# Optimization experiments

Measured on AMD Instinct MI355X. Metric: run time of the kernel, lower is better.

The kernel has to match this reference:

```python
"""One inference step of a 2-layer hybrid decoder trunk with Hymba-style parallel head groups.

Per layer (post-norm, DeepNorm residual scaling, adaLN conditioning):
  shift1, scale1, gate1, shift2, scale2, gate2 = split(silu(c) @ W_ada + b_ada)
  u = x * (1 + scale1) + shift1
  one combined input projection u @ W_in whose columns are split between
    - an mLSTM head group (4 heads x 128): q, k, v, output gate, exp input gate, sigmoid forget gate,
      chunkwise-parallel matrix memory with running-max stabiliser, headwise LayerNorm, output gate
    - a native-sparse-attention head group (8 query heads x 64, 2 KV heads per branch): compressed-block,
      selected-block top-k (gathered) and sliding-window (banded) branches, each with its own K/V columns,
      mixed by per-head sigmoid gates; T5 relative-position bias (one table for all layers) on every logit
  concat(mLSTM heads, NSA heads) @ W_out ;  x = LN(alpha * x + gate1 * mix)
  u2 = x * (1 + scale2) + shift2 ;  x = LN(alpha * x + gate2 * (relu(u2 @ W_up)^2 @ W_down))

Inputs: x_prompt (BATCH, SEQ, D_MODEL), x_sample (DEC_BATCH, DEC_SEQ, D_MODEL),
  cache_cmp_kv, cache_slc_kv: (DEPTH, N_PHYS, PAGE_SIZE, 2, KV_HEADS, NSA_HD) paged raw k/v rows (index 0 = k, 1 = v),
  cache_win_kv: (DEPTH, DEC_BATCH, min(WINDOW, PAST_LEN), 2, KV_HEADS, NSA_HD),
  state_mlstm_C: (DEPTH, DEC_BATCH, ML_HEADS, ML_HD, ML_HD), state_mlstm_n: (DEPTH, DEC_BATCH, ML_HEADS, ML_HD),
  state_mlstm_m: (DEPTH, DEC_BATCH, ML_HEADS), page_table: (DEC_BATCH, PAST_LEN // PAGE_SIZE) int32,
  c_prompt: (BATCH, D_MODEL), c_sample: (DEC_BATCH, D_MODEL), then the weights.
Returns (y_prompt (BATCH, SEQ, D_MODEL), y_sample (DEC_BATCH, DEC_SEQ, D_MODEL),
  cmp_rows_prompt (DEPTH, BATCH, SEQ, 2, KV_HEADS, NSA_HD), cmp_rows_sample (DEPTH, DEC_BATCH, DEC_SEQ, 2, KV_HEADS, NSA_HD),
  slc_rows_prompt, slc_rows_sample (same shapes as the cmp rows),
  win_prompt (DEPTH, BATCH, min(WINDOW, SEQ), 2, KV_HEADS, NSA_HD), win_sample (DEPTH, DEC_BATCH, min(WINDOW, PAST_LEN), 2, KV_HEADS, NSA_HD),
  C_prompt (DEPTH, BATCH, ML_HEADS, ML_HD, ML_HD), C_sample (DEPTH, DEC_BATCH, ML_HEADS, ML_HD, ML_HD),
  n_prompt (DEPTH, BATCH, ML_HEADS, ML_HD), n_sample (DEPTH, DEC_BATCH, ML_HEADS, ML_HD),
  m_prompt (DEPTH, BATCH, ML_HEADS), m_sample (DEPTH, DEC_BATCH, ML_HEADS)).
"""
import math
import jax, jax.numpy as jnp
from jax import lax
import numpy as np

D_MODEL = 1024
BATCH = 2
SEQ = 8192
DEPTH = 2
DEC_BATCH = 128
DEC_SEQ = 4
PAST_LEN = 2048
PAGE_SIZE = 128

MIX_W = D_MODEL
ML_W = MIX_W // 2
ML_HEADS = 4
ML_HD = ML_W // ML_HEADS
ML_CHUNK = 64
NSA_W = MIX_W - ML_W
NSA_HEADS = 8
NSA_HD = NSA_W // NSA_HEADS
KV_HEADS = 2
Q_PER_KV = NSA_HEADS // KV_HEADS
KV_W = KV_HEADS * NSA_HD
CMP_BLOCK = 32
CMP_STRIDE = 16
CMP_HIDDEN = 256
SEL_BLOCK = 64
N_SELECT = 16
WINDOW = 512
Q_BLOCK = 128
NUM_BUCKETS = 32
REL_MAX_DIST = 128
D_FF = 4 * D_MODEL
ALPHA = (2 * DEPTH) ** 0.25
BETA = (8 * DEPTH) ** -0.25
LN_EPS = 1e-5
NEG = -1e30
FORCE = 1e9
IN_SIZES = (ML_W, ML_W, ML_W, ML_W, ML_HEADS, ML_HEADS, NSA_W, KV_W, KV_W, KV_W, KV_W, KV_W, KV_W, 3 * NSA_HEADS)
N_IN = sum(IN_SIZES)


def layer_norm(x, g, b):
    xf = x.astype(jnp.float32)
    mu = xf.mean(-1, keepdims=True)
    var = jnp.square(xf - mu).mean(-1, keepdims=True)
    return ((xf - mu) * lax.rsqrt(var + LN_EPS) * g + b).astype(x.dtype)


def head_norm(h, g):
    mu = h.mean(-1, keepdims=True)
    var = jnp.square(h - mu).mean(-1, keepdims=True)
    return (h - mu) * lax.rsqrt(var + LN_EPS) * g.reshape(ML_HEADS, ML_HD).astype(jnp.float32)


def rel_bucket(dist):
    n = jnp.maximum(dist, 0)
    max_exact = NUM_BUCKETS // 2
    nf = jnp.maximum(n, 1).astype(jnp.float32)
    large = max_exact + (jnp.log(nf / max_exact) / math.log(REL_MAX_DIST / max_exact)
                         * (NUM_BUCKETS - max_exact)).astype(jnp.int32)
    large = jnp.minimum(large, NUM_BUCKETS - 1)
    return jnp.where(n < max_exact, n, large)


def masked_softmax(s, mask):
    return jax.nn.softmax(jnp.where(mask, s, NEG), axis=-1) * mask


def mlstm_chunk(carry, inputs):
    C, n, m0 = carry
    q, k, v, ig, lf = inputs
    T = q.shape[1]
    F = jnp.cumsum(lf, axis=1)
    m = F + jnp.maximum(m0[:, None], lax.cummax(ig - F, axis=1))
    causal = (jnp.arange(T)[:, None] >= jnp.arange(T)[None, :])[None, :, :, None]
    log_d = F[:, :, None] - F[:, None, :] + ig[:, None, :] - m[:, :, None]
    dmat = jnp.exp(jnp.where(causal, log_d, NEG))
    w = jnp.einsum('bthd,bshd->btsh', q, k) * dmat
    decay = jnp.exp(F + m0[:, None] - m)
    num = jnp.einsum('btsh,bshd->bthd', w, v) + jnp.einsum('bthk,bhkv->bthv', q, C) * decay[..., None]
    den = w.sum(axis=2) + jnp.einsum('bthk,bhk->bth', q, n) * decay
    h = num / jnp.maximum(jnp.abs(den), jnp.exp(-m))[..., None]
    m_end = m[:, -1]
    f_end = F[:, -1]
    w_end = jnp.exp(f_end[:, None] - F + ig - m_end[:, None])
    carry_decay = jnp.exp(f_end + m0 - m_end)
    C_new = carry_decay[..., None, None] * C + jnp.einsum('bth,bthk,bthv->bhkv', w_end, k, v)
    n_new = carry_decay[..., None] * n + jnp.einsum('bth,bthk->bhk', w_end, k)
    return (C_new, n_new, m_end), h


def mlstm_prompt(q, k, v, ig, lf):
    B, S = q.shape[0], q.shape[1]
    nc = S // ML_CHUNK
    chunks = tuple(a.reshape(B, nc, ML_CHUNK, *a.shape[2:]).swapaxes(0, 1) for a in (q, k, v, ig, lf))
    carry0 = (jnp.zeros((B, ML_HEADS, ML_HD, ML_HD), jnp.float32),
              jnp.zeros((B, ML_HEADS, ML_HD), jnp.float32),
              jnp.zeros((B, ML_HEADS), jnp.float32))
    carry, h = lax.scan(mlstm_chunk, carry0, chunks)
    return h.swapaxes(0, 1).reshape(B, S, ML_HEADS, ML_HD), carry


def mlstm_sample(q, k, v, ig, lf, C, n, m):
    carry = (C.astype(jnp.float32), n.astype(jnp.float32), m.astype(jnp.float32))
    carry, h = mlstm_chunk(carry, (q, k, v, ig, lf))
    return h, carry


def compress_kv(kv, pe, w1, w2):
    L = kv.shape[1]
    n_cmp = (L - CMP_BLOCK) // CMP_STRIDE + 1
    idx = (jnp.arange(n_cmp) * CMP_STRIDE)[:, None] + jnp.arange(CMP_BLOCK)[None, :]
    blocks = kv[:, idx] + pe.transpose(1, 0, 2)[:, :, None, :]
    w1r = w1.reshape(2, CMP_BLOCK, NSA_HD, CMP_HIDDEN)
    hid = jax.nn.gelu(jnp.einsum('bncsgd,scdh->bnsgh', blocks, w1r))
    return jnp.einsum('bnsgh,shd->bnsgd', hid, w2)


def nsa_attend(q, qpos, kc, vc, ks, vs, kw, vw, wpos, gates, rel_bias):
    B, T = q.shape[0], q.shape[1]
    scale = NSA_HD ** -0.5
    tbl = rel_bias.reshape(NUM_BUCKETS, KV_HEADS, Q_PER_KV)
    n_cmp = kc.shape[1]
    c_start = jnp.arange(n_cmp) * CMP_STRIDE
    dist_c = qpos[:, None] - (c_start + CMP_BLOCK - 1)[None, :]
    bias_c = tbl[rel_bucket(dist_c)].transpose(0, 2, 3, 1)[None]
    s_c = jnp.einsum('btgrd,bngd->btgrn', q, kc).astype(jnp.float32) * scale + bias_c
    p_c = masked_softmax(s_c, (dist_c >= 0)[None, :, None, None, :])
    o_c = jnp.einsum('btgrn,bngd->btgrd', p_c.astype(vc.dtype), vc)
    n_sel = ks.shape[1] // SEL_BLOCK
    s_start = jnp.arange(n_sel) * SEL_BLOCK
    cover = ((c_start[:, None] < s_start[None, :] + SEL_BLOCK)
             & (c_start[:, None] + CMP_BLOCK > s_start[None, :])).astype(jnp.float32)
    imp = jnp.einsum('btgrn,nj->btgj', p_c, cover)
    cur = qpos // SEL_BLOCK
    jb = jnp.arange(n_sel)
    forced = (jb[None] == 0) | (jb[None] == cur[:, None]) | (jb[None] == cur[:, None] - 1)
    future = s_start[None, :] > qpos[:, None]
    score = jnp.where(forced[None, :, None, :], FORCE, jnp.where(future[None, :, None, :], -FORCE, imp))
    n_top = min(N_SELECT, n_sel)
    _, top = lax.top_k(score, n_top)
    pos = (top[..., None] * SEL_BLOCK + jnp.arange(SEL_BLOCK)).reshape(B, T, KV_HEADS, n_top * SEL_BLOCK)
    bi = jnp.arange(B)[:, None, None, None]
    gi = jnp.arange(KV_HEADS)[None, None, :, None]
    k_sel = ks[bi, pos, gi]
    v_sel = vs[bi, pos, gi]
    dist_s = qpos[None, :, None, None] - pos
    bias_s = tbl.transpose(1, 0, 2)[gi, rel_bucket(dist_s)]
    s_s = jnp.einsum('btgrd,btgkd->btgrk', q, k_sel).astype(jnp.float32) * scale + jnp.swapaxes(bias_s, -1, -2)
    p_s = masked_softmax(s_s, (dist_s >= 0)[:, :, :, None, :])
    o_s = jnp.einsum('btgrk,btgkd->btgrd', p_s.astype(v_sel.dtype), v_sel)
    dist_w = qpos[:, None] - wpos[None, :]
    valid_w = ((dist_w >= 0) & (dist_w < WINDOW) & (wpos[None, :] >= 0))[None, :, None, None, :]
    bias_w = tbl[rel_bucket(dist_w)].transpose(0, 2, 3, 1)[None]
    s_w = jnp.einsum('btgrd,bwgd->btgrw', q, kw).astype(jnp.float32) * scale + bias_w
    p_w = masked_softmax(s_w, valid_w)
    o_w = jnp.einsum('btgrw,bwgd->btgrd', p_w.astype(vw.dtype), vw)
    return gates[..., 0:1] * o_c + gates[..., 1:2] * o_s + gates[..., 2:3] * o_w


def nsa_prompt(q, kv_c, kv_s, kv_w, gates, pe, w1, w2, rel_bias):
    B, S = q.shape[0], q.shape[1]
    ckv = compress_kv(kv_c, pe, w1, w2)
    kwp = jnp.pad(kv_w, ((0, 0), (WINDOW, 0), (0, 0), (0, 0), (0, 0)))

    def query_block(blk):
        t0 = blk * Q_BLOCK
        qpos = t0 + jnp.arange(Q_BLOCK)
        kw = lax.dynamic_slice_in_dim(kwp, t0, WINDOW + Q_BLOCK, axis=1)
        wpos = t0 - WINDOW + jnp.arange(WINDOW + Q_BLOCK)
        return nsa_attend(lax.dynamic_slice_in_dim(q, t0, Q_BLOCK, axis=1), qpos,
                          ckv[:, :, 0], ckv[:, :, 1], kv_s[:, :, 0], kv_s[:, :, 1],
                          kw[:, :, 0], kw[:, :, 1], wpos,
                          lax.dynamic_slice_in_dim(gates, t0, Q_BLOCK, axis=1), rel_bias)

    o = lax.map(query_block, jnp.arange(S // Q_BLOCK))
    o = jnp.moveaxis(o, 0, 1).reshape(B, S, KV_HEADS, Q_PER_KV, NSA_HD)
    win = min(WINDOW, S)
    return o, (kv_c, kv_s, kv_w[:, S - win:])


def gather_pages(pool, page_table):
    rows = pool[page_table]
    return rows.reshape(page_table.shape[0], page_table.shape[1] * PAGE_SIZE, *pool.shape[2:])


def nsa_sample(q, kv_c, kv_s, kv_w, gates, pool_c, pool_s, win_buf, page_table, pe, w1, w2, rel_bias):
    T = q.shape[1]
    past = page_table.shape[1] * PAGE_SIZE
    full_c = jnp.concatenate([gather_pages(pool_c, page_table), kv_c], axis=1)
    ckv = compress_kv(full_c, pe, w1, w2)
    full_s = jnp.concatenate([gather_pages(pool_s, page_table), kv_s], axis=1)
    pad = -full_s.shape[1] % SEL_BLOCK
    full_s = jnp.pad(full_s, ((0, 0), (0, pad), (0, 0), (0, 0), (0, 0)))
    kw_all = jnp.concatenate([win_buf, kv_w], axis=1)
    wb = win_buf.shape[1]
    wpos = past - wb + jnp.arange(wb + T)
    qpos = past + jnp.arange(T)
    o = nsa_attend(q, qpos, ckv[:, :, 0], ckv[:, :, 1], full_s[:, :, 0], full_s[:, :, 1],
                   kw_all[:, :, 0], kw_all[:, :, 1], wpos, gates, rel_bias)
    return o, (kv_c, kv_s, kw_all[:, -wb:])


def trunk_layer(x, c, w_ada, b_ada, w_in, b_gate, ml_norm_g, w_out, ln_g, ln_b, w_up, w_down, mlstm_fn, nsa_fn):
    B, T = x.shape[0], x.shape[1]
    f32 = jnp.float32
    sh1, sc1, g1, sh2, sc2, g2 = jnp.split((jax.nn.silu(c) @ w_ada + b_ada)[:, None, :], 6, axis=-1)
    u = x * (1 + sc1) + sh1
    split_idx = np.cumsum(IN_SIZES)[:-1].tolist()
    mq, mk, mv, mo, mi, mf, nq, ck, cv, sk, sv, wk, wv, ng = jnp.split(u @ w_in, split_idx, axis=-1)
    heads = (B, T, ML_HEADS, ML_HD)
    q = mq.reshape(heads).astype(f32)
    k = mk.reshape(heads).astype(f32) * ML_HD ** -0.5
    v = mv.reshape(heads).astype(f32)
    ig = (mi + b_gate[:ML_HEADS]).astype(f32)
    lf = jax.nn.log_sigmoid((mf + b_gate[ML_HEADS:]).astype(f32))
    h_ml, ml_state = mlstm_fn(q, k, v, ig, lf)

    def kv_pair(a, b):
        return jnp.stack([a.reshape(B, T, KV_HEADS, NSA_HD), b.reshape(B, T, KV_HEADS, NSA_HD)], axis=2)

    nsa_q = nq.reshape(B, T, KV_HEADS, Q_PER_KV, NSA_HD)
    gates = jax.nn.sigmoid(ng).reshape(B, T, KV_HEADS, Q_PER_KV, 3)
    o_nsa, nsa_state = nsa_fn(nsa_q, kv_pair(ck, cv), kv_pair(sk, sv), kv_pair(wk, wv), gates)
    h_ml = (head_norm(h_ml, ml_norm_g) * jax.nn.sigmoid(mo.reshape(heads).astype(f32))).reshape(B, T, ML_W)
    mixed = jnp.concatenate([h_ml.astype(x.dtype), o_nsa.reshape(B, T, NSA_W).astype(x.dtype)], axis=-1) @ w_out
    x = layer_norm(ALPHA * x + g1 * mixed, ln_g[0], ln_b[0])
    u2 = x * (1 + sc2) + sh2
    ff = jnp.square(jax.nn.relu(u2 @ w_up)) @ w_down
    x = layer_norm(ALPHA * x + g2 * ff, ln_g[1], ln_b[1])
    return x, ml_state, nsa_state


def setup_inputs(seed: int = 0) -> dict:
    key = jax.random.key(seed)
    k = jax.random.split(key, 28)
    nrm = jax.random.normal
    f32 = jnp.float32
    D = D_MODEL
    n_pages = PAST_LEN // PAGE_SIZE
    n_used = DEC_BATCH * n_pages
    n_phys = (5 * n_used + 3) // 4
    win_len = min(WINDOW, PAST_LEN)
    page_table = jax.random.permutation(k[8], n_phys)[:n_used].reshape(DEC_BATCH, n_pages).astype(jnp.int32)
    gate_off = jnp.concatenate([jnp.zeros((2 * D,), f32), jnp.ones((D,), f32),
                                jnp.zeros((2 * D,), f32), jnp.ones((D,), f32)])
    forget_bias = jnp.linspace(3.0, 6.0, ML_HEADS, dtype=f32)
    return {
        'x_prompt': nrm(k[0], (BATCH, SEQ, D), f32),
        'x_sample': nrm(k[1], (DEC_BATCH, DEC_SEQ, D), f32),
        'cache_cmp_kv': nrm(k[2], (DEPTH, n_phys, PAGE_SIZE, 2, KV_HEADS, NSA_HD), f32),
        'cache_slc_kv': nrm(k[3], (DEPTH, n_phys, PAGE_SIZE, 2, KV_HEADS, NSA_HD), f32),
        'cache_win_kv': nrm(k[4], (DEPTH, DEC_BATCH, win_len, 2, KV_HEADS, NSA_HD), f32),
        'state_mlstm_C': 0.3 * nrm(k[5], (DEPTH, DEC_BATCH, ML_HEADS, ML_HD, ML_HD), f32),
        'state_mlstm_n': 0.3 * nrm(k[6], (DEPTH, DEC_BATCH, ML_HEADS, ML_HD), f32),
        'state_mlstm_m': jax.random.uniform(k[7], (DEPTH, DEC_BATCH, ML_HEADS), f32, 0.0, 3.0),
        'page_table': page_table,
        'c_prompt': nrm(k[9], (BATCH, D), f32),
        'c_sample': nrm(k[10], (DEC_BATCH, D), f32),
        'w_ada': 0.2 * D ** -0.5 * nrm(k[11], (DEPTH, D, 6 * D), f32),
        'b_ada': gate_off + 0.02 * nrm(k[12], (DEPTH, 6 * D), f32),
        'w_in': D ** -0.5 * nrm(k[13], (DEPTH, D, N_IN), f32),
        'b_gate': jnp.concatenate([0.1 * nrm(k[14], (DEPTH, ML_HEADS), f32),
                                   forget_bias + 0.1 * nrm(k[15], (DEPTH, ML_HEADS), f32)], axis=1),
        'ml_norm_g': 1.0 + 0.02 * nrm(k[16], (DEPTH, ML_W), f32),
        'cmp_pe': 0.1 * nrm(k[17], (DEPTH, 2, CMP_BLOCK, NSA_HD), f32),
        'cmp_w1': (CMP_BLOCK * NSA_HD) ** -0.5 * nrm(k[18], (DEPTH, 2, CMP_BLOCK * NSA_HD, CMP_HIDDEN), f32),
        'cmp_w2': CMP_HIDDEN ** -0.5 * nrm(k[19], (DEPTH, 2, CMP_HIDDEN, NSA_HD), f32),
        'rel_bias': 0.2 * nrm(k[20], (NUM_BUCKETS, NSA_HEADS), f32),
        'w_out': BETA * MIX_W ** -0.5 * nrm(k[21], (DEPTH, MIX_W, D), f32),
        'ln_g': 1.0 + 0.02 * nrm(k[22], (DEPTH, 2, D), f32),
        'ln_b': 0.02 * nrm(k[23], (DEPTH, 2, D), f32),
        'w_up': D ** -0.5 * nrm(k[24], (DEPTH, D, D_FF), f32),
        'w_down': BETA * D_FF ** -0.5 * nrm(k[25], (DEPTH, D_FF, D), f32),
    }


def reference(x_prompt, x_sample, cache_cmp_kv, cache_slc_kv, cache_win_kv, state_mlstm_C, state_mlstm_n,
              state_mlstm_m, page_table, c_prompt, c_sample, w_ada, b_ada, w_in, b_gate, ml_norm_g, cmp_pe,
              cmp_w1, cmp_w2, rel_bias, w_out, ln_g, ln_b, w_up, w_down):
    xp, xs = x_prompt, x_sample
    cmp_p, cmp_s, slc_p, slc_s, win_p, win_s = [], [], [], [], [], []
    C_p, C_s, n_p, n_s, m_p, m_s = [], [], [], [], [], []
    for l in range(DEPTH):
        lw = (w_ada[l], b_ada[l], w_in[l], b_gate[l], ml_norm_g[l], w_out[l], ln_g[l], ln_b[l], w_up[l], w_down[l])
        cmp_l = (cmp_pe[l], cmp_w1[l], cmp_w2[l])
        xp, mlp_state, nsp_state = trunk_layer(
            xp, c_prompt, *lw, mlstm_prompt,
            lambda *a: nsa_prompt(*a, *cmp_l, rel_bias))
        ml_s = lambda *a: mlstm_sample(*a, state_mlstm_C[l], state_mlstm_n[l], state_mlstm_m[l])
        nsa_s = lambda *a: nsa_sample(*a, cache_cmp_kv[l], cache_slc_kv[l], cache_win_kv[l], page_table,
                                      *cmp_l, rel_bias)
        xs, mls_state, nss_state = trunk_layer(xs, c_sample, *lw, ml_s, nsa_s)
        cmp_p.append(nsp_state[0]); slc_p.append(nsp_state[1]); win_p.append(nsp_state[2])
        cmp_s.append(nss_state[0]); slc_s.append(nss_state[1]); win_s.append(nss_state[2])
        C_p.append(mlp_state[0]); n_p.append(mlp_state[1]); m_p.append(mlp_state[2])
        C_s.append(mls_state[0]); n_s.append(mls_state[1]); m_s.append(mls_state[2])
    return (xp, xs,
            jnp.stack(cmp_p), jnp.stack(cmp_s),
            jnp.stack(slc_p), jnp.stack(slc_s),
            jnp.stack(win_p), jnp.stack(win_s),
            jnp.stack(C_p), jnp.stack(C_s),
            jnp.stack(n_p), jnp.stack(n_s),
            jnp.stack(m_p), jnp.stack(m_s))
```

## Files before the change

kernel.hip:

```cpp
#include <hip/hip_runtime.h>
#include <cstdio>
#include <cstdint>
namespace pg8 {
#define PG8_LAS __attribute__((address_space(3)))
typedef unsigned short bf16_t;
typedef short bf16x8 __attribute__((ext_vector_type(8)));
typedef float f32x4 __attribute__((ext_vector_type(4)));
typedef unsigned u32x4 __attribute__((ext_vector_type(4)));
constexpr int BM = 256, BK = 64, HALF = 128, HTB = HALF * BK * 2  , STAGE_BYTES = 8 * HTB, NXCD = 8, WGM = 8;

__host__ __device__ __forceinline__ int lds_byte(int r, int c) { const int st = (r >> 4) * 2 + (c >> 5), rr = r & 15, cc = c & 31, ob = rr * 64 + cc * 2; return st * 1024 + (ob ^ (((ob >> 9) & 1) << 5)); }
__host__ __device__ __forceinline__ void stage_rc(int b, int& R, int& C) { const int st = b / 1024, sb = b % 1024, swz = sb ^ (((sb >> 9) & 1) << 5); R = (st >> 1) * 16 + swz / 64; C = (st & 1) * 32 + (swz % 64) / 2; }
__host__ __device__ __forceinline__ int perm32(int rho) { const int n = rho >> 4, i = rho & 15; return 8 * (i >> 2) + 4 * n + (i & 3); }

struct Unit { int pm, pn; };
struct Gemm { const bf16_t* A; const bf16_t* Bt; int K, lda, ldb; };

struct StaticOrder {
    int nM, nN, nwg, G, c;
    __host__ __device__ void init(int M, int N, int G_, int c_) { nM = M / BM; nN = N / BM; nwg = nM * nN; G = G_; c = c_; }
    __host__ __device__ bool next(int i, Unit& u) const {
        const long L = (long)i * G + c; if (L >= nwg) return false;
        int wgid = (int)L; { const int q = nwg / NXCD, r = nwg % NXCD, xcd = wgid % NXCD, off = wgid / NXCD; wgid = (xcd < r ? xcd * (q + 1) : r * (q + 1) + (xcd - r) * q) + off; }
        const int nig = WGM * nN, gid = wgid / nig, fm = gid * WGM, gsz = (nM - fm) < WGM ? (nM - fm) : WGM;
        u.pm = fm + ((wgid % nig) % gsz); u.pn = (wgid % nig) / gsz; return true;
    }
    __device__ __forceinline__ void a_ready(const Unit&) const {}
    __device__ __forceinline__ void done(const Unit&) const {}
};

template <class Epi, class Sched, bool ALIGN_EPI = false, bool SP2 = false>
__device__ __forceinline__ void gemm_phase(PG8_LAS unsigned char* lds, const Gemm g, const Sched& S, const Epi& E, const int tid) {
    const int wid = __builtin_amdgcn_readfirstlane(tid >> 6), lane = tid & 63, wr = wid >> 2, wc = wid & 3, fr = lane & 15, fq = lane >> 4;
    const int K = g.K, nt = K / BK;
    unsigned voffA[2], voffB[2];
#pragma unroll
    for (int i = 0; i < 2; ++i) { int R, C; stage_rc(tid * 16 + i * 8192, R, C); const int Rb = Epi::PERM ? ((R & ~31) + perm32(R & 31)) : R;
        voffA[i] = (unsigned)(R * g.lda + C) * 2u; voffB[i] = (unsigned)(Rb * g.ldb + C) * 2u; }
    const size_t kstep = (size_t)(BK * 2);
    const size_t hstepA = (size_t)HALF * g.lda * 2, hstepB = (size_t)HALF * g.ldb * 2;
    const size_t tstepA = 2 * hstepA, tstepB = 2 * hstepB;
    const unsigned ldsw = (unsigned)wid * 1024u;
    const int aoff = lds_byte(wr * 64 + fr, fq * 8), boff = lds_byte(wc * 32 + fr, fq * 8);
#define PG8_SA(b, h) (((b) * 2 + (h)) * HTB)
#define PG8_SB(b, h) ((4 + (b) * 2 + (h)) * HTB)
#define PG8_STAGE(bufoff, gbase, voff) do { _Pragma("unroll") for (int _i = 0; _i < 2; ++_i) \
        __builtin_amdgcn_global_load_lds((const unsigned*)((const char*)(gbase) + (voff)[_i]), (PG8_LAS unsigned*)(lds + (bufoff) + ldsw + _i * 8192), 16, 0, 0); } while (0)
#define PG8_LDA(dst, b, h) do { _Pragma("unroll") for (int m = 0; m < 4; ++m) _Pragma("unroll") for (int k = 0; k < 2; ++k) dst[m][k] = *(const PG8_LAS bf16x8*)(lds + PG8_SA(b, h) + aoff + m * 2048 + k * 1024); } while (0)
#define PG8_LDB(dst, b, h) do { _Pragma("unroll") for (int n = 0; n < 2; ++n) _Pragma("unroll") for (int k = 0; k < 2; ++k) dst[n][k] = *(const PG8_LAS bf16x8*)(lds + PG8_SB(b, h) + boff + n * 2048 + k * 1024); } while (0)
#define PG8_MMA(ai, bj, At, Bt) do { __builtin_amdgcn_s_setprio(1); _Pragma("unroll") for (int m = 0; m < 4; ++m) _Pragma("unroll") for (int n = 0; n < 2; ++n) _Pragma("unroll") for (int k = 0; k < 2; ++k) \
        acc[ai][bj][m][n] = __builtin_amdgcn_mfma_f32_16x16x32_bf16(Bt[n][k], At[m][k], acc[ai][bj][m][n], 0, 0, 0); __builtin_amdgcn_s_setprio(0); } while (0)
#define PG8_WAIT_V(n) asm volatile("s_waitcnt vmcnt(" #n ")" ::: "memory")
#define PG8_WAIT_L(n) asm volatile("s_waitcnt lgkmcnt(" #n ")" ::: "memory")
#define PG8_BAR __builtin_amdgcn_s_barrier()
#define PG8_SCHED __builtin_amdgcn_sched_barrier(0)
    Unit cur, nxt; int ui = 0;
    if (!S.next(0, cur)) return;
    f32x4 acc[2][2][4][2];
#pragma unroll
    for (int a = 0; a < 2; ++a)
#pragma unroll
        for (int b = 0; b < 2; ++b)
#pragma unroll
            for (int m = 0; m < 4; ++m)
#pragma unroll
                for (int n = 0; n < 2; ++n) acc[a][b][m][n] = (f32x4){0.f, 0.f, 0.f, 0.f};
    bf16x8 At[4][2], B0[2][2], B1[2][2];
    const char* cA = (const char*)g.A + (size_t)cur.pm * tstepA; const char* cB = (const char*)g.Bt + (size_t)cur.pn * tstepB;
    S.a_ready(cur);
    if constexpr (SP2) {
        PG8_STAGE(PG8_SB(0, 0), cB, voffB); PG8_STAGE(PG8_SB(0, 1), cB + hstepB, voffB); PG8_STAGE(PG8_SA(0, 0), cA, voffA); PG8_STAGE(PG8_SA(0, 1), cA + hstepA, voffA);
        if (wr == 1) PG8_BAR;
        PG8_WAIT_V(2); PG8_BAR;
        PG8_STAGE(PG8_SB(1, 0), cB + kstep, voffB); PG8_STAGE(PG8_SA(1, 0), cA + kstep, voffA); PG8_STAGE(PG8_SB(1, 1), cB + hstepB + kstep, voffB);
        PG8_WAIT_V(6); PG8_BAR;
    } else {
        PG8_STAGE(PG8_SB(0, 0), cB, voffB); PG8_STAGE(PG8_SA(0, 0), cA, voffA); PG8_STAGE(PG8_SB(0, 1), cB + hstepB, voffB); PG8_STAGE(PG8_SA(0, 1), cA + hstepA, voffA);
        if (wr == 1) PG8_BAR;
        PG8_WAIT_V(4); PG8_BAR;
        PG8_STAGE(PG8_SB(1, 0), cB + kstep, voffB); PG8_STAGE(PG8_SA(1, 0), cA + kstep, voffA); PG8_STAGE(PG8_SB(1, 1), cB + hstepB + kstep, voffB);
        PG8_WAIT_V(6); PG8_BAR;
    }
    for (;;) {
        const bool has_next = S.next(ui + 1, nxt);
        const char* nA = has_next ? (const char*)g.A + (size_t)nxt.pm * tstepA : cA; const char* nB = has_next ? (const char*)g.Bt + (size_t)nxt.pn * tstepB : cB;
        for (int t = 0; t < nt; t += 2) {
            const bool last = (t == nt - 2);
            const char* a1 = cA + (size_t)(t + 1) * kstep;
            const char* a2 = last ? nA : cA + (size_t)(t + 2) * kstep; const char* b2 = last ? nB : cB + (size_t)(t + 2) * kstep;
            const char* a3 = a2 + kstep; const char* b3 = b2 + kstep;
            if (last && has_next) S.a_ready(nxt);
            if constexpr (SP2) {
            PG8_LDB(B0, 0, 0); PG8_LDB(B1, 0, 1); PG8_SCHED; PG8_LDA(At, 0, 0); PG8_STAGE(PG8_SA(1, 1), a1 + hstepA, voffA);
            PG8_WAIT_V(8); PG8_WAIT_L(0); PG8_BAR; PG8_MMA(0, 0, At, B0); PG8_MMA(0, 1, At, B1); PG8_BAR; PG8_SCHED;
            PG8_LDA(At, 0, 1); PG8_STAGE(PG8_SB(0, 0), b2, voffB); PG8_STAGE(PG8_SB(0, 1), b2 + hstepB, voffB); PG8_STAGE(PG8_SA(0, 0), a2, voffA);
            PG8_WAIT_V(8); PG8_WAIT_L(0); PG8_BAR; PG8_MMA(1, 0, At, B0); PG8_MMA(1, 1, At, B1); PG8_BAR; PG8_SCHED;
            PG8_LDB(B0, 1, 0); PG8_LDB(B1, 1, 1); PG8_SCHED; PG8_LDA(At, 1, 0); PG8_STAGE(PG8_SA(0, 1), a2 + hstepA, voffA);
            PG8_WAIT_V(8); PG8_WAIT_L(0); PG8_BAR; PG8_MMA(0, 0, At, B0); PG8_MMA(0, 1, At, B1); PG8_BAR; PG8_SCHED;
            PG8_LDA(At, 1, 1); PG8_STAGE(PG8_SB(1, 0), b3, voffB); PG8_STAGE(PG8_SB(1, 1), b3 + hstepB, voffB); PG8_STAGE(PG8_SA(1, 0), a3, voffA);
            PG8_WAIT_V(8); PG8_WAIT_L(0); PG8_BAR; PG8_MMA(1, 0, At, B0); PG8_MMA(1, 1, At, B1); PG8_BAR; PG8_SCHED;
            } else {
            PG8_LDB(B0, 0, 0); PG8_SCHED; PG8_LDA(At, 0, 0); PG8_STAGE(PG8_SA(1, 1), a1 + hstepA, voffA);
            PG8_WAIT_L(8); PG8_BAR; PG8_WAIT_L(0); PG8_MMA(0, 0, At, B0); PG8_BAR; PG8_SCHED;
            PG8_LDB(B1, 0, 1); PG8_STAGE(PG8_SB(0, 0), b2, voffB);
            PG8_BAR; PG8_WAIT_L(0); PG8_MMA(0, 1, At, B1); PG8_BAR;
            PG8_LDA(At, 0, 1); PG8_STAGE(PG8_SA(0, 0), a2, voffA);
            PG8_BAR; PG8_WAIT_L(0); PG8_MMA(1, 0, At, B0); PG8_BAR; PG8_SCHED;
            PG8_STAGE(PG8_SB(0, 1), b2 + hstepB, voffB);
            PG8_WAIT_V(6); PG8_BAR; PG8_MMA(1, 1, At, B1); PG8_BAR;
            PG8_LDB(B0, 1, 0); PG8_SCHED; PG8_LDA(At, 1, 0); PG8_STAGE(PG8_SA(0, 1), a2 + hstepA, voffA);
            PG8_WAIT_L(8); PG8_BAR; PG8_WAIT_L(0); PG8_MMA(0, 0, At, B0); PG8_BAR; PG8_SCHED;
            PG8_LDB(B1, 1, 1); PG8_STAGE(PG8_SB(1, 0), b3, voffB);
            PG8_BAR; PG8_WAIT_L(0); PG8_MMA(0, 1, At, B1); PG8_BAR;
            PG8_LDA(At, 1, 1); PG8_STAGE(PG8_SA(1, 0), a3, voffA);
            PG8_BAR; PG8_WAIT_L(0); PG8_MMA(1, 0, At, B0); PG8_BAR; PG8_SCHED;
            PG8_STAGE(PG8_SB(1, 1), b3 + hstepB, voffB);
            PG8_WAIT_V(6); PG8_BAR; PG8_MMA(1, 1, At, B1); PG8_BAR;
            }
        }
        if constexpr (ALIGN_EPI) { if (wr == 0) PG8_BAR; }
        if constexpr (!Epi::AFTER_DRAIN) { E(acc, cur, wr, wc, fr, fq); S.done(cur); }
        if (!has_next) break;
#pragma unroll
        for (int a = 0; a < 2; ++a)
#pragma unroll
            for (int b = 0; b < 2; ++b)
#pragma unroll
                for (int m = 0; m < 4; ++m)
#pragma unroll
                    for (int n = 0; n < 2; ++n) acc[a][b][m][n] = (f32x4){0.f, 0.f, 0.f, 0.f};
        cur = nxt; cA = nA; cB = nB; ++ui;
        if constexpr (ALIGN_EPI) { if (wr == 1) PG8_BAR; }
    }
    PG8_WAIT_V(0);
    if constexpr (!ALIGN_EPI) { if (wr == 0) PG8_BAR; }
    PG8_BAR;
    if constexpr (Epi::AFTER_DRAIN) { E.fused(acc, cur, wr, wc, fr, fq, lds, wid, lane); S.done(cur); }
#undef PG8_SA
#undef PG8_SB
#undef PG8_STAGE
#undef PG8_LDA
#undef PG8_LDB
#undef PG8_MMA
#undef PG8_WAIT_V
#undef PG8_WAIT_L
#undef PG8_BAR
#undef PG8_SCHED
}
}

#ifndef REP_MASK
#define REP_MASK 0
#endif

constexpr int D = 1024, BATCH = 2, SEQ = 8192, DEPTH = 2, DB = 128, DS = 4, PAST = 2048, PAGE = 128, NPG = 16, NPHYS = 2560;
constexpr int MP = BATCH * SEQ, MS = DB * DS, M = MP + MS;
constexpr int NINP = 3584, FF = 4096, NCOND = BATCH + DB;
constexpr int NH = 4, HD = 128;
constexpr int LCH = 256, NCH = SEQ / LCH, NUNIT = BATCH * NH * NCH;
constexpr int NCB = 17408;
constexpr int XCP = NCB * 16;
constexpr float ALPHA = 1.4142135623730951f;
constexpr float LN_EPS = 1e-5f;
constexpr size_t O_YP = 0, O_YS = O_YP + (size_t)MP * D, O_CMPP = O_YS + (size_t)MS * D, O_CMPS = O_CMPP + (size_t)DEPTH * MP * 256, O_SLCP = O_CMPS + (size_t)DEPTH * MS * 256,
                 O_SLCS = O_SLCP + (size_t)DEPTH * MP * 256, O_WINP = O_SLCS + (size_t)DEPTH * MS * 256, O_WINS = O_WINP + (size_t)DEPTH * BATCH * 512 * 256,
                 O_CP = O_WINS + (size_t)DEPTH * DB * 512 * 256, O_CS = O_CP + (size_t)DEPTH * BATCH * NH * HD * HD, O_NP = O_CS + (size_t)DEPTH * DB * NH * HD * HD,
                 O_NS = O_NP + (size_t)DEPTH * BATCH * NH * HD, O_MP = O_NS + (size_t)DEPTH * DB * NH * HD, O_MS = O_MP + (size_t)DEPTH * BATCH * NH, O_END = O_MS + (size_t)DEPTH * DB * NH;

constexpr size_t al1m(size_t x) { return (x + 0xFFFFFull) & ~(size_t)0xFFFFFull; }
constexpr size_t WS_CTL = 0, CTL_ZERO_BYTES = 1u << 20;
constexpr size_t WS_WIN  = CTL_ZERO_BYTES;
constexpr size_t WS_WOUT = WS_WIN  + al1m((size_t)DEPTH * NINP * D * 2);
constexpr size_t WS_WUP  = WS_WOUT + al1m((size_t)DEPTH * D * D * 2);
constexpr size_t WS_WDN  = WS_WUP  + al1m((size_t)DEPTH * FF * D * 2);
constexpr size_t WS_W1   = WS_WDN  + al1m((size_t)DEPTH * D * FF * 2);
constexpr size_t WS_ADA  = WS_W1   + al1m((size_t)DEPTH * 2 * 256 * 2048 * 2);
constexpr size_t WS_B1   = WS_ADA  + al1m((size_t)DEPTH * NCOND * 6144 * 4);
constexpr size_t WS_BT   = WS_B1   + al1m(4096);
constexpr size_t WS_X    = WS_BT   + al1m(8 * 132 * 4);
constexpr size_t WS_Z    = WS_X    + al1m((size_t)M * D * 4);
constexpr size_t WS_U    = WS_Z    + al1m((size_t)M * D * 4);
constexpr size_t WS_QKVO = WS_U    + al1m((size_t)M * D * 2);
constexpr size_t WS_NQ   = WS_QKVO + al1m((size_t)M * 2048 * 2);
constexpr size_t WS_GATE = WS_NQ   + al1m((size_t)M * 512 * 2);
constexpr size_t WS_KVR  = WS_GATE + al1m((size_t)M * 32 * 4);
constexpr size_t WS_XC   = WS_KVR  + al1m((size_t)3 * M * 256 * 4);
constexpr size_t WS_HID  = WS_XC   + al1m((size_t)DEPTH * 4 * XCP * 64 * 2 + 4096);
constexpr size_t WS_CKV  = WS_HID  + al1m((size_t)DEPTH * 4 * NCB * 256 * 2);
constexpr size_t WS_KS   = WS_CKV  + al1m((size_t)DEPTH * 4 * NCB * 64 * 4);
constexpr size_t WS_VTS  = WS_KS   + al1m((size_t)DEPTH * 2 * (MP + DB * 2112) * 64 * 2 + 65536);
constexpr size_t WS_KW   = WS_VTS  + al1m((size_t)DEPTH * 2 * (MP + DB * 2112) * 64 * 2 + 65536);
constexpr size_t WS_VTW  = WS_KW   + al1m((size_t)DEPTH * 2 * (MP + DB * 576 + 64) * 64 * 2 + 65536);
constexpr size_t WS_KC   = WS_VTW  + al1m((size_t)DEPTH * 2 * (MP + DB * 576 + 64) * 64 * 2 + 65536);
constexpr size_t WS_VCT  = WS_KC   + al1m((size_t)DEPTH * 2 * NCB * 64 * 2 + 65536);
constexpr size_t WS_W2T  = WS_VCT  + al1m((size_t)DEPTH * 2 * NCB * 64 * 2 + 65536);
constexpr size_t WS_MIX  = WS_W2T  + al1m(65536);
constexpr size_t WS_H    = WS_MIX  + al1m((size_t)M * D * 2);
constexpr size_t WS_DCT  = WS_H    + al1m((size_t)M * FF * 2);
constexpr size_t WS_DN   = WS_DCT  + al1m((size_t)NUNIT * HD * HD * 4);
constexpr size_t WS_CHS  = WS_DN   + al1m((size_t)NUNIT * HD * 4);
constexpr size_t WS_CTP  = WS_CHS  + al1m((size_t)NUNIT * 4 * 4);
constexpr size_t WS_NPV  = WS_CTP  + al1m((size_t)NUNIT * HD * HD * 2);
constexpr size_t WS_WSC  = WS_NPV  + al1m((size_t)NUNIT * HD * 4);
constexpr size_t WS_HRAW = WS_WSC  + al1m((size_t)NUNIT * LCH * LCH * 4);
constexpr size_t WS_END  = WS_HRAW + al1m((size_t)NUNIT * LCH * HD * 4);

constexpr int CW_BAR = 4096;

constexpr int RING_BYTES = 131072, LDSCTL_OFF = RING_BYTES, MISC_OFF = LDSCTL_OFF + 320, LDS_BYTES = 147456;
constexpr int NWAVES = 8, NTHR = NWAVES * 64;

#define GAS __attribute__((address_space(1)))
#define LAS __attribute__((address_space(3)))
typedef unsigned short bf16;
typedef unsigned v4u __attribute__((ext_vector_type(4)));
typedef unsigned v2u __attribute__((ext_vector_type(2)));
typedef float f32x4 __attribute__((ext_vector_type(4)));
typedef float f32x2 __attribute__((ext_vector_type(2)));

__device__ __forceinline__ unsigned f2bf(float f) { unsigned u = __builtin_bit_cast(unsigned, f); return (u + 0x7fffu + ((u >> 16) & 1u)) >> 16; }
__device__ __forceinline__ unsigned pk2(float lo, float hi) { return f2bf(lo) | (f2bf(hi) << 16); }
__device__ __forceinline__ float bflo(unsigned u) { return __builtin_bit_cast(float, u << 16); }
__device__ __forceinline__ float bfhi(unsigned u) { return __builtin_bit_cast(float, u & 0xffff0000u); }
__device__ __forceinline__ float bf2f(bf16 h) { return __builtin_bit_cast(float, (unsigned)h << 16); }
__device__ __forceinline__ float sigmoidf_(float x) { return 1.f / (1.f + __expf(-x)); }
__device__ __forceinline__ float wave_sum(float v) {
#pragma unroll
    for (int o = 1; o < 64; o <<= 1) v += __shfl_xor(v, o);
    return v;
}
__device__ __forceinline__ float wave_max(float v) {
#pragma unroll
    for (int o = 1; o < 64; o <<= 1) v = fmaxf(v, __shfl_xor(v, o));
    return v;
}

#define XB_TMO      128
#define XB_XCNT(j)  (256  + 64 * (j))
#define XB_XSUB(j)  (1280 + 64 * (j))
#define XB_XGEN(j)  (2304 + 64 * (j))
#define XB_TOP      3328
#define XB_TOPGEN   3392
#define XCD_BAR_WORDS 3456
#define XB_SPIN_CAP (1u << 18)

__device__ __forceinline__ unsigned xb_ld(unsigned* p)              { return __hip_atomic_load(p, __ATOMIC_RELAXED, __HIP_MEMORY_SCOPE_AGENT); }
__device__ __forceinline__ unsigned xb_add(unsigned* p, unsigned v) { return __hip_atomic_fetch_add(p, v, __ATOMIC_RELAXED, __HIP_MEMORY_SCOPE_AGENT); }
__device__ __forceinline__ unsigned xb_xcc_id() { return (unsigned)__builtin_amdgcn_s_getreg((3 << 11) | 20) & 0xFu; }
#define XB_SPIN(cond, bar) do { unsigned _sp = 0; while (cond) { __builtin_amdgcn_s_sleep(1); \
    if ((++_sp & 255u) == 0u) { if (xb_ld(&(bar)[XB_TMO])) break; if (_sp > XB_SPIN_CAP) { atomicAdd(&(bar)[XB_TMO], 1u); break; } } } } while (0)

struct XcdBarrier {
    unsigned* bar; unsigned x;
    volatile LAS unsigned* st;
};

__device__ __forceinline__ XcdBarrier xcd_barrier_post(unsigned* bar, volatile LAS unsigned* st) {
    XcdBarrier b; b.bar = bar; b.x = xb_xcc_id(); b.st = st;
    if (threadIdx.x == 0) (void)xb_add(&bar[XB_XCNT(b.x)], 1u);
    return b;
}
__device__ __forceinline__ void xcd_barrier_complete(unsigned* bar, unsigned x, unsigned& nloc, unsigned& nx) {
    const unsigned G = gridDim.x * gridDim.y * gridDim.z;
    unsigned sum, cnt, mine, sp = 0u;
    for (;;) {
        sum = 0u; cnt = 0u; mine = 0u;
#pragma unroll
        for (unsigned j = 0; j < 16; ++j) { const unsigned c = xb_ld(&bar[XB_XCNT(j)]); sum += c; cnt += (c > 0u) ? 1u : 0u; mine = (j == x) ? c : mine; }
        if (sum == G) break;
        __builtin_amdgcn_s_sleep(1);
        if ((++sp & 255u) == 0u) { if (xb_ld(&bar[XB_TMO])) break; if (sp > XB_SPIN_CAP) { atomicAdd(&bar[XB_TMO], 1u); break; } }
    }
    nloc = mine > 0u ? mine : 1u; nx = cnt > 0u ? cnt : 1u;
}

__device__ __forceinline__ void xcd_barrier(const XcdBarrier& b) {
    asm volatile("s_waitcnt vmcnt(0)" ::: "memory");
    __syncthreads();
    if (threadIdx.x == 0) {
        unsigned* bar = b.bar;
        __builtin_amdgcn_s_waitcnt(0);
        unsigned nloc = b.st[0], nx = b.st[1];
        if (nloc == 0u) { xcd_barrier_complete(bar, b.x, nloc, nx); b.st[0] = nloc; b.st[1] = nx; }
        const unsigned old = xb_add(&bar[XB_XSUB(b.x)], 1u);
        const unsigned gen = old / nloc;
        if (old + 1u == (gen + 1u) * nloc) {
            __builtin_amdgcn_fence(__ATOMIC_RELEASE, "agent");
            asm volatile("s_waitcnt vmcnt(0)" ::: "memory");
            const unsigned og = xb_add(&bar[XB_TOP], 1u);
            const unsigned tg = og / nx;
            if (og + 1u == (tg + 1u) * nx) xb_add(&bar[XB_TOPGEN], 1u);
            else XB_SPIN(xb_ld(&bar[XB_TOPGEN]) == tg, bar);
            __builtin_amdgcn_fence(__ATOMIC_ACQUIRE, "agent");
            xb_add(&bar[XB_XGEN(b.x)], 1u);
            asm volatile("s_waitcnt vmcnt(0)" ::: "memory");
        } else {
            XB_SPIN(xb_ld(&bar[XB_XGEN(b.x)]) == gen, bar);
            __builtin_amdgcn_fence(__ATOMIC_ACQUIRE, "agent");
            asm volatile("s_waitcnt vmcnt(0)" ::: "memory");
        }
    }
    __syncthreads();
}

struct Args {
    const float* x_prompt; const float* x_sample; const float* cache_cmp; const float* cache_slc; const float* cache_win;
    const float* st_C; const float* st_n; const float* st_m; const int* page_table; const float* c_prompt; const float* c_sample;
    const float* w_ada; const float* b_ada; const float* w_in; const float* b_gate; const float* ml_norm_g; const float* cmp_pe;
    const float* cmp_w1; const float* cmp_w2; const float* rel_bias; const float* w_out; const float* ln_g; const float* ln_b;
    const float* w_up; const float* w_down;
    float* out; unsigned char* ws; int ph_lo, ph_hi;
};
static_assert(sizeof(Args) == 27 * 8 + 8, "Args has no padding");
typedef const __attribute__((address_space(4))) Args CArgs;

__device__ __forceinline__ int cond_of_row(int r) { return r < MP ? (r >> 13) : BATCH + ((r - MP) >> 2); }

struct EpiInProj {
    static constexpr bool PERM = true, AFTER_DRAIN = false;
    bf16* QKVO; bf16* NQ; float* GATE; float* KVR; bf16* XC; float* out; int l;
    __device__ __forceinline__ void operator()(const f32x4 (&acc)[2][2][4][2], const pg8::Unit& u, int wr, int wc, int fr, int fq) const {
        const int row0 = u.pm * 256 + wr * 64 + fr, pn = u.pn, col8 = wc * 32 + 8 * fq;
#pragma unroll
        for (int ai = 0; ai < 2; ++ai)
#pragma unroll
            for (int m = 0; m < 4; ++m) {
                const int r = row0 + ai * 128 + m * 16;
#pragma unroll
                for (int bj = 0; bj < 2; ++bj) {
                    const f32x4 v0 = acc[ai][bj][m][0], v1 = acc[ai][bj][m][1];
                    const int cc = bj * 128 + col8;
                    if (pn < 10) {
                        v4u w; w.x = pk2(v0[0], v0[1]); w.y = pk2(v0[2], v0[3]); w.z = pk2(v1[0], v1[1]); w.w = pk2(v1[2], v1[3]);
                        if (pn < 8) *(v4u*)(QKVO + (size_t)r * 2048 + pn * 256 + cc) = w;
                        else        *(v4u*)(NQ + (size_t)r * 512 + (pn - 8) * 256 + cc) = w;
                    } else if (pn < 13) {
                        const int kind = pn - 10;
                        float* kr = KVR + ((size_t)kind * M + r) * 256 + cc;
                        *(f32x4*)kr = v0; *(f32x4*)(kr + 4) = v1;
                        float* o = nullptr;
                        if (r < MP) {
                            if (kind < 2) o = out + (kind == 0 ? O_CMPP : O_SLCP) + ((size_t)l * MP + r) * 256 + cc;
                            else { const int t = r & (SEQ - 1); if (t >= SEQ - 512) o = out + O_WINP + (((size_t)l * BATCH + (r >> 13)) * 512 + (t - (SEQ - 512))) * 256 + cc; }
                        } else {
                            const int rs = r - MP;
                            if (kind < 2) o = out + (kind == 0 ? O_CMPS : O_SLCS) + ((size_t)l * MS + rs) * 256 + cc;
                            else o = out + O_WINS + (((size_t)l * DB + (rs >> 2)) * 512 + 508 + (rs & 3)) * 256 + cc;
                        }
                        if (o) { *(f32x4*)o = v0; *(f32x4*)(o + 4) = v1; }
                        if (kind == 0 && r < MP) {
                            v4u w; w.x = pk2(v0[0], v0[1]); w.y = pk2(v0[2], v0[3]); w.z = pk2(v1[0], v1[1]); w.w = pk2(v1[2], v1[3]);
                            *(v4u*)(XC + ((size_t)(bj * 2 + (wc >> 1)) * XCP + r) * 64 + (wc & 1) * 32 + 8 * fq) = w;
                        }
                    } else {
                        if (bj == 0 && wc == 0) { float* gp = GATE + (size_t)r * 32 + 8 * fq; *(f32x4*)gp = v0; *(f32x4*)(gp + 4) = v1; }
                    }
                }
            }
    }
};

struct EpiResid {
    static constexpr bool PERM = true, AFTER_DRAIN = false;
    const float* xa; const float* xb; const float* gate; bf16* Z;
    __device__ __forceinline__ void operator()(const f32x4 (&acc)[2][2][4][2], const pg8::Unit& u, int wr, int wc, int fr, int fq) const {
        const int row0 = u.pm * 256 + wr * 64 + fr, col0 = u.pn * 256 + wc * 32 + 8 * fq;
#pragma unroll
        for (int ai = 0; ai < 2; ++ai)
#pragma unroll
            for (int m = 0; m < 4; ++m) {
                const int r = row0 + ai * 128 + m * 16;
                const float* xr = (r < MP ? xa + (size_t)r * D : xb + (size_t)(r - MP) * D) + col0;
                const float* gr = gate + (size_t)cond_of_row(r) * 6144 + col0;
                bf16* zr = Z + (size_t)r * D + col0;
#pragma unroll
                for (int bj = 0; bj < 2; ++bj) {
                    const f32x4 x0 = *(const f32x4*)(xr + bj * 128), x1 = *(const f32x4*)(xr + bj * 128 + 4);
                    const f32x4 g0 = *(const f32x4*)(gr + bj * 128), g1 = *(const f32x4*)(gr + bj * 128 + 4);
                    const f32x4 z0 = x0 * ALPHA + g0 * acc[ai][bj][m][0], z1 = x1 * ALPHA + g1 * acc[ai][bj][m][1];
                    v4u w; w.x = pk2(z0[0], z0[1]); w.y = pk2(z0[2], z0[3]); w.z = pk2(z1[0], z1[1]); w.w = pk2(z1[2], z1[3]);
                    *(v4u*)(zr + bj * 128) = w;
                }
            }
    }
};

struct EpiRelu2 {
    static constexpr bool PERM = true, AFTER_DRAIN = false;
    bf16* H;
    __device__ __forceinline__ void operator()(const f32x4 (&acc)[2][2][4][2], const pg8::Unit& u, int wr, int wc, int fr, int fq) const {
        const int row0 = u.pm * 256 + wr * 64 + fr, col0 = u.pn * 256 + wc * 32 + 8 * fq;
#pragma unroll
        for (int ai = 0; ai < 2; ++ai)
#pragma unroll
            for (int m = 0; m < 4; ++m) {
                bf16* hr = H + (size_t)(row0 + ai * 128 + m * 16) * FF + col0;
#pragma unroll
                for (int bj = 0; bj < 2; ++bj) {
                    f32x4 a = acc[ai][bj][m][0], b = acc[ai][bj][m][1];
#pragma unroll
                    for (int i = 0; i < 4; ++i) { a[i] = fmaxf(a[i], 0.f); a[i] *= a[i]; b[i] = fmaxf(b[i], 0.f); b[i] *= b[i]; }
                    v4u w; w.x = pk2(a[0], a[1]); w.y = pk2(a[2], a[3]); w.z = pk2(b[0], b[1]); w.w = pk2(b[2], b[3]);
                    *(v4u*)(hr + bj * 128) = w;
                }
            }
    }
};

__device__ __forceinline__ float gelu_tanh(float x) {
    const float y = 0.7978845608028654f * (x + 0.044715f * x * x * x);
    const float t = 1.f - 2.f / (__expf(2.f * y) + 1.f);
    return 0.5f * x * (1.f + t);
}
struct EpiCmpHid {
    static constexpr bool PERM = true, AFTER_DRAIN = false;
    bf16* HID; const float* B1;
    __device__ __forceinline__ void operator()(const f32x4 (&acc)[2][2][4][2], const pg8::Unit& u, int wr, int wc, int fr, int fq) const {
        const int row0 = u.pm * 256 + wr * 64 + fr, col0 = wc * 32 + 8 * fq;
        const float* bp = B1 + u.pn * 256 + col0;
        f32x4 bv[2][2];
#pragma unroll
        for (int bj = 0; bj < 2; ++bj) { bv[bj][0] = *(const f32x4*)(bp + bj * 128); bv[bj][1] = *(const f32x4*)(bp + bj * 128 + 4); }
#pragma unroll
        for (int ai = 0; ai < 2; ++ai)
#pragma unroll
            for (int m = 0; m < 4; ++m) {
                bf16* hr = HID + (size_t)(row0 + ai * 128 + m * 16) * 256 + col0;
#pragma unroll
                for (int bj = 0; bj < 2; ++bj) {
                    f32x4 a = acc[ai][bj][m][0] + bv[bj][0], b = acc[ai][bj][m][1] + bv[bj][1];
#pragma unroll
                    for (int i = 0; i < 4; ++i) { a[i] = gelu_tanh(a[i]); b[i] = gelu_tanh(b[i]); }
                    v4u w; w.x = pk2(a[0], a[1]); w.y = pk2(a[2], a[3]); w.z = pk2(b[0], b[1]); w.w = pk2(b[2], b[3]);
                    *(v4u*)(hr + bj * 128) = w;
                }
            }
    }
};

struct CmpOrder {
    int G, c, l0, nl, t0, ntile;
    __device__ __forceinline__ bool next(int i, pg8::Unit& u) const {
        const int L = i * G + c; if (L >= nl * 4 * ntile) return false;
        const int blk = L / ntile, tile = L % ntile, l = l0 + (blk >> 2), sg = blk & 3;
        u.pm = (l * 4 + sg) * 68 + t0 + tile; u.pn = l * 2 + (sg >> 1); return true;
    }
    __device__ __forceinline__ void a_ready(const pg8::Unit&) const {}
    __device__ __forceinline__ void done(const pg8::Unit&) const {}
};

typedef short sg_bf16x8 __attribute__((ext_vector_type(8)));
template <class Epi>
__device__ __forceinline__ void small_gemm(const bf16* A, size_t strideA, int lda, const bf16* Bt, size_t strideB, int ldb, int K, int nbatch, int Mrows, int N, const Epi& E, LAS unsigned char* lds, int tid) {
    const int lane = tid & 63, wave = tid >> 6, fr = lane & 15, fq = lane >> 4;
    const int ntn = N / 64, ntm = Mrows / 32, ntask = nbatch * ntm * ntn, kw = K / 8;
    LAS f32x4* red = (LAS f32x4*)lds;
    for (int task = blockIdx.x; task < ntask; task += gridDim.x) {
        const int batch = task / (ntm * ntn), tr = task % (ntm * ntn), tm = tr / ntn, tn = tr % ntn;
        const bf16* ap = A + (size_t)batch * strideA + (size_t)(tm * 32 + fr) * lda + wave * kw + 8 * fq;
        const bf16* bp = Bt + (size_t)E.bsel(batch) * strideB + (size_t)(tn * 64 + fr) * ldb + wave * kw + 8 * fq;
        f32x4 acc[2][4];
#pragma unroll
        for (int i = 0; i < 2; ++i)
#pragma unroll
            for (int j = 0; j < 4; ++j) acc[i][j] = (f32x4){0.f, 0.f, 0.f, 0.f};
#pragma unroll 4
        for (int k = 0; k < kw; k += 32) {
            sg_bf16x8 af[2], bf[4];
#pragma unroll
            for (int i = 0; i < 2; ++i) af[i] = *(const sg_bf16x8*)(ap + (size_t)i * 16 * lda + k);
#pragma unroll
            for (int j = 0; j < 4; ++j) bf[j] = *(const sg_bf16x8*)(bp + (size_t)j * 16 * ldb + k);
#pragma unroll
            for (int i = 0; i < 2; ++i)
#pragma unroll
                for (int j = 0; j < 4; ++j) acc[i][j] = __builtin_amdgcn_mfma_f32_16x16x32_bf16(bf[j], af[i], acc[i][j], 0, 0, 0);
        }
        __syncthreads();
#pragma unroll
        for (int i = 0; i < 2; ++i)
#pragma unroll
            for (int j = 0; j < 4; ++j) red[(wave * 8 + i * 4 + j) * 64 + lane] = acc[i][j];
        __syncthreads();
        f32x4 sum = red[wave * 64 + lane];
#pragma unroll
        for (int w = 1; w < 8; ++w) sum = sum + red[(w * 8 + wave) * 64 + lane];
        E(batch, tm * 32 + (wave >> 2) * 16 + fr, tn * 64 + (wave & 3) * 16 + 4 * fq, sum);
    }
}
struct SgResid {
    const float* xb; const float* gate; bf16* Z;
    __device__ __forceinline__ int bsel(int) const { return 0; }
    __device__ __forceinline__ void operator()(int, int rl, int c, const f32x4& acc) const {
        const int r = MP + rl;
        const f32x4 x = *(const f32x4*)(xb + (size_t)rl * D + c), gg = *(const f32x4*)(gate + (size_t)cond_of_row(r) * 6144 + c);
        const f32x4 z = x * ALPHA + gg * acc; v2u w; w.x = pk2(z[0], z[1]); w.y = pk2(z[2], z[3]);
        *(v2u*)(Z + (size_t)r * D + c) = w;
    }
};
struct SgRelu2 {
    bf16* H;
    __device__ __forceinline__ int bsel(int) const { return 0; }
    __device__ __forceinline__ void operator()(int, int rl, int c, const f32x4& acc) const {
        f32x4 a = acc;
#pragma unroll
        for (int i = 0; i < 4; ++i) { a[i] = fmaxf(a[i], 0.f); a[i] *= a[i]; }
        v2u w; w.x = pk2(a[0], a[1]); w.y = pk2(a[2], a[3]);
        *(v2u*)(H + (size_t)(MP + rl) * FF + c) = w;
    }
};
struct SgCmpHid {
    bf16* HIDl; const float* B1l;
    __device__ __forceinline__ int bsel(int img) const { return img >> 1; }
    __device__ __forceinline__ void operator()(int img, int R, int c, const f32x4& acc) const {
        const f32x4 bb = *(const f32x4*)(B1l + (img >> 1) * 256 + c);
        f32x4 a = acc + bb;
#pragma unroll
        for (int i = 0; i < 4; ++i) a[i] = gelu_tanh(a[i]);
        v2u w; w.x = pk2(a[0], a[1]); w.y = pk2(a[2], a[3]);
        *(v2u*)(HIDl + ((size_t)img * NCB + R) * 256 + c) = w;
    }
};

#define LDS_WAIT() asm volatile("s_waitcnt lgkmcnt(0)" ::: "memory")
#define VM_WAIT() asm volatile("s_waitcnt vmcnt(0)" ::: "memory")

template <class CM>
__device__ __forceinline__ void transpose_item(const float* W, int ldw, int K, bf16* WT, LAS float* scr, int item, int nblk, int lane, const CM& cm) {
    const int kb = item / nblk, nb = item % nblk, k0 = 32 * kb, n0 = 64 * nb, c4 = (lane & 15) * 4;
    const int sc = cm.col(n0 + c4); const float scl = cm.scl(n0 + c4);
    f32x4 v[8];
#pragma unroll
    for (int i = 0; i < 8; ++i) { const int kk = 4 * i + (lane >> 4); v[i] = sc >= 0 ? *(const f32x4*)(W + (size_t)(k0 + kk) * ldw + sc) : (f32x4){0.f, 0.f, 0.f, 0.f}; }
#pragma unroll
    for (int i = 0; i < 8; ++i) { const int kk = 4 * i + (lane >> 4); LAS float* p = scr + kk * 65 + c4; p[0] = v[i][0] * scl; p[1] = v[i][1] * scl; p[2] = v[i][2] * scl; p[3] = v[i][3] * scl; }
    LDS_WAIT();
    const LAS float* s = scr + lane;
#pragma unroll
    for (int c = 0; c < 4; ++c) {
        v4u o; o.x = pk2(s[(8 * c + 0) * 65], s[(8 * c + 1) * 65]); o.y = pk2(s[(8 * c + 2) * 65], s[(8 * c + 3) * 65]); o.z = pk2(s[(8 * c + 4) * 65], s[(8 * c + 5) * 65]); o.w = pk2(s[(8 * c + 6) * 65], s[(8 * c + 7) * 65]);
        *(v4u*)(WT + (size_t)(n0 + lane) * K + k0 + 8 * c) = o; }
    LDS_WAIT();
}
struct CmId { __device__ __forceinline__ int col(int n) const { return n; } __device__ __forceinline__ float scl(int) const { return 1.f; } };
struct CmIn {
    __device__ __forceinline__ int col(int n) const { return n < 2048 ? n : (n < 3328 ? n + 8 : (n < 3336 ? n - 1280 : (n < 3360 ? n : -1))); }
    __device__ __forceinline__ float scl(int n) const { return (n >= 512 && n < 1024) ? 0.08838834764831845f : ((n >= 2048 && n < 2560) ? 0.18033688011112042f : 1.f); }
};

__device__ __forceinline__ int rel_bucket_dev(int n) {
    if (n < 16) return n;
    const float nf = (float)n;
    int large = 16 + (int)(__logf(nf / 16.f) / 2.0794415416798357f * 16.f);
    return large < 31 ? large : 31;
}

__device__ __forceinline__ void phase_p0a(CArgs& A, LAS unsigned char* lds, int gw, int NGW, int lane, int wave) {
    unsigned char* ws = A.ws;
    LAS float* scr = (LAS float*)(lds + wave * 16384);
    constexpr int I_IN = 16 * 112, I_OUT = 16 * 32, I_UP = 16 * 128, I_DN = 64 * 32, I_W1 = 32 * 8;
    constexpr int I_L = I_IN + I_OUT + I_UP + I_DN + 2 * I_W1;
    for (int it = gw; it < DEPTH * I_L; it += NGW) {
        const int l = it / I_L; int r = it % I_L;
        if (r < I_IN) { transpose_item(A.w_in + (size_t)l * D * 3360, 3360, D, (bf16*)(ws + WS_WIN) + (size_t)l * NINP * D, scr, r, 56, lane, CmIn{}); continue; } r -= I_IN;
        if (r < I_OUT) { transpose_item(A.w_out + (size_t)l * D * D, D, D, (bf16*)(ws + WS_WOUT) + (size_t)l * D * D, scr, r, 16, lane, CmId{}); continue; } r -= I_OUT;
        if (r < I_UP) { transpose_item(A.w_up + (size_t)l * D * FF, FF, D, (bf16*)(ws + WS_WUP) + (size_t)l * FF * D, scr, r, 64, lane, CmId{}); continue; } r -= I_UP;
        if (r < I_DN) { transpose_item(A.w_down + (size_t)l * FF * D, D, FF, (bf16*)(ws + WS_WDN) + (size_t)l * D * FF, scr, r, 16, lane, CmId{}); continue; } r -= I_DN;
        const int s = r / I_W1; r %= I_W1;
        transpose_item(A.cmp_w1 + (size_t)(l * 2 + s) * 2048 * 256, 256, 2048, (bf16*)(ws + WS_W1) + (size_t)(l * 2 + s) * 256 * 2048, scr, r, 4, lane, CmId{});
    }
    for (int it = gw; it < DEPTH * DB * NPG * 2; it += NGW) {
        const int half = it & 1, pg = (it >> 1) & 15, seq = (it >> 5) & 127, l = it >> 12;
        const int phys = A.page_table[seq * NPG + pg];
        const float* src = A.cache_cmp + (((size_t)l * NPHYS + phys) * PAGE + half * 64) * 256 + 4 * lane;
        const int cc = 4 * lane, s = cc >> 7, g = (cc >> 6) & 1, d = cc & 63;
        bf16* dst = (bf16*)(ws + WS_XC) + ((size_t)((l * 2 + s) * 2 + g) * XCP + MP + seq * PAST + pg * PAGE + half * 64) * 64 + d;
#pragma unroll 16
        for (int sl = 0; sl < 64; ++sl) { const f32x4 v = *(const f32x4*)(src + (size_t)sl * 256); v2u w; w.x = pk2(v[0], v[1]); w.y = pk2(v[2], v[3]); *(v2u*)(dst + (size_t)sl * 64) = w; }
    }
    for (int it = gw; it < 8; it += NGW) {
        float* BT = (float*)(ws + WS_BT) + it * 132;
        for (int dd = lane; dd < 132; dd += 64) BT[dd] = dd <= 128 ? A.rel_bias[rel_bucket_dev(dd) * 8 + it] * 1.4426950408889634f : -INFINITY;
    }
    for (int it = gw; it < DEPTH * 2 * 4 * 16; it += NGW) {
        const int kp = it & 15, hq = (it >> 4) & 3, ls = it >> 6, h = hq * 64 + lane;
        const float* pe = A.cmp_pe + (size_t)ls * 2048 + kp * 128; const float* w1 = A.cmp_w1 + ((size_t)ls * 2048 + kp * 128) * 256 + h;
        float acc = 0.f;
#pragma unroll 16
        for (int k = 0; k < 128; ++k) acc += pe[k] * w1[(size_t)k * 256];
        ((float*)(ws + WS_B1))[2048 + (ls * 16 + kp) * 256 + h] = acc;
    }
    for (int it = gw; it < DEPTH * 2 * 64; it += NGW) {
        const int d = it & 63, ls = it >> 6;
        for (int h = lane; h < 256; h += 64) ((bf16*)(ws + WS_W2T))[((size_t)ls * 64 + d) * 256 + h] = (bf16)f2bf(A.cmp_w2[((size_t)ls * 256 + h) * 64 + d]);
    }
}

__device__ __forceinline__ void b1_reduce(CArgs& A, int tid) {
    for (int i = blockIdx.x * NTHR + tid; i < DEPTH * 2 * 256; i += gridDim.x * NTHR) { const float* p = (const float*)(A.ws + WS_B1) + 2048 + (i >> 8) * 16 * 256 + (i & 255);
        float acc = 0.f;
#pragma unroll
        for (int kp = 0; kp < 16; ++kp) acc += p[kp * 256];
        ((float*)(A.ws + WS_B1))[i] = acc; }
}
__device__ __forceinline__ void phase_ada(CArgs& A, LAS unsigned char* lds, int tid) {
    LAS float* a = (LAS float*)lds;
    for (int task = blockIdx.x; task < DEPTH * 12 * 10; task += gridDim.x) {
        const int rb = task % 10, cb = (task / 10) % 12, l = task / 120;
        __syncthreads();
        for (int i = tid; i < 13 * 1024; i += NTHR) { const int row = rb * 13 + i / 1024, k = i & 1023;
            const float c = row < BATCH ? A.c_prompt[row * D + k] : A.c_sample[(row - BATCH) * D + k]; a[i] = c / (1.f + __expf(-c)); }
        __syncthreads();
        const int j = cb * 512 + tid;
        const float* w = A.w_ada + (size_t)l * D * 6144 + j;
        float acc[13];
#pragma unroll
        for (int r = 0; r < 13; ++r) acc[r] = 0.f;
        for (int k = 0; k < D; k += 4) { const float w0 = w[(size_t)k * 6144], w1 = w[(size_t)(k + 1) * 6144], w2 = w[(size_t)(k + 2) * 6144], w3 = w[(size_t)(k + 3) * 6144];
#pragma unroll
            for (int r = 0; r < 13; ++r) { const f32x4 a4 = *(const LAS f32x4*)(a + r * 1024 + k); acc[r] += (a4[0] * w0 + a4[1] * w1) + (a4[2] * w2 + a4[3] * w3); } }
        const float bb = A.b_ada[l * 6144 + j];
        float* o = (float*)(A.ws + WS_ADA) + ((size_t)l * NCOND + rb * 13) * 6144 + j;
#pragma unroll
        for (int r = 0; r < 13; ++r) o[(size_t)r * 6144] = acc[r] + bb;
    }
}

__device__ __forceinline__ void mod_row(const float* xrow, const float* sh, const float* sc, bf16* urow, int lane) {
#pragma unroll
    for (int j = 0; j < 4; ++j) { const int c = 4 * lane + 256 * j;
        const f32x4 x = *(const f32x4*)(xrow + c), a = *(const f32x4*)(sh + c), b = *(const f32x4*)(sc + c);
        v2u w; w.x = pk2(x[0] * (1.f + b[0]) + a[0], x[1] * (1.f + b[1]) + a[1]); w.y = pk2(x[2] * (1.f + b[2]) + a[2], x[3] * (1.f + b[3]) + a[3]);
        *(v2u*)(urow + c) = w; }
}
__device__ __forceinline__ void ln_row(const bf16* zrow, const float* g, const float* b, float* xout, const float* sh, const float* sc, bf16* urow, int lane) {
    f32x4 v[4]; float s = 0.f;
#pragma unroll
    for (int j = 0; j < 4; ++j) { const v2u z = *(const v2u*)(zrow + 4 * lane + 256 * j); v[j][0] = bflo(z.x); v[j][1] = bfhi(z.x); v[j][2] = bflo(z.y); v[j][3] = bfhi(z.y); s += (v[j][0] + v[j][1]) + (v[j][2] + v[j][3]); }
    const float mean = wave_sum(s) * (1.f / D); float s2 = 0.f;
#pragma unroll
    for (int j = 0; j < 4; ++j) { v[j] = v[j] - mean; s2 += (v[j][0] * v[j][0] + v[j][1] * v[j][1]) + (v[j][2] * v[j][2] + v[j][3] * v[j][3]); }
    const float rstd = 1.f / sqrtf(wave_sum(s2) * (1.f / D) + LN_EPS);
#pragma unroll
    for (int j = 0; j < 4; ++j) { const int c = 4 * lane + 256 * j;
        const f32x4 gg = *(const f32x4*)(g + c), bb = *(const f32x4*)(b + c);
        const f32x4 x = v[j] * rstd * gg + bb;
        *(f32x4*)(xout + c) = x;
        if (urow) { const f32x4 a = *(const f32x4*)(sh + c), q = *(const f32x4*)(sc + c);
            v2u w; w.x = pk2(x[0] * (1.f + q[0]) + a[0], x[1] * (1.f + q[1]) + a[1]); w.y = pk2(x[2] * (1.f + q[2]) + a[2], x[3] * (1.f + q[3]) + a[3]);
            *(v2u*)(urow + c) = w; } }
}

__device__ __forceinline__ float scan_sum256(float v, LAS float* buf, int tid) {
    const int lane = tid & 63, w = tid >> 6;
#pragma unroll
    for (int o = 1; o < 64; o <<= 1) { const float y = __shfl_up(v, o); if (lane >= o) v += y; }
    __syncthreads();
    if (lane == 63) buf[w] = v;
    __syncthreads();
    float add = 0.f;
#pragma unroll
    for (int i = 0; i < 3; ++i) if (i < w) add += buf[i];
    return v + add;
}
__device__ __forceinline__ float scan_max256(float v, LAS float* buf, int tid) {
    const int lane = tid & 63, w = tid >> 6;
#pragma unroll
    for (int o = 1; o < 64; o <<= 1) { const float y = __shfl_up(v, o); if (lane >= o) v = fmaxf(v, y); }
    __syncthreads();
    if (lane == 63) buf[w] = v;
    __syncthreads();
#pragma unroll
    for (int i = 0; i < 3; ++i) if (i < w) v = fmaxf(v, buf[i]);
    return v;
}
__device__ __forceinline__ void ml_gates(CArgs& A, int l, int r, int h, float& ig, float& lf) {
    const float* G = (const float*)(A.ws + WS_GATE) + (size_t)r * 32;
    ig = G[h] + A.b_gate[l * 8 + h];
    const float fr = G[4 + h] + A.b_gate[l * 8 + 4 + h];
    lf = fminf(fr, 0.f) - log1pf(__expf(-fabsf(fr)));
}

__device__ __forceinline__ void phase_m2(CArgs& A, int l, LAS unsigned char* lds, int tid) {
    LAS float* buf = (LAS float*)lds;
    LAS float* wl = (LAS float*)(lds + 1024);
    const bf16* QKVO = (const bf16*)(A.ws + WS_QKVO);
    for (int unit = blockIdx.x; unit < NUNIT; unit += gridDim.x) {
        const int b = unit >> 7, h = (unit >> 5) & 3, c = unit & 31, r0 = b * SEQ + c * LCH;
        float ig = 0.f, lf = 0.f;
        if (tid < 256) ml_gates(A, l, r0 + tid, h, ig, lf);
        const float F = scan_sum256(lf, buf, tid);
        __syncthreads();
        if (tid == 255) buf[16] = F;
        __syncthreads();
        const float Fend = buf[16];
        const float gl = tid < 256 ? Fend - F + ig : -3.0e38f;
        float mw = wave_max(gl);
        if ((tid & 63) == 0) buf[20 + (tid >> 6)] = mw;
        __syncthreads();
        const float mloc = fmaxf(fmaxf(buf[20], buf[21]), fmaxf(buf[22], buf[23]));
        if (tid < 256) wl[tid] = __expf(gl - mloc);
        if (tid == 0) { float* ch = (float*)(A.ws + WS_CHS) + unit * 4; ch[0] = Fend; ch[1] = mloc; }
        __syncthreads();
        const int k = tid & 127, vq = tid >> 7;
        float acc[32]; float accn = 0.f;
#pragma unroll
        for (int i = 0; i < 32; ++i) acc[i] = 0.f;
        const bf16* kp = QKVO + (size_t)r0 * 2048 + 512 + h * HD + k;
        const bf16* vp = QKVO + (size_t)r0 * 2048 + 1024 + h * HD + 32 * vq;
        for (int s = 0; s < LCH; ++s) {
            const float wk = wl[s] * bf2f(kp[(size_t)s * 2048]);
            accn += wk;
            const v4u* v4 = (const v4u*)(vp + (size_t)s * 2048);
#pragma unroll
            for (int q = 0; q < 4; ++q) { const v4u vv = v4[q];
                acc[8 * q + 0] += wk * bflo(vv.x); acc[8 * q + 1] += wk * bfhi(vv.x); acc[8 * q + 2] += wk * bflo(vv.y); acc[8 * q + 3] += wk * bfhi(vv.y);
                acc[8 * q + 4] += wk * bflo(vv.z); acc[8 * q + 5] += wk * bfhi(vv.z); acc[8 * q + 6] += wk * bflo(vv.w); acc[8 * q + 7] += wk * bfhi(vv.w); }
        }
        float* dct = (float*)(A.ws + WS_DCT) + ((size_t)unit * HD + 32 * vq) * HD + k;
#pragma unroll
        for (int i = 0; i < 32; ++i) dct[(size_t)i * HD] = acc[i];
        if (vq == 0) ((float*)(A.ws + WS_DN))[unit * HD + k] = accn;
        __syncthreads();
    }
}

__device__ __forceinline__ void phase_m3(CArgs& A, int l, int tid) {
    for (int task = blockIdx.x; task < BATCH * NH * 33; task += gridDim.x) {
        const int bh = task / 33, part = task % 33;
        const bool isn = part == 32; if (isn && tid >= HD) continue;
        const int e = isn ? tid : part * 512 + tid;
        const float* chs = (const float*)(A.ws + WS_CHS) + (size_t)bh * NCH * 4;
        float st = 0.f, m0 = 0.f;
        for (int c = 0; c < NCH; ++c) {
            const int unit = bh * NCH + c;
            const float Fend = chs[c * 4], mloc = chs[c * 4 + 1];
            float dv;
            if (isn) { ((float*)(A.ws + WS_NPV))[unit * HD + e] = st; dv = ((const float*)(A.ws + WS_DN))[unit * HD + e]; if (tid == 0) ((float*)(A.ws + WS_CHS))[unit * 4 + 2] = m0; }
            else { ((bf16*)(A.ws + WS_CTP))[(size_t)unit * HD * HD + e] = (bf16)f2bf(st); dv = ((const float*)(A.ws + WS_DCT))[(size_t)unit * HD * HD + e]; }
            const float mend = fmaxf(m0 + Fend, mloc);
            st = __expf(m0 + Fend - mend) * st + __expf(mloc - mend) * dv;
            m0 = mend;
        }
        if (isn) { A.out[O_NP + ((size_t)l * BATCH * NH + bh) * HD + e] = st; if (tid == 0) A.out[O_MP + l * BATCH * NH + bh] = m0; }
        else { const int v = e >> 7, k = e & 127; A.out[O_CP + (((size_t)l * BATCH * NH + bh) * HD + k) * HD + v] = st; }
    }
}

__device__ __forceinline__ void phase_m4(CArgs& A, int l, LAS unsigned char* lds, int tid) {
    LAS float* buf = (LAS float*)lds;
    LAS float* sa = (LAS float*)(lds + 1024);
    LAS float* smx = sa + 256;
    LAS float* sdec = smx + 256;
    LAS float* sem = sdec + 256;
    LAS bf16* sv = (LAS bf16*)(lds + 8192);
    const bf16* QKVO = (const bf16*)(A.ws + WS_QKVO);
    const int lane = tid & 63, wave = tid >> 6;
    for (int unit = blockIdx.x; unit < NUNIT; unit += gridDim.x) {
        const int b = unit >> 7, h = (unit >> 5) & 3, c = unit & 31, r0 = b * SEQ + c * LCH;
        float ig = 0.f, lf = 0.f;
        if (tid < 256) ml_gates(A, l, r0 + tid, h, ig, lf);
        const float F = scan_sum256(lf, buf, tid);
        const float a = tid < 256 ? ig - F : -3.0e38f;
        const float cm = scan_max256(a, buf, tid);
        const float m0 = ((const float*)(A.ws + WS_CHS))[unit * 4 + 2];
        if (tid < 256) { const float mx = fmaxf(m0, cm); sa[tid] = a; smx[tid] = mx; sdec[tid] = __expf(m0 - mx); sem[tid] = __expf(-(F + mx)); }
        for (int i = tid; i < LCH * HD / 8; i += NTHR) { const int s = i >> 4, q = i & 15;
            *(LAS v4u*)(sv + s * HD + 8 * q) = *(const v4u*)(QKVO + (size_t)(r0 + s) * 2048 + 1024 + h * HD + 8 * q); }
        __syncthreads();
        float* W = (float*)(A.ws + WS_WSC) + (size_t)unit * LCH * LCH;
        for (int idx = tid; idx < LCH * LCH; idx += NTHR) {
            const int t = idx >> 8, s = idx & 255; float w = 0.f;
            if (s <= t) {
                const v4u* qp = (const v4u*)(QKVO + (size_t)(r0 + t) * 2048 + h * HD); const v4u* kp = (const v4u*)(QKVO + (size_t)(r0 + s) * 2048 + 512 + h * HD);
                float d = 0.f;
#pragma unroll 4
                for (int q = 0; q < 16; ++q) { const v4u x = qp[q], y = kp[q];
                    d += bflo(x.x) * bflo(y.x) + bfhi(x.x) * bfhi(y.x) + bflo(x.y) * bflo(y.y) + bfhi(x.y) * bfhi(y.y)
                       + bflo(x.z) * bflo(y.z) + bfhi(x.z) * bfhi(y.z) + bflo(x.w) * bflo(y.w) + bfhi(x.w) * bfhi(y.w); }
                w = d * __expf(sa[s] - smx[t]);
            }
            W[idx] = w;
        }
        __syncthreads();
        {
            const int v = tid & 127, tq = tid >> 7;
            const bf16* ctp = (const bf16*)(A.ws + WS_CTP) + ((size_t)unit * HD + v) * HD;
            const float* npv = (const float*)(A.ws + WS_NPV) + unit * HD;
            float* hraw = (float*)(A.ws + WS_HRAW) + (size_t)unit * LCH * HD;
            for (int i = 0; i < 64; ++i) {
                const int t = 4 * i + tq;
                float num = 0.f, den = 0.f;
                const float* wr = W + (size_t)t * LCH;
                for (int s = 0; s <= t; s += 4) { const f32x4 w4 = *(const f32x4*)(wr + s);
                    num += w4[0] * bf2f(sv[(s + 0) * HD + v]) + w4[1] * bf2f(sv[(s + 1) * HD + v]) + w4[2] * bf2f(sv[(s + 2) * HD + v]) + w4[3] * bf2f(sv[(s + 3) * HD + v]);
                    den += (w4[0] + w4[1]) + (w4[2] + w4[3]); }
                float qc = 0.f, qn = 0.f;
                const v4u* qp = (const v4u*)(QKVO + (size_t)(r0 + t) * 2048 + h * HD);
#pragma unroll 4
                for (int q = 0; q < 16; ++q) { const v4u x = qp[q], y = *(const v4u*)(ctp + 8 * q); const f32x4 n0 = *(const f32x4*)(npv + 8 * q), n1 = *(const f32x4*)(npv + 8 * q + 4);
                    qc += bflo(x.x) * bflo(y.x) + bfhi(x.x) * bfhi(y.x) + bflo(x.y) * bflo(y.y) + bfhi(x.y) * bfhi(y.y)
                        + bflo(x.z) * bflo(y.z) + bfhi(x.z) * bfhi(y.z) + bflo(x.w) * bflo(y.w) + bfhi(x.w) * bfhi(y.w);
                    qn += bflo(x.x) * n0[0] + bfhi(x.x) * n0[1] + bflo(x.y) * n0[2] + bfhi(x.y) * n0[3] + bflo(x.z) * n1[0] + bfhi(x.z) * n1[1] + bflo(x.w) * n1[2] + bfhi(x.w) * n1[3]; }
                const float dec = sdec[t];
                const float numt = num + dec * qc, dent = den + dec * qn;
                hraw[(size_t)t * HD + v] = numt / fmaxf(fabsf(dent), sem[t]);
            }
        }
        __syncthreads();
        {
            const float* hraw = (const float*)(A.ws + WS_HRAW) + (size_t)unit * LCH * HD;
            const float g0 = A.ml_norm_g[l * 512 + h * HD + lane], g1 = A.ml_norm_g[l * 512 + h * HD + 64 + lane];
            for (int t = wave; t < LCH; t += NWAVES) {
                const float x0 = hraw[(size_t)t * HD + lane], x1 = hraw[(size_t)t * HD + 64 + lane];
                const float mu = wave_sum(x0 + x1) * (1.f / HD);
                const float d0 = x0 - mu, d1 = x1 - mu;
                const float rstd = 1.f / sqrtf(wave_sum(d0 * d0 + d1 * d1) * (1.f / HD) + LN_EPS);
                const bf16* op = QKVO + (size_t)(r0 + t) * 2048 + 1536 + h * HD;
                bf16* mp = (bf16*)(A.ws + WS_MIX) + (size_t)(r0 + t) * D + h * HD;
                mp[lane] = (bf16)f2bf(d0 * rstd * g0 * sigmoidf_(bf2f(op[lane])));
                mp[64 + lane] = (bf16)f2bf(d1 * rstd * g1 * sigmoidf_(bf2f(op[64 + lane])));
            }
        }
        __syncthreads();
    }
}

__device__ __forceinline__ void phase_mls(CArgs& A, int l, LAS unsigned char* lds, int tid) {
    LAS float* sq = (LAS float*)lds;
    LAS float* sc = sq + 1536;
    LAS float* sw = sc + 64;
    LAS float* part = sw + 16;
    LAS float* red = part + 2048;
    const bf16* QKVO = (const bf16*)(A.ws + WS_QKVO);
    for (int task = blockIdx.x; task < DB * NH; task += gridDim.x) {
        const int seq = task >> 2, h = task & 3, r0 = MP + seq * DS, sidx = (l * DB + seq) * NH + h;
        __syncthreads();
        for (int i = tid; i < 1536; i += NTHR) { const int which = i >> 9, t = (i >> 7) & 3, d = i & 127; sq[i] = bf2f(QKVO[(size_t)(r0 + t) * 2048 + which * 512 + h * HD + d]); }
        const float m0 = A.st_m[sidx];
        if (tid == 0) {
            float F = 0.f, cmx = -3.0e38f, Fs[4], igs[4], mlast = 0.f;
#pragma unroll
            for (int t = 0; t < 4; ++t) { float ig, lf; ml_gates(A, l, r0 + t, h, ig, lf); F += lf; Fs[t] = F; igs[t] = ig; const float a = ig - F; cmx = fmaxf(cmx, a); const float mx = fmaxf(m0, cmx);
                sc[8 + t] = a; sc[12 + t] = mx; sc[16 + t] = __expf(m0 - mx); sc[20 + t] = __expf(-(F + mx)); mlast = F + mx; }
#pragma unroll
            for (int t = 0; t < 4; ++t) sc[24 + t] = __expf(Fs[3] - Fs[t] + igs[t] - mlast);
            sc[28] = __expf(Fs[3] + m0 - mlast); sc[29] = mlast;
        }
        __syncthreads();
        if (tid < 16) { const int t = tid >> 2, s = tid & 3; float w = 0.f;
            if (s <= t) { float d = 0.f; for (int k = 0; k < HD; ++k) d += sq[t * HD + k] * sq[512 + s * HD + k]; w = d * __expf(sc[8 + s] - sc[12 + t]); }
            sw[tid] = w; }
        else if (tid < 20) { const int t = tid - 16; const float* n0 = A.st_n + (size_t)sidx * HD; float d = 0.f; for (int k = 0; k < HD; ++k) d += sq[t * HD + k] * n0[k]; sc[32 + t] = d; }
        __syncthreads();
        {
            const int v = tid & 127, kq = tid >> 7;
            const float* C0 = A.st_C + (size_t)sidx * HD * HD; float* Co = A.out + O_CS + (size_t)sidx * HD * HD;
            const float cd = sc[28];
            float wv[4]; float qc[4] = {0.f, 0.f, 0.f, 0.f};
#pragma unroll
            for (int t = 0; t < 4; ++t) wv[t] = sc[24 + t] * sq[1024 + t * HD + v];
            for (int kk = 0; kk < 32; ++kk) { const int k = kq * 32 + kk; const float c0 = C0[(size_t)k * HD + v];
                float cn = cd * c0;
#pragma unroll
                for (int t = 0; t < 4; ++t) { qc[t] += sq[t * HD + k] * c0; cn += wv[t] * sq[512 + t * HD + k]; }
                Co[(size_t)k * HD + v] = cn; }
#pragma unroll
            for (int t = 0; t < 4; ++t) part[(kq * 4 + t) * HD + v] = qc[t];
        }
        __syncthreads();
        float hv[4] = {0.f, 0.f, 0.f, 0.f};
        if (tid < HD) {
            const int v = tid;
#pragma unroll
            for (int t = 0; t < 4; ++t) { const float qct = part[(0 * 4 + t) * HD + v] + part[(1 * 4 + t) * HD + v] + part[(2 * 4 + t) * HD + v] + part[(3 * 4 + t) * HD + v];
                float num = sc[16 + t] * qct, den = sc[16 + t] * sc[32 + t];
#pragma unroll
                for (int s = 0; s < 4; ++s) { num += sw[t * 4 + s] * sq[1024 + s * HD + v]; den += sw[t * 4 + s]; }
                hv[t] = num / fmaxf(fabsf(den), sc[20 + t]); }
        }
#pragma unroll
        for (int t = 0; t < 4; ++t) { const float s1 = wave_sum(hv[t]); if ((tid & 63) == 0 && tid < HD) red[t * 2 + (tid >> 6)] = s1; }
        __syncthreads();
        float dv[4];
#pragma unroll
        for (int t = 0; t < 4; ++t) { dv[t] = hv[t] - (red[t * 2] + red[t * 2 + 1]) * (1.f / HD); const float s2 = wave_sum(dv[t] * dv[t]); if ((tid & 63) == 0 && tid < HD) red[8 + t * 2 + (tid >> 6)] = s2; }
        __syncthreads();
        if (tid < HD) {
            const int v = tid; const float gn = A.ml_norm_g[l * 512 + h * HD + v];
#pragma unroll
            for (int t = 0; t < 4; ++t) { const float rstd = 1.f / sqrtf((red[8 + t * 2] + red[8 + t * 2 + 1]) * (1.f / HD) + LN_EPS);
                const float og = bf2f(QKVO[(size_t)(r0 + t) * 2048 + 1536 + h * HD + v]);
                ((bf16*)(A.ws + WS_MIX))[(size_t)(r0 + t) * D + h * HD + v] = (bf16)f2bf(dv[t] * rstd * gn * sigmoidf_(og)); }
        } else if (tid < 2 * HD) {
            const int k = tid - HD; float nn = sc[28] * A.st_n[(size_t)sidx * HD + k];
#pragma unroll
            for (int t = 0; t < 4; ++t) nn += sc[24 + t] * sq[512 + t * HD + k];
            A.out[O_NS + (size_t)sidx * HD + k] = nn;
        }
        if (tid == 0) A.out[O_MS + sidx] = sc[29];
    }
}

typedef short bf16x8c __attribute__((ext_vector_type(8)));
__device__ __forceinline__ void phase_cmp2(CArgs& A, int l0, int nl, int r_lo, int nrows, int gw, int NGW, int lane) {
    const int fr = lane & 15, fq = lane >> 4, ntile = nrows / 16;
    for (int task = gw; task < nl * 4 * ntile; task += NGW) {
        const int img = task / ntile, tr = task % ntile, l = l0 + (img >> 2), sg = img & 3, s = sg >> 1, g = sg & 1, R0 = r_lo + tr * 16;
        const bf16* hp = (const bf16*)(A.ws + WS_HID) + ((size_t)(l * 4 + sg) * NCB + R0 + fr) * 256 + 8 * fq;
        const bf16* wp = (const bf16*)(A.ws + WS_W2T) + ((size_t)(l * 2 + s) * 64 + fr) * 256 + 8 * fq;
        f32x4 acc[4];
#pragma unroll
        for (int dt = 0; dt < 4; ++dt) acc[dt] = (f32x4){0.f, 0.f, 0.f, 0.f};
#pragma unroll
        for (int ks = 0; ks < 8; ++ks) {
            const bf16x8c hf = *(const bf16x8c*)(hp + 32 * ks);
#pragma unroll
            for (int dt = 0; dt < 4; ++dt) { const bf16x8c wf = *(const bf16x8c*)(wp + (size_t)dt * 16 * 256 + 32 * ks);
                acc[dt] = s == 0 ? __builtin_amdgcn_mfma_f32_16x16x32_bf16(wf, hf, acc[dt], 0, 0, 0) : __builtin_amdgcn_mfma_f32_16x16x32_bf16(hf, wf, acc[dt], 0, 0, 0); }
        }
        if (s == 0) {
            bf16* o = (bf16*)(A.ws + WS_KC) + ((size_t)(l * 2 + g) * NCB + R0 + fr) * 64 + 4 * fq;
#pragma unroll
            for (int dt = 0; dt < 4; ++dt) { v2u w; w.x = pk2(acc[dt][0], acc[dt][1]); w.y = pk2(acc[dt][2], acc[dt][3]); *(v2u*)(o + 16 * dt) = w; }
        } else {
            bf16* o = (bf16*)(A.ws + WS_VCT) + (size_t)(l * 2 + g) * 64 * NCB + (size_t)(R0 >> 6) * 4096 + fr * 64 + (R0 & 63) + 4 * fq;
#pragma unroll
            for (int dt = 0; dt < 4; ++dt) { v2u w; w.x = pk2(acc[dt][0], acc[dt][1]); w.y = pk2(acc[dt][2], acc[dt][3]); *(v2u*)(o + dt * 16 * 64) = w; }
        }
    }
}

__device__ __forceinline__ void topk_sel(float imp0, float imp1, int cur, int lane, unsigned long long& s0, unsigned long long& s1) {
    const int nforced = cur == 0 ? 1 : (cur == 1 ? 2 : 3), need = 16 - nforced, ncand = cur - 2 > 0 ? cur - 2 : 0;
    const unsigned k0 = (lane >= 1 && lane <= cur - 2) ? __builtin_bit_cast(unsigned, imp0) + 1u : 0u;
    const unsigned k1 = (lane + 64 <= cur - 2) ? __builtin_bit_cast(unsigned, imp1) + 1u : 0u;
    unsigned long long c0, c1;
    if (ncand <= need) { c0 = __ballot(k0 != 0u); c1 = __ballot(k1 != 0u); }
    else {
        unsigned T = 0u;
        for (int bit = 31; bit >= 0; --bit) { const unsigned cand = T | (1u << bit);
            const int cnt = __popcll(__ballot(k0 >= cand)) + __popcll(__ballot(k1 >= cand)); if (cnt >= need) T = cand; }
        const unsigned long long g0 = __ballot(k0 > T), g1 = __ballot(k1 > T); unsigned long long e0 = __ballot(k0 == T), e1 = __ballot(k1 == T);
        int rem = need - __popcll(g0) - __popcll(g1);
        unsigned long long t0 = 0ull, t1 = 0ull;
        while (rem > 0 && e0) { const unsigned long long lb = e0 & (~e0 + 1ull); t0 |= lb; e0 ^= lb; --rem; }
        while (rem > 0 && e1) { const unsigned long long lb = e1 & (~e1 + 1ull); t1 |= lb; e1 ^= lb; --rem; }
        c0 = g0 | t0; c1 = g1 | t1;
    }
    unsigned long long f0 = 1ull, f1 = 0ull;
    if (cur < 64) f0 |= 1ull << cur; else f1 |= 1ull << (cur - 64);
    if (cur >= 1) { if (cur - 1 < 64) f0 |= 1ull << (cur - 1); else f1 |= 1ull << (cur - 65); }
    s0 = c0 | f0; s1 = c1 | f1;
}


typedef short bf16x8 __attribute__((ext_vector_type(8)));
#define MFMA16(a, b, c) __builtin_amdgcn_mfma_f32_16x16x32_bf16((a), (b), (c), 0, 0, 0)
constexpr int TOTS = MP + DB * 2112, WSTR = 576, TOTW = MP + DB * WSTR, TOTWP = TOTW + 64;
constexpr size_t KS_L = (size_t)2 * TOTS * 64, KW_L = (size_t)2 * TOTWP * 64, KC_L = (size_t)2 * NCB * 64;

template <int NP>
__device__ __forceinline__ void kv_tile(const float* src, bf16* Kimg, size_t kgs, bf16* Vt, size_t vgs, size_t vpitch, size_t gp0, LAS bf16* scr, int lane, float* cdst = nullptr, int cskip = 0) {
    const int cc = 4 * lane, s = cc >> 7, g = (cc >> 6) & 1, d = cc & 63;
#pragma unroll 16
    for (int sl = 0; sl < NP; ++sl) {
        const f32x4 v = *(const f32x4*)(src + (size_t)sl * 256 + cc);
        if (cdst && sl >= cskip) *(f32x4*)(cdst + (size_t)sl * 256 + cc) = v;
        v2u w; w.x = pk2(v[0], v[1]); w.y = pk2(v[2], v[3]);
        if (s == 0) *(v2u*)(Kimg + (size_t)g * kgs + (gp0 + sl) * 64 + d) = w;
        else *(LAS v2u*)(scr + sl * 128 + (cc - 128)) = w;
    }
    LDS_WAIT();
#pragma unroll
    for (int g2 = 0; g2 < 2; ++g2) {
        const int gd = lane + 64 * g2;
        bf16* dst = Vt + (size_t)g2 * vgs + (gp0 >> 6) * 4096 + (size_t)lane * 64 + (gp0 & 63);
#pragma unroll
        for (int oc = 0; oc < NP / 8; ++oc) {
            const LAS bf16* p = scr + (8 * oc) * 128 + gd;
            v4u o; o.x = (unsigned)p[0] | ((unsigned)p[128] << 16); o.y = (unsigned)p[256] | ((unsigned)p[384] << 16); o.z = (unsigned)p[512] | ((unsigned)p[640] << 16); o.w = (unsigned)p[768] | ((unsigned)p[896] << 16);
            *(v4u*)(dst + 8 * oc) = o;
        }
    }
    LDS_WAIT();
}
#define kv_tile64 kv_tile<64>

__device__ __forceinline__ void prep_cache_images(CArgs& A, LAS unsigned char* lds, int gw, int NGW, int lane, int wave) {
    LAS bf16* scr = (LAS bf16*)(lds + wave * 16384);
    bf16* KS = (bf16*)(A.ws + WS_KS); bf16* VTS = (bf16*)(A.ws + WS_VTS); bf16* KW = (bf16*)(A.ws + WS_KW); bf16* VTW = (bf16*)(A.ws + WS_VTW);
    for (int it = gw; it < DEPTH * DB * 32; it += NGW) {
        const int ti = it & 31, seq = (it >> 5) & 127, l = it >> 12;
        const int phys = A.page_table[seq * NPG + (ti >> 1)];
        const float* src = A.cache_slc + (((size_t)l * NPHYS + phys) * PAGE + (ti & 1) * 64) * 256;
        kv_tile64(src, KS + l * KS_L, (size_t)TOTS * 64, VTS + l * KS_L, (size_t)64 * TOTS, TOTS, (size_t)MP + seq * 2112 + ti * 64, scr, lane);
    }
    for (int it = gw; it < DEPTH * DB * 8; it += NGW) {
        const int ti = it & 7, ls = it >> 3, seq = ls & 127, l = ls >> 7;
        const float* src = A.cache_win + ((size_t)ls * 512 + ti * 64) * 256;
        kv_tile64(src, KW + l * KW_L, (size_t)TOTWP * 64, VTW + l * KW_L, (size_t)64 * TOTWP, TOTWP, (size_t)MP + seq * WSTR + ti * 64, scr, lane,
                  A.out + O_WINS + ((size_t)ls * 512 + ti * 64) * 256 - 4 * 256, ti == 0 ? 4 : 0);
    }
}
__device__ __forceinline__ void prep_layer_images(CArgs& A, int l, LAS unsigned char* lds, int gw, int NGW, int lane, int wave) {
    LAS bf16* scr = (LAS bf16*)(lds + wave * 16384);
    bf16* KS = (bf16*)(A.ws + WS_KS) + l * KS_L; bf16* VTS = (bf16*)(A.ws + WS_VTS) + l * KS_L; bf16* KW = (bf16*)(A.ws + WS_KW) + l * KW_L; bf16* VTW = (bf16*)(A.ws + WS_VTW) + l * KW_L;
    const float* KVR = (const float*)(A.ws + WS_KVR);
    for (int it = gw; it < 2 * (MP / 16); it += NGW) {
        const int kind = it / (MP / 16), ti = it % (MP / 16);
        const float* src = KVR + ((size_t)(1 + kind) * M + ti * 16) * 256;
        if (kind == 0) kv_tile<16>(src, KS, (size_t)TOTS * 64, VTS, (size_t)64 * TOTS, TOTS, (size_t)ti * 16, scr, lane);
        else           kv_tile<16>(src, KW, (size_t)TOTWP * 64, VTW, (size_t)64 * TOTWP, TOTWP, (size_t)ti * 16, scr, lane);
    }
    for (int it = gw; it < 2 * DB; it += NGW) {
        const int kind = it / DB, seq = it % DB;
        const float* src = KVR + ((size_t)(1 + kind) * M + MP + seq * DS) * 256;
        bf16* Kimg = kind == 0 ? KS : KW; bf16* Vt = kind == 0 ? VTS : VTW;
        const size_t tot = kind == 0 ? TOTS : TOTWP, gp0 = kind == 0 ? (size_t)MP + seq * 2112 + PAST : (size_t)MP + seq * WSTR + 512;
        const int cc = 4 * lane, s = cc >> 7, g = (cc >> 6) & 1, d = cc & 63;
#pragma unroll
        for (int t = 0; t < DS; ++t) {
            const f32x4 v = *(const f32x4*)(src + (size_t)t * 256 + cc);
            if (s == 0) { v2u w; w.x = pk2(v[0], v[1]); w.y = pk2(v[2], v[3]); *(v2u*)(Kimg + (size_t)g * tot * 64 + (gp0 + t) * 64 + d) = w; }
            else {
#pragma unroll
                for (int i = 0; i < 4; ++i) Vt[(size_t)g * 64 * tot + ((gp0 + t) >> 6) * 4096 + (size_t)(d + i) * 64 + ((gp0 + t) & 63)] = (bf16)f2bf(v[i]);
            }
        }
    }
}

struct KV { bf16x8 k[8]; v4u v[8]; };
__device__ __forceinline__ void k_load(KV& f, const bf16* Kb, int fr, int fq) {
#pragma unroll
    for (int t = 0; t < 4; ++t) { f.k[2 * t] = *(const bf16x8*)(Kb + (size_t)(16 * t + fr) * 64 + 8 * fq); f.k[2 * t + 1] = *(const bf16x8*)(Kb + (size_t)(16 * t + fr) * 64 + 32 + 8 * fq); }
}
__device__ __forceinline__ void v_load(KV& f, const bf16* Vb, size_t pitch, int fr, int fq) {
#pragma unroll
    for (int h = 0; h < 2; ++h)
#pragma unroll
        for (int dt = 0; dt < 4; ++dt) { const bf16* vp = Vb + (size_t)(16 * dt + fr) * pitch + 32 * h + 4 * fq;
            const v2u a = *(const v2u*)vp, b = *(const v2u*)(vp + 16); v4u w; w.x = a.x; w.y = a.y; w.z = b.x; w.w = b.y; f.v[4 * h + dt] = w; }
}
__device__ __forceinline__ void qk_frag(const KV& f, const bf16x8 (&q)[2], f32x4 (&st)[4]) {
#pragma unroll
    for (int t = 0; t < 4; ++t) { f32x4 z = {0.f, 0.f, 0.f, 0.f}; z = MFMA16(f.k[2 * t], q[0], z); st[t] = MFMA16(f.k[2 * t + 1], q[1], z); }
}
__device__ __forceinline__ void pv_frag(const KV& f, const f32x4 (&st)[4], f32x4 (&o)[4]) {
#pragma unroll
    for (int h = 0; h < 2; ++h) {
        v4u pw; pw.x = pk2(st[2 * h][0], st[2 * h][1]); pw.y = pk2(st[2 * h][2], st[2 * h][3]); pw.z = pk2(st[2 * h + 1][0], st[2 * h + 1][1]); pw.w = pk2(st[2 * h + 1][2], st[2 * h + 1][3]);
        const bf16x8 pf = __builtin_bit_cast(bf16x8, pw);
#pragma unroll
        for (int dt = 0; dt < 4; ++dt) o[dt] = MFMA16(__builtin_bit_cast(bf16x8, f.v[4 * h + dt]), pf, o[dt]);
    }
}
__device__ __forceinline__ float xfq_max(float v) { v = fmaxf(v, __shfl_xor(v, 16)); return fmaxf(v, __shfl_xor(v, 32)); }
__device__ __forceinline__ float xfq_sum(float v) { v += __shfl_xor(v, 16); return v + __shfl_xor(v, 32); }
__device__ __forceinline__ float quad_sum(float v) { v += __shfl_xor(v, 1); return v + __shfl_xor(v, 2); }

__device__ __forceinline__ void softmax_pv(const KV& f, f32x4 (&st)[4], f32x4 (&o)[4], float& m, float& ls) {
    float bm = -INFINITY;
#pragma unroll
    for (int t = 0; t < 4; ++t) bm = fmaxf(bm, fmaxf(fmaxf(st[t][0], st[t][1]), fmaxf(st[t][2], st[t][3])));
    bm = xfq_max(bm);
    const float mn = fmaxf(m, bm), sc = __builtin_amdgcn_exp2f(m - mn);
    m = mn; ls *= sc;
#pragma unroll
    for (int dt = 0; dt < 4; ++dt) o[dt] = o[dt] * sc;
#pragma unroll
    for (int t = 0; t < 4; ++t)
#pragma unroll
        for (int i = 0; i < 4; ++i) { const float p = __builtin_amdgcn_exp2f(st[t][i] - mn); st[t][i] = p; ls += p; }
    pv_frag(f, st, o);
}
template <class Br>
__device__ __forceinline__ void run_branch(Br& br, const bf16x8 (&q)[2], int fr, int fq, f32x4 (&o)[4], float& m, float& ls) {
    int j;
    if (!br.first(j)) return;
    KV cur; k_load(cur, br.kp(j), fr, fq); v_load(cur, br.vp(j), br.pitch, fr, fq);
    for (;;) {
        int jn = 0; const bool hn = br.next(jn);
        KV nxt;
        if (hn) { k_load(nxt, br.kp(jn), fr, fq); v_load(nxt, br.vp(jn), br.pitch, fr, fq); }
        f32x4 st[4]; qk_frag(cur, q, st);
        br.mask(st, j);
        softmax_pv(cur, st, o, m, ls);
        if (!hn) break;
        cur = nxt; j = jn;
    }
}
struct BrSel {
    const bf16* K; const bf16* V; size_t pitch; unsigned long long u0, u1, my0, my1; int cur, qpos, fq; const LAS float* bt; float farb;
    __device__ __forceinline__ bool pop(int& j) { if (u0) { j = __builtin_ctzll(u0); u0 &= u0 - 1ull; return true; } if (u1) { j = 64 + __builtin_ctzll(u1); u1 &= u1 - 1ull; return true; } return false; }
    __device__ __forceinline__ bool first(int& j) { return pop(j); }
    __device__ __forceinline__ bool next(int& j) { return pop(j); }
    __device__ __forceinline__ const bf16* kp(int j) const { return K + (size_t)j * 64 * 64; }
    __device__ __forceinline__ const bf16* vp(int j) const { return V + (size_t)j * 4096; }
    __device__ __forceinline__ void mask(f32x4 (&st)[4], int j) const {
        const bool mine = j < 64 ? ((my0 >> j) & 1ull) != 0ull : ((my1 >> (j - 64)) & 1ull) != 0ull;
        if (j >= cur - 2) {
#pragma unroll
            for (int t = 0; t < 4; ++t)
#pragma unroll
                for (int i = 0; i < 4; ++i) { const int dist = qpos - (64 * j + 16 * t + 4 * fq + i); st[t][i] = st[t][i] + bt[(!mine || dist < 0) ? 129 : (dist > 128 ? 128 : dist)]; }
        } else {
#pragma unroll
            for (int t = 0; t < 4; ++t)
#pragma unroll
                for (int i = 0; i < 4; ++i) st[t][i] = mine ? st[t][i] + farb : -INFINITY;
        }
    }
};
struct BrWin {
    const bf16* K; const bf16* V; size_t pitch; int jb, cur, qpos, fq; const LAS float* bt;
    __device__ __forceinline__ bool first(int& j) { j = jb; return jb <= cur; }
    __device__ __forceinline__ bool next(int& j) { ++jb; j = jb; return jb <= cur; }
    __device__ __forceinline__ const bf16* kp(int j) const { return K + (long)j * 64 * 64; }
    __device__ __forceinline__ const bf16* vp(int j) const { return V + (long)j * 4096; }
    __device__ __forceinline__ void mask(f32x4 (&st)[4], int j) const {
#pragma unroll
        for (int t = 0; t < 4; ++t)
#pragma unroll
            for (int i = 0; i < 4; ++i) { const int dist = qpos - (64 * j + 16 * t + 4 * fq + i); st[t][i] = st[t][i] + bt[(unsigned)dist >= 512u ? 129 : (dist > 128 ? 128 : dist)]; }
    }
};

__device__ __forceinline__ void nsa_tile(CArgs& A, int l, bool smp, int bs, int g, int tq, LAS float* wl, const LAS float* BT, int lane) {
    asm volatile("" : "+v"(lane));
    const int fr = lane & 15, fq = lane >> 4, tl = fr >> 2, rr = fr & 3;
    const int qpos0 = smp ? PAST : 4 * tq, row0 = smp ? MP + bs * DS : bs * SEQ + qpos0;
    const int qpos = qpos0 + tl, cur = qpos0 >> 6, h = g * 4 + rr;
    const size_t sbase = smp ? (size_t)MP + bs * 2112 : (size_t)bs * SEQ;
    const long wbase = smp ? (long)MP + bs * WSTR - (PAST - 512) : (long)bs * SEQ;
    const size_t cbase = smp ? (size_t)1024 + bs * 128 : (size_t)bs * 512;
    const bf16* KS = (const bf16*)(A.ws + WS_KS) + l * KS_L + (size_t)g * TOTS * 64; const bf16* VTS = (const bf16*)(A.ws + WS_VTS) + l * KS_L + (size_t)g * 64 * TOTS;
    const bf16* KW = (const bf16*)(A.ws + WS_KW) + l * KW_L + (size_t)g * TOTWP * 64; const bf16* VTW = (const bf16*)(A.ws + WS_VTW) + l * KW_L + (size_t)g * 64 * TOTWP;
    const bf16* KC = (const bf16*)(A.ws + WS_KC) + l * KC_L + (size_t)g * NCB * 64 + cbase * 64; const bf16* VCT = (const bf16*)(A.ws + WS_VCT) + l * KC_L + (size_t)g * 64 * NCB + (cbase >> 6) * 4096;
    const LAS float* bt = BT + h * 132;
    const float farb = bt[128];
    bf16x8 q[2];
    {   const bf16* qp = (const bf16*)(A.ws + WS_NQ) + (size_t)(row0 + tl) * 512 + g * 256 + rr * 64 + 8 * fq;
        q[0] = *(const bf16x8*)qp; q[1] = *(const bf16x8*)(qp + 32); }
    const float* gt = (const float*)(A.ws + WS_GATE) + (size_t)(row0 + tl) * 32 + 8 + h * 3;
    const float gc = sigmoidf_(gt[0]), gs = sigmoidf_(gt[1]), gwn = sigmoidf_(gt[2]);
    f32x4 out[4];
#pragma unroll
    for (int dt = 0; dt < 4; ++dt) out[dt] = (f32x4){0.f, 0.f, 0.f, 0.f};
    LAS float* impA = wl;
    LAS float* impB = wl + 544;
    for (int i = lane; i < 1088; i += 64) wl[i] = 0.f;
    LDS_WAIT();

    {
        const int ncv_max = qpos0 + 3 >= 31 ? ((qpos0 + 3 - 31) >> 4) + 1 : 0, nb64 = (ncv_max + 63) >> 6;
        float m = -1.0e30f, ls = 0.f;
        {
            for (int ib = 0; ib < nb64; ++ib) {
                KV cur; k_load(cur, KC + (size_t)ib * 64 * 64, fr, fq);
                f32x4 st[4]; qk_frag(cur, q, st);
                float bm = -INFINITY;
#pragma unroll
                for (int t = 0; t < 4; ++t)
#pragma unroll
                    for (int i = 0; i < 4; ++i) { const int n = 64 * ib + 16 * t + 4 * fq + i; const int dist = qpos - 16 * n - 31;
                        const float s = st[t][i] + bt[dist < 0 ? 129 : (dist > 128 ? 128 : dist)]; st[t][i] = s; bm = fmaxf(bm, s); }
                bm = xfq_max(bm);
                const float mn = fmaxf(m, bm); ls *= __builtin_amdgcn_exp2f(m - mn); m = mn;
#pragma unroll
                for (int t = 0; t < 4; ++t)
#pragma unroll
                    for (int i = 0; i < 4; ++i) ls += __builtin_amdgcn_exp2f(st[t][i] - mn);
            }
        }
        ls = xfq_sum(ls);
        const float inv = ls > 0.f ? 1.f / ls : 0.f;
        f32x4 o[4];
#pragma unroll
        for (int dt = 0; dt < 4; ++dt) o[dt] = (f32x4){0.f, 0.f, 0.f, 0.f};
        {
            for (int ib = 0; ib < nb64; ++ib) {
                KV cur; k_load(cur, KC + (size_t)ib * 64 * 64, fr, fq); v_load(cur, VCT + (size_t)ib * 4096, 64, fr, fq);
                f32x4 st[4]; qk_frag(cur, q, st);
#pragma unroll
                for (int t = 0; t < 4; ++t) {
#pragma unroll
                    for (int i = 0; i < 4; ++i) { const int n = 64 * ib + 16 * t + 4 * fq + i; const int dist = qpos - 16 * n - 31;
                        st[t][i] = __builtin_amdgcn_exp2f(st[t][i] + bt[dist < 0 ? 129 : (dist > 128 ? 128 : dist)] - m) * inv; }
                    const float s4 = quad_sum((st[t][0] + st[t][1]) + (st[t][2] + st[t][3])), s3 = quad_sum(st[t][3]);
                    const int j0 = 16 * ib + 4 * t + fq;
                    if (rr == 0) { impA[tl * 136 + j0] = s4; impB[tl * 136 + j0 + 1] = s3; }
                }
                pv_frag(cur, st, o);
            }
        }
#pragma unroll
        for (int dt = 0; dt < 4; ++dt) out[dt] = out[dt] + o[dt] * gc;
    }
    LDS_WAIT();
    unsigned long long s0[4], s1[4];
#pragma unroll
    for (int t = 0; t < 4; ++t) topk_sel(impA[t * 136 + lane] + impB[t * 136 + lane], impA[t * 136 + 64 + lane] + impB[t * 136 + 64 + lane], cur, lane, s0[t], s1[t]);
    {
        float m = -1.0e30f, ls = 0.f; f32x4 o[4];
#pragma unroll
        for (int dt = 0; dt < 4; ++dt) o[dt] = (f32x4){0.f, 0.f, 0.f, 0.f};
        BrSel br{KS + sbase * 64, VTS + (sbase >> 6) * 4096, (size_t)64, (s0[0] | s0[1]) | (s0[2] | s0[3]), (s1[0] | s1[1]) | (s1[2] | s1[3]),
                 tl == 0 ? s0[0] : (tl == 1 ? s0[1] : (tl == 2 ? s0[2] : s0[3])), tl == 0 ? s1[0] : (tl == 1 ? s1[1] : (tl == 2 ? s1[2] : s1[3])), cur, qpos, fq, bt, farb};
        run_branch(br, q, fr, fq, o, m, ls);
        ls = xfq_sum(ls);
        const float w = ls > 0.f ? gs / ls : 0.f;
#pragma unroll
        for (int dt = 0; dt < 4; ++dt) out[dt] = out[dt] + o[dt] * w;
    }
    {
        float m = -1.0e30f, ls = 0.f; f32x4 o[4];
#pragma unroll
        for (int dt = 0; dt < 4; ++dt) o[dt] = (f32x4){0.f, 0.f, 0.f, 0.f};
        const int lo_blk = smp ? (PAST - 512) >> 6 : 0; int jb = (qpos0 - 511) >> 6; if (jb < lo_blk) jb = lo_blk;
        BrWin br{KW + wbase * 64, VTW + (wbase >> 6) * 4096, (size_t)64, jb, cur, qpos, fq, bt};
        run_branch(br, q, fr, fq, o, m, ls);
        ls = xfq_sum(ls);
        const float w = ls > 0.f ? gwn / ls : 0.f;
#pragma unroll
        for (int dt = 0; dt < 4; ++dt) out[dt] = out[dt] + o[dt] * w;
    }
    bf16* mp = (bf16*)(A.ws + WS_MIX) + (size_t)(row0 + tl) * D + 512 + h * 64 + 4 * fq;
#pragma unroll
    for (int dt = 0; dt < 4; ++dt) { v2u w; w.x = pk2(out[dt][0], out[dt][1]); w.y = pk2(out[dt][2], out[dt][3]); *(v2u*)(mp + 16 * dt) = w; }
}
__device__ __forceinline__ void phase_nsa(CArgs& A, int l, LAS float* wl, const LAS float* BT, int lane, int wave) {
    const int G = gridDim.x, bx = blockIdx.x;
    const bool xmap = (G & 7) == 0;
    const int x = bx & 7, nw = (G >> 3) * NWAVES, ww = (bx >> 3) * NWAVES + wave;
    const int gwv = bx * NWAVES + wave, ngw = G * NWAVES;
    for (int it = 0;; ++it) {
        bool smp; int bs, g, tq;
        if (xmap) {
            const int np = ww < 512 ? 2 * ((512 - ww + nw - 1) / nw) : 0;
            if (it < np) { const int i = ww + nw * (it >> 1), tq2 = (it & 1) ? 1023 - i : i; smp = false; bs = x >> 2; g = (x >> 1) & 1; tq = 2 * tq2 + (x & 1); }
            else { const int t = ww * 8 + x + 8 * nw * (it - np); if (t >= 2 * DB) break; smp = true; bs = t >> 1; g = t & 1; tq = 0; }
        } else {
            const int t = gwv + ngw * it; if (t >= 4 * 2048 + 2 * DB) break;
            if (t < 4 * 2048) { smp = false; bs = t >> 12; g = (t >> 11) & 1; tq = t & 2047; } else { smp = true; bs = (t - 4 * 2048) >> 1; g = t & 1; tq = 0; }
        }
        nsa_tile(A, l, smp, bs, g, tq, wl, BT, lane);
    }
}

__device__ __forceinline__ void phase_m2x(CArgs& A, int l, LAS unsigned char* lds, int tid) {
    LAS float* buf = (LAS float*)lds;
    LAS float* wl = (LAS float*)(lds + 1024);
    LAS float* red = (LAS float*)(lds + 2048);
    LAS bf16* kt = (LAS bf16*)(lds + 8192);
    LAS bf16* vt = (LAS bf16*)(lds + 8192 + 34816);
    const bf16* QKVO = (const bf16*)(A.ws + WS_QKVO);
    const int lane = tid & 63, wave = tid >> 6, fr = lane & 15, fq = lane >> 4;
    for (int unit = blockIdx.x; unit < NUNIT; unit += gridDim.x) {
        const int b = unit >> 7, h = (unit >> 5) & 3, c = unit & 31, r0 = b * SEQ + c * LCH;
        float ig = 0.f, lf = 0.f;
        if (tid < 256) ml_gates(A, l, r0 + tid, h, ig, lf);
        const float F = scan_sum256(lf, buf, tid);
        __syncthreads();
        if (tid == 255) buf[16] = F;
        __syncthreads();
        const float Fend = buf[16];
        const float gl = tid < 256 ? Fend - F + ig : -3.0e38f;
        const float mw = wave_max(gl);
        if (lane == 0) buf[20 + wave] = mw;
        __syncthreads();
        const float mloc = fmaxf(fmaxf(buf[20], buf[21]), fmaxf(buf[22], buf[23]));
        if (tid < 256) wl[tid] = __expf(gl - mloc);
        if (tid == 0) { float* ch = (float*)(A.ws + WS_CHS) + unit * 4; ch[0] = Fend; ch[1] = mloc; }
        f32x4 acc[8];
#pragma unroll
        for (int kt_ = 0; kt_ < 8; ++kt_) acc[kt_] = (f32x4){0.f, 0.f, 0.f, 0.f};
        float dnp = 0.f;
        for (int half = 0; half < 2; ++half) {
            __syncthreads();
            for (int i = tid; i < 4096; i += NTHR) { const int which = i >> 11, oc = (i >> 7) & 15, s = i & 127;
                const v4u x = *(const v4u*)(QKVO + (size_t)(r0 + 128 * half + s) * 2048 + (which ? 1024 : 512) + h * HD + 8 * oc);
                LAS bf16* dst = (which ? vt : kt) + (8 * oc) * 136 + s;
                dst[0] = (bf16)x.x; dst[136] = (bf16)(x.x >> 16); dst[272] = (bf16)x.y; dst[408] = (bf16)(x.y >> 16); dst[544] = (bf16)x.z; dst[680] = (bf16)(x.z >> 16); dst[816] = (bf16)x.w; dst[952] = (bf16)(x.w >> 16); }
            __syncthreads();
#pragma unroll
            for (int ks = 0; ks < 4; ++ks) {
                const int s0 = 32 * ks + 8 * fq;
                const v4u xv = *(const LAS v4u*)(vt + (16 * wave + fr) * 136 + s0);
                const f32x4 w0 = *(const LAS f32x4*)(wl + 128 * half + s0), w1 = *(const LAS f32x4*)(wl + 128 * half + s0 + 4);
                v4u av; av.x = pk2(bflo(xv.x) * w0[0], bfhi(xv.x) * w0[1]); av.y = pk2(bflo(xv.y) * w0[2], bfhi(xv.y) * w0[3]); av.z = pk2(bflo(xv.z) * w1[0], bfhi(xv.z) * w1[1]); av.w = pk2(bflo(xv.w) * w1[2], bfhi(xv.w) * w1[3]);
                const bf16x8 af = __builtin_bit_cast(bf16x8, av);
#pragma unroll
                for (int kt_ = 0; kt_ < 8; ++kt_) { const bf16x8 bfr = *(const LAS bf16x8*)(kt + (16 * kt_ + fr) * 136 + s0); acc[kt_] = MFMA16(af, bfr, acc[kt_]); }
            }
            {   const int k = tid & 127, q = tid >> 7;
#pragma unroll
                for (int e = 0; e < 4; ++e) { const v4u x = *(const LAS v4u*)(kt + k * 136 + 32 * q + 8 * e); const LAS float* w = wl + 128 * half + 32 * q + 8 * e;
                    dnp += bflo(x.x) * w[0] + bfhi(x.x) * w[1] + bflo(x.y) * w[2] + bfhi(x.y) * w[3] + bflo(x.z) * w[4] + bfhi(x.z) * w[5] + bflo(x.w) * w[6] + bfhi(x.w) * w[7]; } }
        }
        float* dct = (float*)(A.ws + WS_DCT) + ((size_t)unit * HD + 16 * wave + 4 * fq) * HD + fr;
#pragma unroll
        for (int kt_ = 0; kt_ < 8; ++kt_)
#pragma unroll
            for (int i = 0; i < 4; ++i) dct[(size_t)i * HD + 16 * kt_] = acc[kt_][i];
        red[(tid >> 7) * 128 + (tid & 127)] = dnp;
        __syncthreads();
        if (tid < HD) ((float*)(A.ws + WS_DN))[unit * HD + tid] = (red[tid] + red[128 + tid]) + (red[256 + tid] + red[384 + tid]);
        __syncthreads();
    }
}

__device__ __forceinline__ void phase_m4x(CArgs& A, int l, LAS unsigned char* lds, int tid) {
    LAS float* buf = (LAS float*)lds;
    LAS float* sa = (LAS float*)(lds + 1024);
    LAS float* smx = sa + 256;
    LAS float* sdec = smx + 256;
    LAS float* sem = sdec + 256;
    LAS bf16* vt = (LAS bf16*)(lds + 8192);
    const bf16* QKVO = (const bf16*)(A.ws + WS_QKVO);
    const int lane = tid & 63, wave = tid >> 6, fr = lane & 15, fq = lane >> 4;
    for (int unit = blockIdx.x; unit < NUNIT; unit += gridDim.x) {
        const int b = unit >> 7, h = (unit >> 5) & 3, c = unit & 31, r0 = b * SEQ + c * LCH;
        float ig = 0.f, lf = 0.f;
        if (tid < 256) ml_gates(A, l, r0 + tid, h, ig, lf);
        const float F = scan_sum256(lf, buf, tid);
        const float a = tid < 256 ? ig - F : -3.0e38f;
        const float cm = scan_max256(a, buf, tid);
        const float m0 = ((const float*)(A.ws + WS_CHS))[unit * 4 + 2];
        if (tid < 256) { const float mx = fmaxf(m0, cm); sa[tid] = a; smx[tid] = mx; sdec[tid] = __expf(m0 - mx); sem[tid] = __expf(-(F + mx)); }
        for (int i = tid; i < 4096; i += NTHR) { const int oc = i >> 8, s = i & 255;
            const v4u x = *(const v4u*)(QKVO + (size_t)(r0 + s) * 2048 + 1024 + h * HD + 8 * oc);
            LAS bf16* dst = vt + (8 * oc) * 264 + s;
            dst[0] = (bf16)x.x; dst[264] = (bf16)(x.x >> 16); dst[528] = (bf16)x.y; dst[792] = (bf16)(x.y >> 16); dst[1056] = (bf16)x.z; dst[1320] = (bf16)(x.z >> 16); dst[1584] = (bf16)x.w; dst[1848] = (bf16)(x.w >> 16); }
        __syncthreads();
        const bf16* ctp = (const bf16*)(A.ws + WS_CTP) + (size_t)unit * HD * HD;
        const float* npv = (const float*)(A.ws + WS_NPV) + unit * HD;
        for (int pass = 0; pass < 2; ++pass) {
            const int sub = pass == 0 ? wave : 15 - wave, t0 = 16 * sub, t = t0 + fr;
            const float mxt = smx[t], dect = sdec[t], emt = sem[t];
            bf16x8 qf[4];
#pragma unroll
            for (int kk = 0; kk < 4; ++kk) qf[kk] = *(const bf16x8*)(QKVO + (size_t)(r0 + t) * 2048 + h * HD + 32 * kk + 8 * fq);
            f32x4 ah[8], ac[8];
#pragma unroll
            for (int v = 0; v < 8; ++v) { ah[v] = (f32x4){0.f, 0.f, 0.f, 0.f}; ac[v] = (f32x4){0.f, 0.f, 0.f, 0.f}; }
            float den = 0.f;
            const int nblk = (t0 + 47) >> 5;
            for (int ib = 0; ib < nblk; ++ib) {
                const int s0 = 32 * ib;
                f32x4 st[2];
#pragma unroll
                for (int j = 0; j < 2; ++j) {
                    f32x4 z = {0.f, 0.f, 0.f, 0.f};
                    const bf16* kp = QKVO + (size_t)(r0 + s0 + 16 * j + fr) * 2048 + 512 + h * HD + 8 * fq;
#pragma unroll
                    for (int kk = 0; kk < 4; ++kk) z = MFMA16(*(const bf16x8*)(kp + 32 * kk), qf[kk], z);
                    const f32x4 a4 = *(const LAS f32x4*)(sa + s0 + 16 * j + 4 * fq);
#pragma unroll
                    for (int i = 0; i < 4; ++i) { const float w = (s0 + 16 * j + 4 * fq + i <= t) ? z[i] * __expf(a4[i] - mxt) : 0.f; z[i] = w; den += w; }
                    st[j] = z;
                }
                v4u pw; pw.x = pk2(st[0][0], st[0][1]); pw.y = pk2(st[0][2], st[0][3]); pw.z = pk2(st[1][0], st[1][1]); pw.w = pk2(st[1][2], st[1][3]);
                const bf16x8 pf = __builtin_bit_cast(bf16x8, pw);
#pragma unroll
                for (int v = 0; v < 8; ++v) { const LAS bf16* vp = vt + (16 * v + fr) * 264 + s0 + 4 * fq;
                    const v2u x = *(const LAS v2u*)vp, y = *(const LAS v2u*)(vp + 16);
                    v4u vw; vw.x = x.x; vw.y = x.y; vw.z = y.x; vw.w = y.y;
                    ah[v] = MFMA16(__builtin_bit_cast(bf16x8, vw), pf, ah[v]); }
            }
            float qn = 0.f;
#pragma unroll
            for (int kk = 0; kk < 4; ++kk) {
                const v4u qx = __builtin_bit_cast(v4u, qf[kk]); const f32x4 n0 = *(const f32x4*)(npv + 32 * kk + 8 * fq), n1 = *(const f32x4*)(npv + 32 * kk + 8 * fq + 4);
                qn += bflo(qx.x) * n0[0] + bfhi(qx.x) * n0[1] + bflo(qx.y) * n0[2] + bfhi(qx.y) * n0[3] + bflo(qx.z) * n1[0] + bfhi(qx.z) * n1[1] + bflo(qx.w) * n1[2] + bfhi(qx.w) * n1[3];
#pragma unroll
                for (int v = 0; v < 8; ++v) ac[v] = MFMA16(*(const bf16x8*)(ctp + (size_t)(16 * v + fr) * HD + 32 * kk + 8 * fq), qf[kk], ac[v]);
            }
            const float dent = xfq_sum(den) + dect * xfq_sum(qn);
            const float rden = 1.f / fmaxf(fabsf(dent), emt);
            float s1 = 0.f;
#pragma unroll
            for (int v = 0; v < 8; ++v) { ah[v] = (ah[v] + ac[v] * dect) * rden; s1 += (ah[v][0] + ah[v][1]) + (ah[v][2] + ah[v][3]); }
            const float mu = xfq_sum(s1) * (1.f / HD);
            float s2 = 0.f;
#pragma unroll
            for (int v = 0; v < 8; ++v) { ah[v] = ah[v] - mu; s2 += (ah[v][0] * ah[v][0] + ah[v][1] * ah[v][1]) + (ah[v][2] * ah[v][2] + ah[v][3] * ah[v][3]); }
            const float rstd = 1.f / sqrtf(xfq_sum(s2) * (1.f / HD) + LN_EPS);
            const bf16* op = QKVO + (size_t)(r0 + t) * 2048 + 1536 + h * HD + 4 * fq;
            bf16* mp = (bf16*)(A.ws + WS_MIX) + (size_t)(r0 + t) * D + h * HD + 4 * fq;
            const float* gp = A.ml_norm_g + l * 512 + h * HD + 4 * fq;
#pragma unroll
            for (int v = 0; v < 8; ++v) { const v2u og = *(const v2u*)(op + 16 * v); const f32x4 gn = *(const f32x4*)(gp + 16 * v);
                v2u w; w.x = pk2(ah[v][0] * rstd * gn[0] * sigmoidf_(bflo(og.x)), ah[v][1] * rstd * gn[1] * sigmoidf_(bfhi(og.x)));
                w.y = pk2(ah[v][2] * rstd * gn[2] * sigmoidf_(bflo(og.y)), ah[v][3] * rstd * gn[3] * sigmoidf_(bfhi(og.y)));
                *(v2u*)(mp + 16 * v) = w; }
        }
        __syncthreads();
    }
}

constexpr int SKP = 72;
constexpr int NG_KB = 0, NG_IMP = 2 * 4 * 64 * SKP * 2, NG_BT = NG_IMP + NWAVES * 1088 * 4, NG_MSK = NG_BT + 8 * 132 * 4, NG_TASK = NG_MSK + NWAVES * 16, NG_JL = NG_TASK + 16, NG_END = NG_JL + 136 * 4;
static_assert(NG_END <= RING_BYTES, "NSA LDS map");
constexpr int CW_NSAQ = 8192;

__device__ __forceinline__ v4u stage_issue(const bf16* src, unsigned pitch, int tid) { const unsigned off = (unsigned)(tid >> 3) * pitch + (unsigned)(tid & 7) * 8u; return *(const v4u*)(src + off); }
__device__ __forceinline__ void stage_commit(LAS bf16* buf, const v4u& r, int tid) { *(LAS v4u*)(buf + (tid >> 3) * SKP + (tid & 7) * 8) = r; }
__device__ __forceinline__ void qk_lds(const LAS bf16* kb, const bf16x8 (&q)[2], int fr, int fq, f32x4 (&st)[4]) {
#pragma unroll
    for (int t = 0; t < 4; ++t) { const LAS bf16* p = kb + (16 * t + fr) * SKP + 8 * fq;
        f32x4 z = {0.f, 0.f, 0.f, 0.f}; z = MFMA16(*(const LAS bf16x8*)p, q[0], z); st[t] = MFMA16(*(const LAS bf16x8*)(p + 32), q[1], z); }
}
__device__ __forceinline__ void pv_lds(const LAS bf16* vb, int fr, int fq, const f32x4 (&st)[4], f32x4 (&o)[4]) {
#pragma unroll
    for (int h = 0; h < 2; ++h) {
        v4u pw; pw.x = pk2(st[2 * h][0], st[2 * h][1]); pw.y = pk2(st[2 * h][2], st[2 * h][3]); pw.z = pk2(st[2 * h + 1][0], st[2 * h + 1][1]); pw.w = pk2(st[2 * h + 1][2], st[2 * h + 1][3]);
        const bf16x8 pf = __builtin_bit_cast(bf16x8, pw);
#pragma unroll
        for (int dt = 0; dt < 4; ++dt) { const LAS bf16* p = vb + (16 * dt + fr) * SKP + 32 * h + 4 * fq;
            const v2u a = *(const LAS v2u*)p, b = *(const LAS v2u*)(p + 16); v4u w; w.x = a.x; w.y = a.y; w.z = b.x; w.w = b.y;
            o[dt] = MFMA16(__builtin_bit_cast(bf16x8, w), pf, o[dt]); }
    }
}
__device__ __forceinline__ void softmax_pv_lds(const LAS bf16* vb, int fr, int fq, f32x4 (&st)[4], float c, f32x4 (&o)[4], float& m, float& ls) {
    float bm = fmaxf(fmaxf(st[0][0], st[0][1]), fmaxf(st[0][2], st[0][3]));
#pragma unroll
    for (int t = 1; t < 4; ++t) bm = fmaxf(bm, fmaxf(fmaxf(st[t][0], st[t][1]), fmaxf(st[t][2], st[t][3])));
    bm = xfq_max(bm + c);
    if (__any(bm > m)) {
        const float mn = fmaxf(m, bm), sc = __builtin_amdgcn_exp2f(m - mn);
        m = mn; ls *= sc;
#pragma unroll
        for (int dt = 0; dt < 4; ++dt) o[dt] = o[dt] * sc;
    }
    const float d = c - m;
#pragma unroll
    for (int t = 0; t < 4; ++t)
#pragma unroll
        for (int i = 0; i < 4; ++i) { const float p = __builtin_amdgcn_exp2f(st[t][i] + d); st[t][i] = p; ls += p; }
    pv_lds(vb, fr, fq, st, o);
}

template <bool HASK, bool HASV, class Addr, class Body>
__device__ __forceinline__ void staged_sweep2(int n, const Addr& ad, Body& body, LAS bf16* sbuf, int tid) {
    if (n <= 0) return;
    constexpr int BLK = 64 * SKP, SET = 4 * BLK;
    {   v4u k0, k1, v0, v1;
        if (HASK) { k0 = ad.k(0, tid); if (1 < n) k1 = ad.k(1, tid); }
        if (HASV) { v0 = ad.v(0, tid); if (1 < n) v1 = ad.v(1, tid); }
        if (HASK) { stage_commit(sbuf, k0, tid); if (1 < n) stage_commit(sbuf + BLK, k1, tid); }
        if (HASV) { stage_commit(sbuf + 2 * BLK, v0, tid); if (1 < n) stage_commit(sbuf + 3 * BLK, v1, tid); } }
    __syncthreads();
    const int nstep = (n + 1) >> 1;
    for (int s = 0; s < nstep; ++s) {
        const int i0 = 2 * s, i2 = i0 + 2, i3 = i0 + 3;
        v4u k0, k1, v0, v1;
        if (i2 < n) { if (HASK) k0 = ad.k(i2, tid); if (HASV) v0 = ad.v(i2, tid); }
        if (i3 < n) { if (HASK) k1 = ad.k(i3, tid); if (HASV) v1 = ad.v(i3, tid); }
        LAS bf16* cur = sbuf + (s & 1) * SET; LAS bf16* nxt = sbuf + ((s & 1) ^ 1) * SET;
        body(i0, cur, cur + 2 * BLK);
        if (i0 + 1 < n) body(i0 + 1, cur + BLK, cur + 3 * BLK);
        if (i2 < n) { if (HASK) stage_commit(nxt, k0, tid); if (HASV) stage_commit(nxt + 2 * BLK, v0, tid); }
        if (i3 < n) { if (HASK) stage_commit(nxt + BLK, k1, tid); if (HASV) stage_commit(nxt + 3 * BLK, v1, tid); }
        __syncthreads();
    }
}
struct AdLin {
    const bf16* K; const bf16* V; unsigned vpitch;
    __device__ __forceinline__ v4u k(int i, int tid) const { return stage_issue(K + (size_t)i * 64 * 64, 64, tid); }
    __device__ __forceinline__ v4u v(int i, int tid) const { return stage_issue(V + (size_t)i * 4096, 64, tid); }
};
struct AdList {
    const bf16* K; const bf16* V; unsigned vpitch; const LAS int* jl;
    __device__ __forceinline__ v4u k(int i, int tid) const { const int j = __builtin_amdgcn_readfirstlane(jl[i]); return stage_issue(K + (size_t)j * 64 * 64, 64, tid); }
    __device__ __forceinline__ v4u v(int i, int tid) const { const int j = __builtin_amdgcn_readfirstlane(jl[i]); return stage_issue(V + (size_t)j * 4096, 64, tid); }
};
struct TileCtx { int fr, fq, qposA, qposB, qpos0, cur; const LAS float* bt; float farb; };
struct KF { bf16x8 k[8]; };
struct VF { v4u v[8]; };
__device__ __forceinline__ void kf_load(KF& f, const LAS bf16* kb, int fr, int fq) {
#pragma unroll
    for (int t = 0; t < 4; ++t) { const LAS bf16* p = kb + (16 * t + fr) * SKP + 8 * fq; f.k[2 * t] = *(const LAS bf16x8*)p; f.k[2 * t + 1] = *(const LAS bf16x8*)(p + 32); }
}
__device__ __forceinline__ void vf_load(VF& f, const LAS bf16* vb, int fr, int fq) {
#pragma unroll
    for (int h = 0; h < 2; ++h)
#pragma unroll
        for (int dt = 0; dt < 4; ++dt) { const LAS bf16* p = vb + (16 * dt + fr) * SKP + 32 * h + 4 * fq;
            const v2u a = *(const LAS v2u*)p, b = *(const LAS v2u*)(p + 16); v4u w; w.x = a.x; w.y = a.y; w.z = b.x; w.w = b.y; f.v[4 * h + dt] = w; }
}
__device__ __forceinline__ void qk2(const KF& f, const bf16x8 (&qa)[2], const bf16x8 (&qb)[2], f32x4 (&sa)[4], f32x4 (&sb)[4]) {
#pragma unroll
    for (int t = 0; t < 4; ++t) { const f32x4 z = {0.f, 0.f, 0.f, 0.f};
        sa[t] = MFMA16(f.k[2 * t + 1], qa[1], MFMA16(f.k[2 * t], qa[0], z)); sb[t] = MFMA16(f.k[2 * t + 1], qb[1], MFMA16(f.k[2 * t], qb[0], z)); }
}
__device__ __forceinline__ void pv2(const VF& f, const f32x4 (&sa)[4], const f32x4 (&sb)[4], f32x4 (&oa)[4], f32x4 (&ob)[4]) {
#pragma unroll
    for (int h = 0; h < 2; ++h) {
        v4u pa, pb;
        pa.x = pk2(sa[2 * h][0], sa[2 * h][1]); pa.y = pk2(sa[2 * h][2], sa[2 * h][3]); pa.z = pk2(sa[2 * h + 1][0], sa[2 * h + 1][1]); pa.w = pk2(sa[2 * h + 1][2], sa[2 * h + 1][3]);
        pb.x = pk2(sb[2 * h][0], sb[2 * h][1]); pb.y = pk2(sb[2 * h][2], sb[2 * h][3]); pb.z = pk2(sb[2 * h + 1][0], sb[2 * h + 1][1]); pb.w = pk2(sb[2 * h + 1][2], sb[2 * h + 1][3]);
        const bf16x8 fa = __builtin_bit_cast(bf16x8, pa), fb = __builtin_bit_cast(bf16x8, pb);
#pragma unroll
        for (int dt = 0; dt < 4; ++dt) { const bf16x8 vv = __builtin_bit_cast(bf16x8, f.v[4 * h + dt]); oa[dt] = MFMA16(vv, fa, oa[dt]); ob[dt] = MFMA16(vv, fb, ob[dt]); }
    }
}
__device__ __forceinline__ float max16(const f32x4 (&st)[4]) {
    float bm = fmaxf(fmaxf(st[0][0], st[0][1]), fmaxf(st[0][2], st[0][3]));
#pragma unroll
    for (int t = 1; t < 4; ++t) bm = fmaxf(bm, fmaxf(fmaxf(st[t][0], st[t][1]), fmaxf(st[t][2], st[t][3])));
    return bm;
}
__device__ __forceinline__ void softmax_pv2(const LAS bf16* vb, int fr, int fq, f32x4 (&sa)[4], f32x4 (&sb)[4], float ca, float cb, f32x4 (&oa)[4], f32x4 (&ob)[4], float (&m)[2], float (&ls)[2]) {
    float ba = max16(sa) + ca, bb = max16(sb) + cb;
    ba = fmaxf(ba, __shfl_xor(ba, 16)); bb = fmaxf(bb, __shfl_xor(bb, 16)); ba = fmaxf(ba, __shfl_xor(ba, 32)); bb = fmaxf(bb, __shfl_xor(bb, 32));
    const float ma = fmaxf(m[0], ba), mb = fmaxf(m[1], bb), xa = __builtin_amdgcn_exp2f(m[0] - ma), xb = __builtin_amdgcn_exp2f(m[1] - mb);
    m[0] = ma; m[1] = mb; ls[0] *= xa; ls[1] *= xb;
#pragma unroll
    for (int dt = 0; dt < 4; ++dt) { oa[dt] = oa[dt] * xa; ob[dt] = ob[dt] * xb; }
    const float da = ca - ma, db = cb - mb;
#pragma unroll
    for (int t = 0; t < 4; ++t)
#pragma unroll
        for (int i = 0; i < 4; ++i) { const float pa = __builtin_amdgcn_exp2f(sa[t][i] + da), pb = __builtin_amdgcn_exp2f(sb[t][i] + db); sa[t][i] = pa; sb[t][i] = pb; ls[0] += pa; ls[1] += pb; }
    VF vf; vf_load(vf, vb, fr, fq);
    pv2(vf, sa, sb, oa, ob);
}
__device__ __forceinline__ void qk1(const KF& f, const bf16x8 (&q)[2], f32x4 (&st)[4]) {
#pragma unroll
    for (int t = 0; t < 4; ++t) { const f32x4 z = {0.f, 0.f, 0.f, 0.f}; st[t] = MFMA16(f.k[2 * t + 1], q[1], MFMA16(f.k[2 * t], q[0], z)); }
}
__device__ __forceinline__ void softmax_pv1(const LAS bf16* vb, int fr, int fq, f32x4 (&st)[4], float c, f32x4 (&o)[4], float& m, float& ls) {
    float bm = max16(st) + c;
    bm = fmaxf(bm, __shfl_xor(bm, 16)); bm = fmaxf(bm, __shfl_xor(bm, 32));
    const float mn = fmaxf(m, bm), x = __builtin_amdgcn_exp2f(m - mn);
    m = mn; ls *= x;
#pragma unroll
    for (int dt = 0; dt < 4; ++dt) o[dt] = o[dt] * x;
    const float d = c - mn;
#pragma unroll
    for (int t = 0; t < 4; ++t)
#pragma unroll
        for (int i = 0; i < 4; ++i) { const float p = __builtin_amdgcn_exp2f(st[t][i] + d); st[t][i] = p; ls += p; }
    pv_lds(vb, fr, fq, st, o);
}
struct BodyCmpStat2 {
    const bf16x8 (&qa)[2]; const bf16x8 (&qb)[2]; const TileCtx& c; float (&ml)[2]; float (&lsl)[2];
    __device__ __forceinline__ void operator()(int ib, const LAS bf16* kb, const LAS bf16*) {
        KF kf; kf_load(kf, kb, c.fr, c.fq);
        f32x4 sa[4], sb[4]; qk2(kf, qa, qb, sa, sb);
        if (c.qpos0 - 16 * (64 * ib + 63) - 31 >= 128) {
#pragma unroll
            for (int t = 0; t < 4; ++t) { sa[t] = sa[t] + c.farb; sb[t] = sb[t] + c.farb; }
        } else {
#pragma unroll
            for (int t = 0; t < 4; ++t)
#pragma unroll
                for (int i = 0; i < 4; ++i) { const int n = 64 * ib + 16 * t + 4 * c.fq + i; const int da = c.qposA - 16 * n - 31, db = c.qposB - 16 * n - 31;
                    sa[t][i] += c.bt[da < 0 ? 129 : (da > 128 ? 128 : da)]; sb[t][i] += c.bt[db < 0 ? 129 : (db > 128 ? 128 : db)]; }
        }
        const float ma = fmaxf(ml[0], max16(sa)), mb = fmaxf(ml[1], max16(sb));
        lsl[0] *= __builtin_amdgcn_exp2f(ml[0] - ma); lsl[1] *= __builtin_amdgcn_exp2f(ml[1] - mb); ml[0] = ma; ml[1] = mb;
#pragma unroll
        for (int t = 0; t < 4; ++t)
#pragma unroll
            for (int i = 0; i < 4; ++i) { lsl[0] += __builtin_amdgcn_exp2f(sa[t][i] - ma); lsl[1] += __builtin_amdgcn_exp2f(sb[t][i] - mb); }
    }
};
struct BodyCmpProb2 {
    const bf16x8 (&qa)[2]; const bf16x8 (&qb)[2]; const TileCtx& c; f32x4 (&oa)[4]; f32x4 (&ob)[4]; float m0, m1, inv0, inv1; LAS float* imp; int tl, rr;
    __device__ __forceinline__ void operator()(int ib, const LAS bf16* kb, const LAS bf16* vb) {
        KF kf; kf_load(kf, kb, c.fr, c.fq);
        f32x4 sa[4], sb[4]; qk2(kf, qa, qb, sa, sb);
        if (c.qpos0 - 16 * (64 * ib + 63) - 31 >= 128) {
            const float da = c.farb - m0, db = c.farb - m1;
#pragma unroll
            for (int t = 0; t < 4; ++t)
#pragma unroll
                for (int i = 0; i < 4; ++i) { sa[t][i] = __builtin_amdgcn_exp2f(sa[t][i] + da) * inv0; sb[t][i] = __builtin_amdgcn_exp2f(sb[t][i] + db) * inv1; }
        } else {
#pragma unroll
            for (int t = 0; t < 4; ++t)
#pragma unroll
                for (int i = 0; i < 4; ++i) { const int n = 64 * ib + 16 * t + 4 * c.fq + i; const int da = c.qposA - 16 * n - 31, db = c.qposB - 16 * n - 31;
                    sa[t][i] = __builtin_amdgcn_exp2f(sa[t][i] + c.bt[da < 0 ? 129 : (da > 128 ? 128 : da)] - m0) * inv0;
                    sb[t][i] = __builtin_amdgcn_exp2f(sb[t][i] + c.bt[db < 0 ? 129 : (db > 128 ? 128 : db)] - m1) * inv1; }
        }
#pragma unroll
        for (int t = 0; t < 4; ++t) {
            const float a4 = quad_sum((sa[t][0] + sa[t][1]) + (sa[t][2] + sa[t][3])), a3 = quad_sum(sa[t][3]), b4 = quad_sum((sb[t][0] + sb[t][1]) + (sb[t][2] + sb[t][3])), b3 = quad_sum(sb[t][3]);
            const int j0 = 16 * ib + 4 * t + c.fq;
            if (rr == 0) { LAS float* ip = imp + tl * 136 + j0;
                __hip_atomic_fetch_add(ip, a4, __ATOMIC_RELAXED, __HIP_MEMORY_SCOPE_WORKGROUP); __hip_atomic_fetch_add(ip + 1, a3, __ATOMIC_RELAXED, __HIP_MEMORY_SCOPE_WORKGROUP);
                __hip_atomic_fetch_add(ip + 4 * 136, b4, __ATOMIC_RELAXED, __HIP_MEMORY_SCOPE_WORKGROUP); __hip_atomic_fetch_add(ip + 4 * 136 + 1, b3, __ATOMIC_RELAXED, __HIP_MEMORY_SCOPE_WORKGROUP); }
        }
        VF vf; vf_load(vf, vb, c.fr, c.fq);
        pv2(vf, sa, sb, oa, ob);
    }
};
struct BodySel2 {
    const bf16x8 (&qa)[2]; const bf16x8 (&qb)[2]; const TileCtx& c; f32x4 (&oa)[4]; f32x4 (&ob)[4]; float (&m)[2]; float (&ls)[2]; const LAS int* jl;
    unsigned long long wu0a, wu1a, wu0b, wu1b, my0a, my1a, my0b, my1b; bool dead;
    __device__ __forceinline__ void operator()(int i, const LAS bf16* kb, const LAS bf16* vb) {
        const int j = __builtin_amdgcn_readfirstlane(jl[i]);
        const bool hasa = j < 64 ? ((wu0a >> j) & 1ull) != 0ull : ((wu1a >> (j - 64)) & 1ull) != 0ull, hasb = j < 64 ? ((wu0b >> j) & 1ull) != 0ull : ((wu1b >> (j - 64)) & 1ull) != 0ull;
        if (!(hasa || hasb)) return;
        const bool minea = !dead && (j < 64 ? ((my0a >> j) & 1ull) != 0ull : ((my1a >> (j - 64)) & 1ull) != 0ull), mineb = !dead && (j < 64 ? ((my0b >> j) & 1ull) != 0ull : ((my1b >> (j - 64)) & 1ull) != 0ull);
        const bool near = j >= c.cur - 2;
        if (hasa && hasb) {
            KF kf; kf_load(kf, kb, c.fr, c.fq);
            f32x4 sa[4], sb[4]; qk2(kf, qa, qb, sa, sb);
            float ca = minea ? c.farb : -INFINITY, cb = mineb ? c.farb : -INFINITY;
            if (near) {
                ca = minea ? 0.f : -INFINITY; cb = mineb ? 0.f : -INFINITY;
#pragma unroll
                for (int t = 0; t < 4; ++t)
#pragma unroll
                    for (int e = 0; e < 4; ++e) { const int key = 64 * j + 16 * t + 4 * c.fq + e; const int da = c.qposA - key, db = c.qposB - key;
                        sa[t][e] += c.bt[da < 0 ? 129 : (da > 128 ? 128 : da)]; sb[t][e] += c.bt[db < 0 ? 129 : (db > 128 ? 128 : db)]; }
            }
            softmax_pv2(vb, c.fr, c.fq, sa, sb, ca, cb, oa, ob, m, ls);
        } else {
            const bool mine = hasa ? minea : mineb; const int qpos = hasa ? c.qposA : c.qposB;
            f32x4 st[4];
            if (hasa) qk_lds(kb, qa, c.fr, c.fq, st); else qk_lds(kb, qb, c.fr, c.fq, st);
            float cc = mine ? c.farb : -INFINITY;
            if (near) {
                cc = mine ? 0.f : -INFINITY;
#pragma unroll
                for (int t = 0; t < 4; ++t)
#pragma unroll
                    for (int e = 0; e < 4; ++e) { const int d1 = qpos - (64 * j + 16 * t + 4 * c.fq + e); st[t][e] += c.bt[d1 < 0 ? 129 : (d1 > 128 ? 128 : d1)]; }
            }
            if (hasa) softmax_pv1(vb, c.fr, c.fq, st, cc, oa, m[0], ls[0]); else softmax_pv1(vb, c.fr, c.fq, st, cc, ob, m[1], ls[1]);
        }
    }
};
struct BodyWin2 {
    const bf16x8 (&qa)[2]; const bf16x8 (&qb)[2]; const TileCtx& c; f32x4 (&oa)[4]; f32x4 (&ob)[4]; float (&m)[2]; float (&ls)[2]; int j0;
    __device__ __forceinline__ void operator()(int i, const LAS bf16* kb, const LAS bf16* vb) {
        const int j = j0 + i;
        if (c.qpos0 + 7 - 64 * j < 0 || c.qpos0 - (64 * j + 63) >= 512) return;
        KF kf; kf_load(kf, kb, c.fr, c.fq);
        f32x4 sa[4], sb[4]; qk2(kf, qa, qb, sa, sb);
        float ca = c.farb, cb = c.farb;
        const bool interior = (c.qpos0 + 7 - 64 * j < 512) && (c.qpos0 - (64 * j + 63) >= 128);
        if (!interior) {
            ca = 0.f; cb = 0.f;
#pragma unroll
            for (int t = 0; t < 4; ++t)
#pragma unroll
                for (int e = 0; e < 4; ++e) { const int key = 64 * j + 16 * t + 4 * c.fq + e; const int da = c.qposA - key, db = c.qposB - key;
                    sa[t][e] += c.bt[(unsigned)da >= 512u ? 129 : (da > 128 ? 128 : da)]; sb[t][e] += c.bt[(unsigned)db >= 512u ? 129 : (db > 128 ? 128 : db)]; }
        }
        softmax_pv2(vb, c.fr, c.fq, sa, sb, ca, cb, oa, ob, m, ls);
    }
};

__device__ __forceinline__ void nsa_group(CArgs& A, int l, int b, int g, int tg, LAS unsigned char* lds, int tid) {
    asm volatile("" : "+v"(tid));
    const int lane = tid & 63, wave = tid >> 6, fr = lane & 15, fq = lane >> 4, tl = fr >> 2, rr = fr & 3;
    LAS bf16* sbuf = (LAS bf16*)(lds + NG_KB);
    LAS float* imp = (LAS float*)(lds + NG_IMP) + wave * 1088; const LAS float* BT = (const LAS float*)(lds + NG_BT);
    LAS unsigned long long* msk = (LAS unsigned long long*)(lds + NG_MSK);
    LAS int* jl = (LAS int*)(lds + NG_JL);
    const int qpos0 = 64 * tg + 8 * wave, cur = tg, row0 = b * SEQ + qpos0, h = g * 4 + rr;
    const LAS float* bt = BT + h * 132;
    const TileCtx cx{fr, fq, qpos0 + tl, qpos0 + 4 + tl, qpos0, cur, bt, bt[128]};
    bf16x8 qa[2], qb[2];
    {   const bf16* qp = (const bf16*)(A.ws + WS_NQ) + (size_t)(row0 + tl) * 512 + g * 256 + rr * 64 + 8 * fq;
        qa[0] = *(const bf16x8*)qp; qa[1] = *(const bf16x8*)(qp + 32); qb[0] = *(const bf16x8*)(qp + 4 * 512); qb[1] = *(const bf16x8*)(qp + 4 * 512 + 32); }
    f32x4 outa[4], outb[4];
    for (int i = lane; i < 1088; i += 64) imp[i] = 0.f;

    {
        const int nb64 = (4 * tg + 3 + 63) >> 6;
        const AdLin ad{(const bf16*)(A.ws + WS_KC) + l * KC_L + (size_t)g * NCB * 64 + (size_t)b * 512 * 64, (const bf16*)(A.ws + WS_VCT) + l * KC_L + (size_t)g * 64 * NCB + (size_t)b * 8 * 4096, 64u};
        float ml[2] = {-1.0e30f, -1.0e30f}, lsl[2] = {0.f, 0.f};
        { BodyCmpStat2 bd{qa, qb, cx, ml, lsl}; staged_sweep2<true, false>(nb64, ad, bd, sbuf, tid); }
        const float m0 = xfq_max(ml[0]), m1 = xfq_max(ml[1]);
        const float l0 = xfq_sum(lsl[0] * __builtin_amdgcn_exp2f(ml[0] - m0)), l1 = xfq_sum(lsl[1] * __builtin_amdgcn_exp2f(ml[1] - m1));
        f32x4 oa[4], ob[4];
#pragma unroll
        for (int dt = 0; dt < 4; ++dt) { oa[dt] = (f32x4){0.f, 0.f, 0.f, 0.f}; ob[dt] = (f32x4){0.f, 0.f, 0.f, 0.f}; }
        { BodyCmpProb2 bd{qa, qb, cx, oa, ob, m0, m1, l0 > 0.f ? 1.f / l0 : 0.f, l1 > 0.f ? 1.f / l1 : 0.f, imp, tl, rr}; staged_sweep2<true, true>(nb64, ad, bd, sbuf, tid); }
        const float* gt = (const float*)(A.ws + WS_GATE) + (size_t)(row0 + tl) * 32 + 8 + h * 3;
        const float ga = sigmoidf_(gt[0]), gb = sigmoidf_(gt[4 * 32]);
#pragma unroll
        for (int dt = 0; dt < 4; ++dt) { outa[dt] = oa[dt] * ga; outb[dt] = ob[dt] * gb; }
    }
    unsigned long long s0[8], s1[8];
#pragma unroll
    for (int t = 0; t < 8; ++t) topk_sel(imp[t * 136 + lane], imp[t * 136 + 64 + lane], cur, lane, s0[t], s1[t]);
    const unsigned long long wu0a = (s0[0] | s0[1]) | (s0[2] | s0[3]), wu1a = (s1[0] | s1[1]) | (s1[2] | s1[3]), wu0b = (s0[4] | s0[5]) | (s0[6] | s0[7]), wu1b = (s1[4] | s1[5]) | (s1[6] | s1[7]);
    const unsigned long long my0a = tl == 0 ? s0[0] : (tl == 1 ? s0[1] : (tl == 2 ? s0[2] : s0[3])), my1a = tl == 0 ? s1[0] : (tl == 1 ? s1[1] : (tl == 2 ? s1[2] : s1[3]));
    const unsigned long long my0b = tl == 0 ? s0[4] : (tl == 1 ? s0[5] : (tl == 2 ? s0[6] : s0[7])), my1b = tl == 0 ? s1[4] : (tl == 1 ? s1[5] : (tl == 2 ? s1[6] : s1[7]));
    if (lane == 0) { msk[2 * wave] = wu0a | wu0b; msk[2 * wave + 1] = wu1a | wu1b; }
    __syncthreads();
    unsigned long long gu0 = 0ull, gu1 = 0ull;
#pragma unroll
    for (int w = 0; w < NWAVES; ++w) { gu0 |= msk[2 * w]; gu1 |= msk[2 * w + 1]; }
    gu0 = __builtin_amdgcn_readfirstlane((unsigned)gu0) | ((unsigned long long)__builtin_amdgcn_readfirstlane((unsigned)(gu0 >> 32)) << 32);
    gu1 = __builtin_amdgcn_readfirstlane((unsigned)gu1) | ((unsigned long long)__builtin_amdgcn_readfirstlane((unsigned)(gu1 >> 32)) << 32);
    const int nsel0 = __popcll(gu0), nsel = nsel0 + __popcll(gu1);
    if (wave == 0) {
        const unsigned long long below = (1ull << lane) - 1ull;
        if ((gu0 >> lane) & 1ull) jl[__popcll(gu0 & below)] = lane;
        if ((gu1 >> lane) & 1ull) jl[nsel0 + __popcll(gu1 & below)] = 64 + lane;
    }
    __syncthreads();
    const float* gt = (const float*)(A.ws + WS_GATE) + (size_t)(row0 + tl) * 32 + 8 + h * 3;
    {
        float m[2] = {-1.0e30f, -1.0e30f}, ls[2] = {0.f, 0.f}; f32x4 oa[4], ob[4];
#pragma unroll
        for (int dt = 0; dt < 4; ++dt) { oa[dt] = (f32x4){0.f, 0.f, 0.f, 0.f}; ob[dt] = (f32x4){0.f, 0.f, 0.f, 0.f}; }
        const AdList ad{(const bf16*)(A.ws + WS_KS) + l * KS_L + (size_t)g * TOTS * 64 + (size_t)b * SEQ * 64, (const bf16*)(A.ws + WS_VTS) + l * KS_L + (size_t)g * 64 * TOTS + (size_t)b * 128 * 4096, 64u, jl};
        { BodySel2 bd{qa, qb, cx, oa, ob, m, ls, jl, wu0a, wu1a, wu0b, wu1b, my0a, my1a, my0b, my1b, false}; staged_sweep2<true, true>(nsel, ad, bd, sbuf, tid);
#if defined(REP_MASK) && ((REP_MASK >> 15) & 1)
          bd.dead = true; staged_sweep2<true, true>(nsel, ad, bd, sbuf, tid);
#endif
        }
        const float la = xfq_sum(ls[0]), lb = xfq_sum(ls[1]);
        const float wa = la > 0.f ? sigmoidf_(gt[1]) / la : 0.f, wb = lb > 0.f ? sigmoidf_(gt[4 * 32 + 1]) / lb : 0.f;
#pragma unroll
        for (int dt = 0; dt < 4; ++dt) { outa[dt] = outa[dt] + oa[dt] * wa; outb[dt] = outb[dt] + ob[dt] * wb; }
    }
    {
        float m[2] = {-1.0e30f, -1.0e30f}, ls[2] = {0.f, 0.f}; f32x4 oa[4], ob[4];
#pragma unroll
        for (int dt = 0; dt < 4; ++dt) { oa[dt] = (f32x4){0.f, 0.f, 0.f, 0.f}; ob[dt] = (f32x4){0.f, 0.f, 0.f, 0.f}; }
        int j0 = (64 * tg - 511) >> 6; if (j0 < 0) j0 = 0;
        const AdLin ad{(const bf16*)(A.ws + WS_KW) + l * KW_L + (size_t)g * TOTWP * 64 + ((size_t)b * SEQ + (size_t)j0 * 64) * 64, (const bf16*)(A.ws + WS_VTW) + l * KW_L + (size_t)g * 64 * TOTWP + ((size_t)b * 128 + j0) * 4096, 64u};
        { BodyWin2 bd{qa, qb, cx, oa, ob, m, ls, j0}; staged_sweep2<true, true>(cur - j0 + 1, ad, bd, sbuf, tid); }
        const float la = xfq_sum(ls[0]), lb = xfq_sum(ls[1]);
        const float wa = la > 0.f ? sigmoidf_(gt[2]) / la : 0.f, wb = lb > 0.f ? sigmoidf_(gt[4 * 32 + 2]) / lb : 0.f;
#pragma unroll
        for (int dt = 0; dt < 4; ++dt) { outa[dt] = outa[dt] + oa[dt] * wa; outb[dt] = outb[dt] + ob[dt] * wb; }
    }
    bf16* mp = (bf16*)(A.ws + WS_MIX) + (size_t)(row0 + tl) * D + 512 + h * 64 + 4 * fq;
#pragma unroll
    for (int dt = 0; dt < 4; ++dt) { v2u w; w.x = pk2(outa[dt][0], outa[dt][1]); w.y = pk2(outa[dt][2], outa[dt][3]); *(v2u*)(mp + 16 * dt) = w;
        v2u w2; w2.x = pk2(outb[dt][0], outb[dt][1]); w2.y = pk2(outb[dt][2], outb[dt][3]); *(v2u*)(mp + 4 * D + 16 * dt) = w2; }
}

__device__ __forceinline__ void phase_nsa2(CArgs& A, int l, int rep, LAS unsigned char* lds, int tid) {
    const int lane = tid & 63, wave = tid >> 6;
    LAS float* btl = (LAS float*)(lds + NG_BT);
    LAS int* tw = (LAS int*)(lds + NG_TASK);
    for (int i = tid; i < 8 * 132; i += NTHR) btl[i] = ((const float*)(A.ws + WS_BT))[i];
    unsigned* qh = (unsigned*)(A.ws + WS_CTL) + CW_NSAQ + (l * 2 + rep) * 5 * 64;
    const int own = (blockIdx.x & 7) >> 1;
    for (int qi = 0; qi < 5; ++qi) {
        const int qsel = qi == 0 ? 4 : (qi == 1 ? own : ((own + qi - 1) & 3));
        const int qlen = qsel == 4 ? 2 * DB / NWAVES : 128;
        for (;;) {
            __syncthreads();
            if (tid == 0) tw[0] = (int)__hip_atomic_fetch_add(qh + qsel * 64, 1u, __ATOMIC_RELAXED, __HIP_MEMORY_SCOPE_AGENT);
            __syncthreads();
            const int t = tw[0];
            if (t >= qlen) break;
            if (qsel < 4) nsa_group(A, l, qsel >> 1, qsel & 1, 127 - t, lds, tid);
            else { const int tt = t * NWAVES + wave; nsa_tile(A, l, true, tt >> 1, tt & 1, 0, (LAS float*)(lds + NG_IMP) + wave * 1088, btl, lane); }
        }
    }
}

constexpr int PH_PER_LAYER = 9, PH_L0 = 3, N_PHASES = PH_L0 + DEPTH * PH_PER_LAYER;
#ifndef REP_MASK
#define REP_MASK 0
#endif
__device__ __forceinline__ int rep_count(int b) { int n = (((REP_MASK) >> b) & 1) + 1; asm volatile("" : "+s"(n)); return n; }
#if REP_MASK
#define REPS(b) _Pragma("unroll 1") for (int rep_ = 0, nrep_ = rep_count(b); rep_ < nrep_; ++rep_)
#else
#define REPS(b) for (int rep_ = 0; rep_ < 1; ++rep_)
#endif
#ifndef MK_PER_PHASE
#define MK_PER_PHASE 0
#endif

__device__ __forceinline__ int fresh_tid(int wave_s) { int lane = __builtin_amdgcn_mbcnt_hi(~0u, __builtin_amdgcn_mbcnt_lo(~0u, 0u)); asm volatile("" : "+v"(lane)); return wave_s * 64 + lane; }
__device__ __forceinline__ CArgs* kargs() { unsigned long long p = (unsigned long long)__builtin_amdgcn_kernarg_segment_ptr(); asm volatile("" : "+s"(p)); return (CArgs*)p; }
#define A (*kargs())
#define IN(k) (lo <= (k) && (k) < hi)
#define SEAM(k) do { if (IN(k) && IN((k) + 1)) xcd_barrier(bar); } while (0)
template <int l>
__device__ __forceinline__ void layer_phases(LAS unsigned char* lds, const XcdBarrier& bar, int wave_s, int G, int NGW, int lo, int hi) {
    unsigned char* ws = A.ws;
    float* const ADA = (float*)(ws + WS_ADA);
    float* const X = (float*)(ws + WS_X);
    bf16* const Z = (bf16*)(ws + WS_Z);
    bf16* const U = (bf16*)(ws + WS_U);
        const int pb_ = PH_L0 + l * PH_PER_LAYER;
        const float* adal = ADA + (size_t)l * NCOND * 6144;
        const float* xa = l == 0 ? A.x_prompt : X; const float* xb = l == 0 ? A.x_sample : X + (size_t)MP * D;
        if (IN(pb_ + 0)) {
            const int tid = fresh_tid(wave_s), lane = tid & 63, wave = __builtin_amdgcn_readfirstlane(tid >> 6), gw = blockIdx.x * NWAVES + wave; (void)lane; (void)gw;
            {
                pg8::Gemm g{U, (const bf16*)(ws + WS_WIN) + (size_t)l * NINP * D, D, D, D};
                pg8::StaticOrder S; S.init(M, NINP, G, (int)blockIdx.x);
                EpiInProj E{(bf16*)(ws + WS_QKVO), (bf16*)(ws + WS_NQ), (float*)(ws + WS_GATE), (float*)(ws + WS_KVR), (bf16*)(ws + WS_XC) + (size_t)l * 4 * XCP * 64, A.out, l};
                REPS(8) pg8::gemm_phase<EpiInProj, pg8::StaticOrder, true, true>(lds, g, S, E, tid);
            }
            if (l == 0) {
                __syncthreads();
                pg8::Gemm g{(const bf16*)(ws + WS_XC), (const bf16*)(ws + WS_W1), 2048, 1024, 2048};
                CmpOrder S{G, (int)blockIdx.x, 0, DEPTH, 4, 64};
                EpiCmpHid E{(bf16*)(ws + WS_HID), (const float*)(ws + WS_B1)};
                REPS(14) pg8::gemm_phase<EpiCmpHid, CmpOrder, true, true>(lds, g, S, E, tid);
            }
        }
        SEAM(pb_ + 0);
        if (IN(pb_ + 1)) {
            const int tid = fresh_tid(wave_s), lane = tid & 63, wave = __builtin_amdgcn_readfirstlane(tid >> 6), gw = blockIdx.x * NWAVES + wave; (void)lane; (void)gw;
            {
                SgCmpHid E{(bf16*)(ws + WS_HID) + (size_t)l * 4 * NCB * 256, (const float*)(ws + WS_B1) + l * 2 * 256};
                REPS(12) small_gemm(((const bf16*)(ws + WS_XC)) + (size_t)l * 4 * XCP * 64, (size_t)XCP * 64, 1024, ((const bf16*)(ws + WS_W1)) + (size_t)l * 2 * 256 * 2048, (size_t)256 * 2048, 2048, 2048, 4, 1024, 256, E, lds, tid);
            }
            REPS(1) { phase_m2x(A, l, lds, tid);
            __syncthreads();
            prep_layer_images(A, l, lds, gw, NGW, lane, wave); __syncthreads(); }
            if (l == 0) phase_cmp2(A, 0, DEPTH, 1024, NCB - 1024, gw, NGW, lane);
        }
        SEAM(pb_ + 1);
        if (IN(pb_ + 2)) {
            const int tid = fresh_tid(wave_s), lane = tid & 63, wave = __builtin_amdgcn_readfirstlane(tid >> 6), gw = blockIdx.x * NWAVES + wave; (void)lane; (void)gw;
            REPS(2) phase_m3(A, l, tid);
            phase_cmp2(A, l, 1, 0, 1024, gw, NGW, lane);
        }
        SEAM(pb_ + 2);
        if (IN(pb_ + 3)) {
            const int tid = fresh_tid(wave_s), lane = tid & 63, wave = __builtin_amdgcn_readfirstlane(tid >> 6), gw = blockIdx.x * NWAVES + wave; (void)lane; (void)gw;
            REPS(3) { phase_m4x(A, l, lds, tid);
            __syncthreads(); }
            REPS(4) { phase_mls(A, l, lds, tid);
            __syncthreads(); }
            REPS(5) phase_nsa2(A, l, rep_, lds, tid);
        }
        SEAM(pb_ + 3);
        if (IN(pb_ + 4)) {
            const int tid = fresh_tid(wave_s), lane = tid & 63, wave = __builtin_amdgcn_readfirstlane(tid >> 6), gw = blockIdx.x * NWAVES + wave; (void)lane; (void)gw;
            pg8::Gemm g{(const bf16*)(ws + WS_MIX), (const bf16*)(ws + WS_WOUT) + (size_t)l * D * D, D, D, D};
            pg8::StaticOrder S; S.init(MP, D, G, (int)blockIdx.x);
            EpiResid E{xa, xb, adal + 2048, Z};
            REPS(9) pg8::gemm_phase<EpiResid, pg8::StaticOrder, true, true>(lds, g, S, E, tid);
            REPS(13) { SgResid E2{xb, adal + 2048, Z}; small_gemm(((const bf16*)(ws + WS_MIX)) + (size_t)MP * D, 0, D, (const bf16*)(ws + WS_WOUT) + (size_t)l * D * D, 0, D, D, 1, MS, D, E2, lds, tid); }
        }
        SEAM(pb_ + 4);
        if (IN(pb_ + 5)) {
            const int tid = fresh_tid(wave_s), lane = tid & 63, wave = __builtin_amdgcn_readfirstlane(tid >> 6), gw = blockIdx.x * NWAVES + wave; (void)lane; (void)gw;
            REPS(6) for (int r = gw; r < M; r += NGW) {
                const float* ad = adal + (size_t)cond_of_row(r) * 6144;
                ln_row(Z + (size_t)r * D, A.ln_g + (size_t)(l * 2 + 0) * D, A.ln_b + (size_t)(l * 2 + 0) * D, X + (size_t)r * D, ad + 3072, ad + 4096, U + (size_t)r * D, lane);
            }
        }
        SEAM(pb_ + 5);
        if (IN(pb_ + 6)) {
            const int tid = fresh_tid(wave_s), lane = tid & 63, wave = __builtin_amdgcn_readfirstlane(tid >> 6), gw = blockIdx.x * NWAVES + wave; (void)lane; (void)gw;
            pg8::Gemm g{U, (const bf16*)(ws + WS_WUP) + (size_t)l * FF * D, D, D, D};
            pg8::StaticOrder S; S.init(MP, FF, G, (int)blockIdx.x);
            EpiRelu2 E{(bf16*)(ws + WS_H)};
            REPS(10) pg8::gemm_phase<EpiRelu2, pg8::StaticOrder, true, true>(lds, g, S, E, tid);
            REPS(13) { SgRelu2 E2{(bf16*)(ws + WS_H)}; small_gemm(U + (size_t)MP * D, 0, D, (const bf16*)(ws + WS_WUP) + (size_t)l * FF * D, 0, D, D, 1, MS, FF, E2, lds, tid); }
        }
        SEAM(pb_ + 6);
        if (IN(pb_ + 7)) {
            const int tid = fresh_tid(wave_s), lane = tid & 63, wave = __builtin_amdgcn_readfirstlane(tid >> 6), gw = blockIdx.x * NWAVES + wave; (void)lane; (void)gw;
            pg8::Gemm g{(const bf16*)(ws + WS_H), (const bf16*)(ws + WS_WDN) + (size_t)l * D * FF, FF, FF, FF};
            pg8::StaticOrder S; S.init(MP, D, G, (int)blockIdx.x);
            EpiResid E{X, X + (size_t)MP * D, adal + 5120, Z};
            REPS(11) pg8::gemm_phase<EpiResid, pg8::StaticOrder, true, true>(lds, g, S, E, tid);
            REPS(13) { SgResid E2{X + (size_t)MP * D, adal + 5120, Z}; small_gemm(((const bf16*)(ws + WS_H)) + (size_t)MP * FF, 0, FF, (const bf16*)(ws + WS_WDN) + (size_t)l * D * FF, 0, FF, FF, 1, MS, D, E2, lds, tid); }
        }
        SEAM(pb_ + 7);
        if (IN(pb_ + 8)) {
            const int tid = fresh_tid(wave_s), lane = tid & 63, wave = __builtin_amdgcn_readfirstlane(tid >> 6), gw = blockIdx.x * NWAVES + wave; (void)lane; (void)gw;
            const bool last = l == DEPTH - 1;
            REPS(6) for (int r = gw; r < M; r += NGW) {
                const float* ad = adal + (size_t)NCOND * 6144 + (size_t)cond_of_row(r) * 6144;
                float* xo = last ? (r < MP ? A.out + O_YP + (size_t)r * D : A.out + O_YS + (size_t)(r - MP) * D) : X + (size_t)r * D;
                ln_row(Z + (size_t)r * D, A.ln_g + (size_t)(l * 2 + 1) * D, A.ln_b + (size_t)(l * 2 + 1) * D, xo, ad, ad + 1024, last ? (bf16*)nullptr : U + (size_t)r * D, lane);
            }
        }
        SEAM(pb_ + 8);
    }
__global__ void __launch_bounds__(NTHR, 2) fwd_kernel(Args A_unused) {
    extern __shared__ __attribute__((aligned(16))) unsigned char lds_raw[];
    LAS unsigned char* lds = (LAS unsigned char*)lds_raw;
    const int G = gridDim.x, NGW = G * NWAVES, wave_s = __builtin_amdgcn_readfirstlane(threadIdx.x >> 6);
    unsigned char* ws = A.ws;
    for (int u = threadIdx.x; u < (LDS_BYTES - LDSCTL_OFF) / 4; u += NTHR) ((LAS unsigned*)(lds + LDSCTL_OFF))[u] = 0u;
    __syncthreads();
    XcdBarrier bar; bar.bar = (unsigned*)(ws + WS_CTL) + CW_BAR; bar.x = 0; bar.st = nullptr;
    if (!MK_PER_PHASE) bar = xcd_barrier_post((unsigned*)(ws + WS_CTL) + CW_BAR, (volatile LAS unsigned*)(lds + MISC_OFF) + 8);
    const int lo = A.ph_lo, hi = A.ph_hi;

    float* const ADA = (float*)(ws + WS_ADA);
    float* const X = (float*)(ws + WS_X);
    bf16* const Z = (bf16*)(ws + WS_Z);
    bf16* const U = (bf16*)(ws + WS_U);

    if (IN(0)) { const int tid = fresh_tid(wave_s), lane = tid & 63, wave = __builtin_amdgcn_readfirstlane(tid >> 6), gw = blockIdx.x * NWAVES + wave;
        REPS(7) { phase_ada(A, lds, tid); } __syncthreads();
        REPS(0) { phase_p0a(A, lds, gw, NGW, lane, wave); prep_cache_images(A, lds, gw, NGW, lane, wave); } }
    SEAM(0);
    if (IN(2)) {
        const int tid = fresh_tid(wave_s), lane = tid & 63, wave = __builtin_amdgcn_readfirstlane(tid >> 6), gw = blockIdx.x * NWAVES + wave;
        b1_reduce(A, tid);
        for (int r = gw; r < M; r += NGW) {
            const float* ad = ADA + (size_t)cond_of_row(r) * 6144;
            mod_row(r < MP ? A.x_prompt + (size_t)r * D : A.x_sample + (size_t)(r - MP) * D, ad, ad + 1024, U + (size_t)r * D, lane);
        }
    }
    SEAM(2);

    layer_phases<0>(lds, bar, wave_s, G, NGW, lo, hi);
    layer_phases<1>(lds, bar, wave_s, G, NGW, lo, hi);
    static_assert(DEPTH == 2, "two layers");
#undef IN
#undef SEAM
#undef A
}

extern "C" void kernel_launch(void* const* d_in, const int* in_sizes, int n_in, void* d_out, int out_size, void* d_ws, size_t ws_size, hipStream_t stream) {
    static int grid = 0;
    if (grid == 0) {
        if (n_in != 25 || (size_t)out_size != O_END || ws_size < WS_END) { fprintf(stderr, "kernel_launch: unexpected shapes: n_in %d out %d (want %zu) ws %zu (want >= %zu)\n", n_in, out_size, (size_t)O_END, ws_size, (size_t)WS_END); grid = -1; return; }
        int dev = 0, cus = 0, per_cu = 0;
        if (hipGetDevice(&dev) != hipSuccess || hipDeviceGetAttribute(&cus, hipDeviceAttributeMultiprocessorCount, dev) != hipSuccess) { grid = -1; return; }
        if (hipFuncSetAttribute((const void*)fwd_kernel, hipFuncAttributeMaxDynamicSharedMemorySize, LDS_BYTES) != hipSuccess) { fprintf(stderr, "kernel_launch: hipFuncSetAttribute failed\n"); grid = -1; return; }
        if (hipOccupancyMaxActiveBlocksPerMultiprocessor(&per_cu, (const void*)fwd_kernel, NTHR, LDS_BYTES) != hipSuccess || per_cu < 1) fprintf(stderr, "kernel_launch: occupancy query reports %d blocks per CU\n", per_cu);
        (void)hipGetLastError();
        grid = cus;
    }
    if (grid < 0) return;
    (void)hipMemsetAsync((char*)d_ws + WS_CTL, 0, CTL_ZERO_BYTES, stream);
    Args a{};
    a.x_prompt = (const float*)d_in[0]; a.x_sample = (const float*)d_in[1]; a.cache_cmp = (const float*)d_in[2]; a.cache_slc = (const float*)d_in[3]; a.cache_win = (const float*)d_in[4];
    a.st_C = (const float*)d_in[5]; a.st_n = (const float*)d_in[6]; a.st_m = (const float*)d_in[7]; a.page_table = (const int*)d_in[8]; a.c_prompt = (const float*)d_in[9]; a.c_sample = (const float*)d_in[10];
    a.w_ada = (const float*)d_in[11]; a.b_ada = (const float*)d_in[12]; a.w_in = (const float*)d_in[13]; a.b_gate = (const float*)d_in[14]; a.ml_norm_g = (const float*)d_in[15]; a.cmp_pe = (const float*)d_in[16];
    a.cmp_w1 = (const float*)d_in[17]; a.cmp_w2 = (const float*)d_in[18]; a.rel_bias = (const float*)d_in[19]; a.w_out = (const float*)d_in[20]; a.ln_g = (const float*)d_in[21]; a.ln_b = (const float*)d_in[22];
    a.w_up = (const float*)d_in[23]; a.w_down = (const float*)d_in[24];
    a.out = (float*)d_out; a.ws = (unsigned char*)d_ws;
#if MK_PER_PHASE
    for (int ph = 0; ph < N_PHASES; ++ph) { a.ph_lo = ph; a.ph_hi = ph + 1; hipLaunchKernelGGL(fwd_kernel, dim3(grid), dim3(NTHR), LDS_BYTES, stream, a); }
#else
    a.ph_lo = 0; a.ph_hi = N_PHASES;
    hipLaunchKernelGGL(fwd_kernel, dim3(grid), dim3(NTHR), LDS_BYTES, stream, a);
#endif
    const hipError_t le = hipPeekAtLastError();
    if (le != hipSuccess) fprintf(stderr, "kernel_launch: launch failed: %s\n", hipGetErrorName(le));
}
```

Baseline: 3.211 ms.

## Use direct-to-LDS async loads with 7-slot ring for NSA sweeps, plus probe hooks

```diff
diff --git a/kernel.hip b/kernel.hip
--- a/kernel.hip
+++ b/kernel.hip
@@ -219,7 +219,7 @@
 typedef float f32x2 __attribute__((ext_vector_type(2)));
 
 __device__ __forceinline__ unsigned f2bf(float f) { unsigned u = __builtin_bit_cast(unsigned, f); return (u + 0x7fffu + ((u >> 16) & 1u)) >> 16; }
-__device__ __forceinline__ unsigned pk2(float lo, float hi) { return f2bf(lo) | (f2bf(hi) << 16); }
+__device__ __forceinline__ unsigned pk2(float lo, float hi) { unsigned r; asm("v_cvt_pk_bf16_f32 %0, %1, %2" : "=v"(r) : "v"(lo), "v"(hi)); return r; }
 __device__ __forceinline__ float bflo(unsigned u) { return __builtin_bit_cast(float, u << 16); }
 __device__ __forceinline__ float bfhi(unsigned u) { return __builtin_bit_cast(float, u & 0xffff0000u); }
 __device__ __forceinline__ float bf2f(bf16 h) { return __builtin_bit_cast(float, (unsigned)h << 16); }
@@ -309,9 +309,9 @@
     const float* w_ada; const float* b_ada; const float* w_in; const float* b_gate; const float* ml_norm_g; const float* cmp_pe;
     const float* cmp_w1; const float* cmp_w2; const float* rel_bias; const float* w_out; const float* ln_g; const float* ln_b;
     const float* w_up; const float* w_down;
-    float* out; unsigned char* ws; int ph_lo, ph_hi;
+    float* out; unsigned char* ws; int ph_lo, ph_hi, bar_region, pad_;
 };
-static_assert(sizeof(Args) == 27 * 8 + 8, "Args has no padding");
+static_assert(sizeof(Args) == 27 * 8 + 16, "Args has no padding");
 typedef const __attribute__((address_space(4))) Args CArgs;
 
 __device__ __forceinline__ int cond_of_row(int r) { return r < MP ? (r >> 13) : BATCH + ((r - MP) >> 2); }
@@ -848,23 +848,40 @@
             sc[28] = __expf(Fs[3] + m0 - mlast); sc[29] = mlast;
         }
         __syncthreads();
-        if (tid < 16) { const int t = tid >> 2, s = tid & 3; float w = 0.f;
-            if (s <= t) { float d = 0.f; for (int k = 0; k < HD; ++k) d += sq[t * HD + k] * sq[512 + s * HD + k]; w = d * __expf(sc[8 + s] - sc[12 + t]); }
-            sw[tid] = w; }
-        else if (tid < 20) { const int t = tid - 16; const float* n0 = A.st_n + (size_t)sidx * HD; float d = 0.f; for (int k = 0; k < HD; ++k) d += sq[t * HD + k] * n0[k]; sc[32 + t] = d; }
+        {
+            const int lane = tid & 63, wv_ = tid >> 6;
+            const float* n0 = A.st_n + (size_t)sidx * HD;
+#pragma unroll
+            for (int j = 0; j < 3; ++j) {
+                const int p = wv_ * 3 + j;
+                if (p < 20) {
+                    const int t = p < 16 ? p >> 2 : p - 16, s = p & 3;
+                    const float x0 = sq[t * HD + lane], x1 = sq[t * HD + 64 + lane];
+                    const float y0 = p < 16 ? sq[512 + s * HD + lane] : n0[lane], y1 = p < 16 ? sq[512 + s * HD + 64 + lane] : n0[64 + lane];
+                    const float d = wave_sum(x0 * y0 + x1 * y1);
+                    if (lane == 0) { if (p < 16) sw[p] = s <= t ? d * __expf(sc[8 + s] - sc[12 + t]) : 0.f; else sc[32 + t] = d; }
+                }
+            }
+        }
         __syncthreads();
         {
             const int v = tid & 127, kq = tid >> 7;
-            const float* C0 = A.st_C + (size_t)sidx * HD * HD; float* Co = A.out + O_CS + (size_t)sidx * HD * HD;
+            const float* C0 = A.st_C + (size_t)sidx * HD * HD + (size_t)kq * 32 * HD + v; float* Co = A.out + O_CS + (size_t)sidx * HD * HD + (size_t)kq * 32 * HD + v;
             const float cd = sc[28];
             float wv[4]; float qc[4] = {0.f, 0.f, 0.f, 0.f};
 #pragma unroll
             for (int t = 0; t < 4; ++t) wv[t] = sc[24 + t] * sq[1024 + t * HD + v];
-            for (int kk = 0; kk < 32; ++kk) { const int k = kq * 32 + kk; const float c0 = C0[(size_t)k * HD + v];
-                float cn = cd * c0;
-#pragma unroll
-                for (int t = 0; t < 4; ++t) { qc[t] += sq[t * HD + k] * c0; cn += wv[t] * sq[512 + t * HD + k]; }
-                Co[(size_t)k * HD + v] = cn; }
+#pragma unroll
+            for (int k8 = 0; k8 < 32; k8 += 8) {
+                float c0[8];
+#pragma unroll
+                for (int i = 0; i < 8; ++i) c0[i] = C0[(size_t)(k8 + i) * HD];
+#pragma unroll
+                for (int i = 0; i < 8; ++i) { const int k = kq * 32 + k8 + i; float cn = cd * c0[i];
+#pragma unroll
+                    for (int t = 0; t < 4; ++t) { qc[t] += sq[t * HD + k] * c0[i]; cn += wv[t] * sq[512 + t * HD + k]; }
+                    Co[(size_t)(k8 + i) * HD] = cn; }
+            }
 #pragma unroll
             for (int t = 0; t < 4; ++t) part[(kq * 4 + t) * HD + v] = qc[t];
         }
@@ -903,6 +920,7 @@
 }
 
 typedef short bf16x8c __attribute__((ext_vector_type(8)));
+template <bool FROMY>
 __device__ __forceinline__ void phase_cmp2(CArgs& A, int l0, int nl, int r_lo, int nrows, int gw, int NGW, int lane) {
     const int fr = lane & 15, fq = lane >> 4, ntile = nrows / 16;
     for (int task = gw; task < nl * 4 * ntile; task += NGW) {
@@ -914,7 +932,17 @@
         for (int dt = 0; dt < 4; ++dt) acc[dt] = (f32x4){0.f, 0.f, 0.f, 0.f};
 #pragma unroll
         for (int ks = 0; ks < 8; ++ks) {
-            const bf16x8c hf = *(const bf16x8c*)(hp + 32 * ks);
+            bf16x8c hf;
+            if (FROMY) {
+                const bf16* yp = (const bf16*)(A.ws + WS_HID) + ((size_t)(l * 4 + sg) * NCB + R0 + fr) * 512 + 32 * ks + 8 * fq;
+                const v4u yt = *(const v4u*)yp, yb = *(const v4u*)(yp + 512 + 256);
+                const float* bp = (const float*)(A.ws + WS_B1) + (l * 2 + s) * 256 + 32 * ks + 8 * fq;
+                const f32x4 b0 = *(const f32x4*)bp, b1 = *(const f32x4*)(bp + 4);
+                v4u hw;
+                hw.x = pk2(gelu_tanh(bflo(yt.x) + bflo(yb.x) + b0[0]), gelu_tanh(bfhi(yt.x) + bfhi(yb.x) + b0[1])); hw.y = pk2(gelu_tanh(bflo(yt.y) + bflo(yb.y) + b0[2]), gelu_tanh(bfhi(yt.y) + bfhi(yb.y) + b0[3]));
+                hw.z = pk2(gelu_tanh(bflo(yt.z) + bflo(yb.z) + b1[0]), gelu_tanh(bfhi(yt.z) + bfhi(yb.z) + b1[1])); hw.w = pk2(gelu_tanh(bflo(yt.w) + bflo(yb.w) + b1[2]), gelu_tanh(bfhi(yt.w) + bfhi(yb.w) + b1[3]));
+                hf = __builtin_bit_cast(bf16x8c, hw);
+            } else hf = *(const bf16x8c*)(hp + 32 * ks);
 #pragma unroll
             for (int dt = 0; dt < 4; ++dt) { const bf16x8c wf = *(const bf16x8c*)(wp + (size_t)dt * 16 * 256 + 32 * ks);
                 acc[dt] = s == 0 ? __builtin_amdgcn_mfma_f32_16x16x32_bf16(wf, hf, acc[dt], 0, 0, 0) : __builtin_amdgcn_mfma_f32_16x16x32_bf16(hf, wf, acc[dt], 0, 0, 0); }
@@ -1400,26 +1428,35 @@
     }
 }
 
-constexpr int SKP = 72;
-constexpr int NG_KB = 0, NG_IMP = 2 * 4 * 64 * SKP * 2, NG_BT = NG_IMP + NWAVES * 1088 * 4, NG_MSK = NG_BT + 8 * 132 * 4, NG_TASK = NG_MSK + NWAVES * 16, NG_JL = NG_TASK + 16, NG_END = NG_JL + 136 * 4;
-static_assert(NG_END <= RING_BYTES, "NSA LDS map");
-constexpr int CW_NSAQ = 8192;
-
-__device__ __forceinline__ v4u stage_issue(const bf16* src, unsigned pitch, int tid) { const unsigned off = (unsigned)(tid >> 3) * pitch + (unsigned)(tid & 7) * 8u; return *(const v4u*)(src + off); }
-__device__ __forceinline__ void stage_commit(LAS bf16* buf, const v4u& r, int tid) { *(LAS v4u*)(buf + (tid >> 3) * SKP + (tid & 7) * 8) = r; }
+constexpr int SLOT = 8192;
+constexpr int NG_KB = 0, NG_IMP = 4 * SLOT * 2, NG_RING_END = 7 * SLOT * 2, NG_BT = NG_RING_END, NG_MSK = NG_BT + 8 * 132 * 4, NG_TASK = NG_MSK + NWAVES * 16, NG_JL = NG_TASK + 16, NG_END = NG_JL + 136 * 4;
+static_assert(NG_IMP + NWAVES * 1088 * 4 <= NG_RING_END && NG_END <= RING_BYTES, "NSA LDS map");
+constexpr int CW_NSAQ = 16384;
+
+__device__ __forceinline__ void dma_k(const bf16* Kblk, LAS bf16* slot, int wave, int lane) {
+    const int row = 8 * wave + (lane >> 3), c = (lane & 7) ^ ((row >> 1) & 7);
+    __builtin_amdgcn_global_load_lds((const unsigned*)(Kblk + row * 64 + c * 8), (LAS unsigned*)(slot + wave * 512), 16, 0, 0);
+}
+__device__ __forceinline__ void dma_v(const bf16* Vblk, LAS bf16* slot, int wave, int lane) {
+    const int row = 8 * wave + (lane >> 3), c = (lane & 7) ^ ((row >> 1) & 7);
+    __builtin_amdgcn_global_load_lds((const unsigned*)(Vblk + row * 64 + c * 8), (LAS unsigned*)(slot + 4096 + wave * 512), 16, 0, 0);
+}
 __device__ __forceinline__ void qk_lds(const LAS bf16* kb, const bf16x8 (&q)[2], int fr, int fq, f32x4 (&st)[4]) {
-#pragma unroll
-    for (int t = 0; t < 4; ++t) { const LAS bf16* p = kb + (16 * t + fr) * SKP + 8 * fq;
-        f32x4 z = {0.f, 0.f, 0.f, 0.f}; z = MFMA16(*(const LAS bf16x8*)p, q[0], z); st[t] = MFMA16(*(const LAS bf16x8*)(p + 32), q[1], z); }
+    const int sw = (fr >> 1) & 7;
+#pragma unroll
+    for (int t = 0; t < 4; ++t) { const LAS bf16* p = kb + (16 * t + fr) * 64;
+        f32x4 z = {0.f, 0.f, 0.f, 0.f}; z = MFMA16(*(const LAS bf16x8*)(p + ((fq ^ sw) << 3)), q[0], z); st[t] = MFMA16(*(const LAS bf16x8*)(p + (((4 + fq) ^ sw) << 3)), q[1], z); }
 }
 __device__ __forceinline__ void pv_lds(const LAS bf16* vb, int fr, int fq, const f32x4 (&st)[4], f32x4 (&o)[4]) {
+    const int sw = (fr >> 1) & 7, sub = 4 * (fq & 1);
 #pragma unroll
     for (int h = 0; h < 2; ++h) {
         v4u pw; pw.x = pk2(st[2 * h][0], st[2 * h][1]); pw.y = pk2(st[2 * h][2], st[2 * h][3]); pw.z = pk2(st[2 * h + 1][0], st[2 * h + 1][1]); pw.w = pk2(st[2 * h + 1][2], st[2 * h + 1][3]);
         const bf16x8 pf = __builtin_bit_cast(bf16x8, pw);
-#pragma unroll
-        for (int dt = 0; dt < 4; ++dt) { const LAS bf16* p = vb + (16 * dt + fr) * SKP + 32 * h + 4 * fq;
-            const v2u a = *(const LAS v2u*)p, b = *(const LAS v2u*)(p + 16); v4u w; w.x = a.x; w.y = a.y; w.z = b.x; w.w = b.y;
+        const int c0 = 4 * h + (fq >> 1);
+#pragma unroll
+        for (int dt = 0; dt < 4; ++dt) { const LAS bf16* p = vb + (16 * dt + fr) * 64 + sub;
+            const v2u a = *(const LAS v2u*)(p + ((c0 ^ sw) << 3)), b = *(const LAS v2u*)(p + (((c0 + 2) ^ sw) << 3)); v4u w; w.x = a.x; w.y = a.y; w.z = b.x; w.w = b.y;
             o[dt] = MFMA16(__builtin_bit_cast(bf16x8, w), pf, o[dt]); }
     }
 }
@@ -1442,53 +1479,55 @@
     pv_lds(vb, fr, fq, st, o);
 }
 
-template <bool HASK, bool HASV, class Addr, class Body>
-__device__ __forceinline__ void staged_sweep2(int n, const Addr& ad, Body& body, LAS bf16* sbuf, int tid) {
+template <int RS, bool HASV, class Addr, class Body>
+__device__ __forceinline__ void staged_sweep2(int n, const Addr& ad, Body& body, LAS bf16* ring, int tid) {
     if (n <= 0) return;
-    constexpr int BLK = 64 * SKP, SET = 4 * BLK;
-    {   v4u k0, k1, v0, v1;
-        if (HASK) { k0 = ad.k(0, tid); if (1 < n) k1 = ad.k(1, tid); }
-        if (HASV) { v0 = ad.v(0, tid); if (1 < n) v1 = ad.v(1, tid); }
-        if (HASK) { stage_commit(sbuf, k0, tid); if (1 < n) stage_commit(sbuf + BLK, k1, tid); }
-        if (HASV) { stage_commit(sbuf + 2 * BLK, v0, tid); if (1 < n) stage_commit(sbuf + 3 * BLK, v1, tid); } }
-    __syncthreads();
+    const int lane = tid & 63, wave = tid >> 6;
+    constexpr int DPB = HASV ? 2 : 1;
+#pragma unroll 1
+    for (int i = 0; i < RS - 2 && i < n; ++i) { dma_k(ad.k(i), ring + i * SLOT, wave, lane); if (HASV) dma_v(ad.v(i), ring + i * SLOT, wave, lane); }
     const int nstep = (n + 1) >> 1;
+#pragma unroll 1
     for (int s = 0; s < nstep; ++s) {
-        const int i0 = 2 * s, i2 = i0 + 2, i3 = i0 + 3;
-        v4u k0, k1, v0, v1;
-        if (i2 < n) { if (HASK) k0 = ad.k(i2, tid); if (HASV) v0 = ad.v(i2, tid); }
-        if (i3 < n) { if (HASK) k1 = ad.k(i3, tid); if (HASV) v1 = ad.v(i3, tid); }
-        LAS bf16* cur = sbuf + (s & 1) * SET; LAS bf16* nxt = sbuf + ((s & 1) ^ 1) * SET;
-        body(i0, cur, cur + 2 * BLK);
-        if (i0 + 1 < n) body(i0 + 1, cur + BLK, cur + 3 * BLK);
-        if (i2 < n) { if (HASK) stage_commit(nxt, k0, tid); if (HASV) stage_commit(nxt + 2 * BLK, v0, tid); }
-        if (i3 < n) { if (HASK) stage_commit(nxt + BLK, k1, tid); if (HASV) stage_commit(nxt + 3 * BLK, v1, tid); }
-        __syncthreads();
-    }
+        const int i0 = 2 * s;
+        if (i0 + RS - 2 <= n) { if (RS == 7) asm volatile("s_waitcnt vmcnt(%0) lgkmcnt(0)\n\ts_barrier" :: "n"((RS - 4) * DPB) : "memory"); else asm volatile("s_waitcnt vmcnt(0) lgkmcnt(0)\n\ts_barrier" ::: "memory"); }
+        else asm volatile("s_waitcnt vmcnt(0) lgkmcnt(0)\n\ts_barrier" ::: "memory");
+        {   const int j0 = i0 + RS - 2, j1 = j0 + 1;
+            if (j0 < n) { dma_k(ad.k(j0), ring + (j0 % RS) * SLOT, wave, lane); if (HASV) dma_v(ad.v(j0), ring + (j0 % RS) * SLOT, wave, lane); }
+            if (j1 < n) { dma_k(ad.k(j1), ring + (j1 % RS) * SLOT, wave, lane); if (HASV) dma_v(ad.v(j1), ring + (j1 % RS) * SLOT, wave, lane); } }
+        const LAS bf16* b0 = ring + (i0 % RS) * SLOT;
+        body(i0, b0, b0 + 4096);
+        if (i0 + 1 < n) { const LAS bf16* b1 = ring + ((i0 + 1) % RS) * SLOT; body(i0 + 1, b1, b1 + 4096); }
+    }
+    asm volatile("s_waitcnt vmcnt(0) lgkmcnt(0)\n\ts_barrier" ::: "memory");
 }
 struct AdLin {
-    const bf16* K; const bf16* V; unsigned vpitch;
-    __device__ __forceinline__ v4u k(int i, int tid) const { return stage_issue(K + (size_t)i * 64 * 64, 64, tid); }
-    __device__ __forceinline__ v4u v(int i, int tid) const { return stage_issue(V + (size_t)i * 4096, 64, tid); }
+    const bf16* K; const bf16* V;
+    __device__ __forceinline__ const bf16* k(int i) const { return K + (size_t)i * 4096; }
+    __device__ __forceinline__ const bf16* v(int i) const { return V + (size_t)i * 4096; }
 };
 struct AdList {
-    const bf16* K; const bf16* V; unsigned vpitch; const LAS int* jl;
-    __device__ __forceinline__ v4u k(int i, int tid) const { const int j = __builtin_amdgcn_readfirstlane(jl[i]); return stage_issue(K + (size_t)j * 64 * 64, 64, tid); }
-    __device__ __forceinline__ v4u v(int i, int tid) const { const int j = __builtin_amdgcn_readfirstlane(jl[i]); return stage_issue(V + (size_t)j * 4096, 64, tid); }
+    const bf16* K; const bf16* V; const LAS int* jl;
+    __device__ __forceinline__ const bf16* k(int i) const { const int j = __builtin_amdgcn_readfirstlane(jl[i]); return K + (size_t)j * 4096; }
+    __device__ __forceinline__ const bf16* v(int i) const { const int j = __builtin_amdgcn_readfirstlane(jl[i]); return V + (size_t)j * 4096; }
 };
 struct TileCtx { int fr, fq, qposA, qposB, qpos0, cur; const LAS float* bt; float farb; };
 struct KF { bf16x8 k[8]; };
 struct VF { v4u v[8]; };
 __device__ __forceinline__ void kf_load(KF& f, const LAS bf16* kb, int fr, int fq) {
-#pragma unroll
-    for (int t = 0; t < 4; ++t) { const LAS bf16* p = kb + (16 * t + fr) * SKP + 8 * fq; f.k[2 * t] = *(const LAS bf16x8*)p; f.k[2 * t + 1] = *(const LAS bf16x8*)(p + 32); }
+    const int sw = (fr >> 1) & 7;
+#pragma unroll
+    for (int t = 0; t < 4; ++t) { const LAS bf16* p = kb + (16 * t + fr) * 64; f.k[2 * t] = *(const LAS bf16x8*)(p + ((fq ^ sw) << 3)); f.k[2 * t + 1] = *(const LAS bf16x8*)(p + (((4 + fq) ^ sw) << 3)); }
 }
 __device__ __forceinline__ void vf_load(VF& f, const LAS bf16* vb, int fr, int fq) {
-#pragma unroll
-    for (int h = 0; h < 2; ++h)
-#pragma unroll
-        for (int dt = 0; dt < 4; ++dt) { const LAS bf16* p = vb + (16 * dt + fr) * SKP + 32 * h + 4 * fq;
-            const v2u a = *(const LAS v2u*)p, b = *(const LAS v2u*)(p + 16); v4u w; w.x = a.x; w.y = a.y; w.z = b.x; w.w = b.y; f.v[4 * h + dt] = w; }
+    const int sw = (fr >> 1) & 7, sub = 4 * (fq & 1);
+#pragma unroll
+    for (int h = 0; h < 2; ++h) {
+        const int c0 = 4 * h + (fq >> 1);
+#pragma unroll
+        for (int dt = 0; dt < 4; ++dt) { const LAS bf16* p = vb + (16 * dt + fr) * 64 + sub;
+            const v2u a = *(const LAS v2u*)(p + ((c0 ^ sw) << 3)), b = *(const LAS v2u*)(p + (((c0 + 2) ^ sw) << 3)); v4u w; w.x = a.x; w.y = a.y; w.z = b.x; w.w = b.y; f.v[4 * h + dt] = w; }
+    }
 }
 __device__ __forceinline__ void qk2(const KF& f, const bf16x8 (&qa)[2], const bf16x8 (&qb)[2], f32x4 (&sa)[4], f32x4 (&sb)[4]) {
 #pragma unroll
@@ -1514,7 +1553,7 @@
 }
 __device__ __forceinline__ void softmax_pv2(const LAS bf16* vb, int fr, int fq, f32x4 (&sa)[4], f32x4 (&sb)[4], float ca, float cb, f32x4 (&oa)[4], f32x4 (&ob)[4], float (&m)[2], float (&ls)[2]) {
     float ba = max16(sa) + ca, bb = max16(sb) + cb;
-    ba = fmaxf(ba, __shfl_xor(ba, 16)); bb = fmaxf(bb, __shfl_xor(bb, 16)); ba = fmaxf(ba, __shfl_xor(ba, 32)); bb = fmaxf(bb, __shfl_xor(bb, 32));
+    ba = xfq_max(ba); bb = xfq_max(bb);
     const float ma = fmaxf(m[0], ba), mb = fmaxf(m[1], bb), xa = __builtin_amdgcn_exp2f(m[0] - ma), xb = __builtin_amdgcn_exp2f(m[1] - mb);
     m[0] = ma; m[1] = mb; ls[0] *= xa; ls[1] *= xb;
 #pragma unroll
@@ -1533,7 +1572,7 @@
 }
 __device__ __forceinline__ void softmax_pv1(const LAS bf16* vb, int fr, int fq, f32x4 (&st)[4], float c, f32x4 (&o)[4], float& m, float& ls) {
     float bm = max16(st) + c;
-    bm = fmaxf(bm, __shfl_xor(bm, 16)); bm = fmaxf(bm, __shfl_xor(bm, 32));
+    bm = xfq_max(bm);
     const float mn = fmaxf(m, bm), x = __builtin_amdgcn_exp2f(m - mn);
     m = mn; ls *= x;
 #pragma unroll
@@ -1658,10 +1697,10 @@
     }
 };
 
-__device__ __forceinline__ void nsa_group(CArgs& A, int l, int b, int g, int tg, LAS unsigned char* lds, int tid) {
+__device__ __forceinline__ void nsa_group(CArgs& A, int l, int b, int g, int tg, int dbg, LAS unsigned char* lds, int tid) {
     asm volatile("" : "+v"(tid));
     const int lane = tid & 63, wave = tid >> 6, fr = lane & 15, fq = lane >> 4, tl = fr >> 2, rr = fr & 3;
-    LAS bf16* sbuf = (LAS bf16*)(lds + NG_KB);
+    LAS bf16* ring = (LAS bf16*)(lds + NG_KB);
     LAS float* imp = (LAS float*)(lds + NG_IMP) + wave * 1088; const LAS float* BT = (const LAS float*)(lds + NG_BT);
     LAS unsigned long long* msk = (LAS unsigned long long*)(lds + NG_MSK);
     LAS int* jl = (LAS int*)(lds + NG_JL);
@@ -1676,15 +1715,15 @@
 
     {
         const int nb64 = (4 * tg + 3 + 63) >> 6;
-        const AdLin ad{(const bf16*)(A.ws + WS_KC) + l * KC_L + (size_t)g * NCB * 64 + (size_t)b * 512 * 64, (const bf16*)(A.ws + WS_VCT) + l * KC_L + (size_t)g * 64 * NCB + (size_t)b * 8 * 4096, 64u};
+        const AdLin ad{(const bf16*)(A.ws + WS_KC) + l * KC_L + (size_t)g * NCB * 64 + (size_t)b * 512 * 64, (const bf16*)(A.ws + WS_VCT) + l * KC_L + (size_t)g * 64 * NCB + (size_t)b * 8 * 4096};
         float ml[2] = {-1.0e30f, -1.0e30f}, lsl[2] = {0.f, 0.f};
-        { BodyCmpStat2 bd{qa, qb, cx, ml, lsl}; staged_sweep2<true, false>(nb64, ad, bd, sbuf, tid); }
+        { BodyCmpStat2 bd{qa, qb, cx, ml, lsl}; staged_sweep2<4, false>(nb64, ad, bd, ring, tid); }
         const float m0 = xfq_max(ml[0]), m1 = xfq_max(ml[1]);
         const float l0 = xfq_sum(lsl[0] * __builtin_amdgcn_exp2f(ml[0] - m0)), l1 = xfq_sum(lsl[1] * __builtin_amdgcn_exp2f(ml[1] - m1));
         f32x4 oa[4], ob[4];
 #pragma unroll
         for (int dt = 0; dt < 4; ++dt) { oa[dt] = (f32x4){0.f, 0.f, 0.f, 0.f}; ob[dt] = (f32x4){0.f, 0.f, 0.f, 0.f}; }
-        { BodyCmpProb2 bd{qa, qb, cx, oa, ob, m0, m1, l0 > 0.f ? 1.f / l0 : 0.f, l1 > 0.f ? 1.f / l1 : 0.f, imp, tl, rr}; staged_sweep2<true, true>(nb64, ad, bd, sbuf, tid); }
+        { BodyCmpProb2 bd{qa, qb, cx, oa, ob, m0, m1, l0 > 0.f ? 1.f / l0 : 0.f, l1 > 0.f ? 1.f / l1 : 0.f, imp, tl, rr}; staged_sweep2<4, true>(nb64, ad, bd, ring, tid); }
         const float* gt = (const float*)(A.ws + WS_GATE) + (size_t)(row0 + tl) * 32 + 8 + h * 3;
         const float ga = sigmoidf_(gt[0]), gb = sigmoidf_(gt[4 * 32]);
 #pragma unroll
@@ -1711,14 +1750,14 @@
     }
     __syncthreads();
     const float* gt = (const float*)(A.ws + WS_GATE) + (size_t)(row0 + tl) * 32 + 8 + h * 3;
-    {
+    if (!(dbg & 32)) {
         float m[2] = {-1.0e30f, -1.0e30f}, ls[2] = {0.f, 0.f}; f32x4 oa[4], ob[4];
 #pragma unroll
         for (int dt = 0; dt < 4; ++dt) { oa[dt] = (f32x4){0.f, 0.f, 0.f, 0.f}; ob[dt] = (f32x4){0.f, 0.f, 0.f, 0.f}; }
-        const AdList ad{(const bf16*)(A.ws + WS_KS) + l * KS_L + (size_t)g * TOTS * 64 + (size_t)b * SEQ * 64, (const bf16*)(A.ws + WS_VTS) + l * KS_L + (size_t)g * 64 * TOTS + (size_t)b * 128 * 4096, 64u, jl};
-        { BodySel2 bd{qa, qb, cx, oa, ob, m, ls, jl, wu0a, wu1a, wu0b, wu1b, my0a, my1a, my0b, my1b, false}; staged_sweep2<true, true>(nsel, ad, bd, sbuf, tid);
+        const AdList ad{(const bf16*)(A.ws + WS_KS) + l * KS_L + (size_t)g * TOTS * 64 + (size_t)b * SEQ * 64, (const bf16*)(A.ws + WS_VTS) + l * KS_L + (size_t)g * 64 * TOTS + (size_t)b * 128 * 4096, jl};
+        { BodySel2 bd{qa, qb, cx, oa, ob, m, ls, jl, wu0a, wu1a, wu0b, wu1b, my0a, my1a, my0b, my1b, false}; staged_sweep2<7, true>(nsel, ad, bd, ring, tid);
 #if defined(REP_MASK) && ((REP_MASK >> 15) & 1)
-          bd.dead = true; staged_sweep2<true, true>(nsel, ad, bd, sbuf, tid);
+          bd.dead = true; staged_sweep2<7, true>(nsel, ad, bd, ring, tid);
 #endif
         }
         const float la = xfq_sum(ls[0]), lb = xfq_sum(ls[1]);
@@ -1726,25 +1765,25 @@
 #pragma unroll
         for (int dt = 0; dt < 4; ++dt) { outa[dt] = outa[dt] + oa[dt] * wa; outb[dt] = outb[dt] + ob[dt] * wb; }
     }
-    {
+    if (!(dbg & 64)) {
         float m[2] = {-1.0e30f, -1.0e30f}, ls[2] = {0.f, 0.f}; f32x4 oa[4], ob[4];
 #pragma unroll
         for (int dt = 0; dt < 4; ++dt) { oa[dt] = (f32x4){0.f, 0.f, 0.f, 0.f}; ob[dt] = (f32x4){0.f, 0.f, 0.f, 0.f}; }
         int j0 = (64 * tg - 511) >> 6; if (j0 < 0) j0 = 0;
-        const AdLin ad{(const bf16*)(A.ws + WS_KW) + l * KW_L + (size_t)g * TOTWP * 64 + ((size_t)b * SEQ + (size_t)j0 * 64) * 64, (const bf16*)(A.ws + WS_VTW) + l * KW_L + (size_t)g * 64 * TOTWP + ((size_t)b * 128 + j0) * 4096, 64u};
-        { BodyWin2 bd{qa, qb, cx, oa, ob, m, ls, j0}; staged_sweep2<true, true>(cur - j0 + 1, ad, bd, sbuf, tid); }
+        const AdLin ad{(const bf16*)(A.ws + WS_KW) + l * KW_L + (size_t)g * TOTWP * 64 + ((size_t)b * SEQ + (size_t)j0 * 64) * 64, (const bf16*)(A.ws + WS_VTW) + l * KW_L + (size_t)g * 64 * TOTWP + ((size_t)b * 128 + j0) * 4096};
+        { BodyWin2 bd{qa, qb, cx, oa, ob, m, ls, j0}; staged_sweep2<7, true>(cur - j0 + 1, ad, bd, ring, tid); }
         const float la = xfq_sum(ls[0]), lb = xfq_sum(ls[1]);
         const float wa = la > 0.f ? sigmoidf_(gt[2]) / la : 0.f, wb = lb > 0.f ? sigmoidf_(gt[4 * 32 + 2]) / lb : 0.f;
 #pragma unroll
         for (int dt = 0; dt < 4; ++dt) { outa[dt] = outa[dt] + oa[dt] * wa; outb[dt] = outb[dt] + ob[dt] * wb; }
     }
-    bf16* mp = (bf16*)(A.ws + WS_MIX) + (size_t)(row0 + tl) * D + 512 + h * 64 + 4 * fq;
+    bf16* mp = (bf16*)(A.ws + (dbg ? WS_HRAW : WS_MIX)) + (size_t)(row0 + tl) * D + 512 + h * 64 + 4 * fq;
 #pragma unroll
     for (int dt = 0; dt < 4; ++dt) { v2u w; w.x = pk2(outa[dt][0], outa[dt][1]); w.y = pk2(outa[dt][2], outa[dt][3]); *(v2u*)(mp + 16 * dt) = w;
         v2u w2; w2.x = pk2(outb[dt][0], outb[dt][1]); w2.y = pk2(outb[dt][2], outb[dt][3]); *(v2u*)(mp + 4 * D + 16 * dt) = w2; }
 }
 
-__device__ __forceinline__ void phase_nsa2(CArgs& A, int l, int rep, LAS unsigned char* lds, int tid) {
+__device__ __forceinline__ void phase_nsa2(CArgs& A, int l, int rep, int sub, LAS unsigned char* lds, int tid) {
     const int lane = tid & 63, wave = tid >> 6;
     LAS float* btl = (LAS float*)(lds + NG_BT);
     LAS int* tw = (LAS int*)(lds + NG_TASK);
@@ -1753,14 +1792,14 @@
     const int own = (blockIdx.x & 7) >> 1;
     for (int qi = 0; qi < 5; ++qi) {
         const int qsel = qi == 0 ? 4 : (qi == 1 ? own : ((own + qi - 1) & 3));
-        const int qlen = qsel == 4 ? 2 * DB / NWAVES : 128;
+        const int qlen = qsel == 4 ? ((sub & 8) ? 2 * DB / NWAVES : 0) : ((sub & 4) ? 128 : 0);
         for (;;) {
             __syncthreads();
             if (tid == 0) tw[0] = (int)__hip_atomic_fetch_add(qh + qsel * 64, 1u, __ATOMIC_RELAXED, __HIP_MEMORY_SCOPE_AGENT);
             __syncthreads();
             const int t = tw[0];
             if (t >= qlen) break;
-            if (qsel < 4) nsa_group(A, l, qsel >> 1, qsel & 1, 127 - t, lds, tid);
+            if (qsel < 4) nsa_group(A, l, qsel >> 1, qsel & 1, 127 - t, A.bar_region == 1 ? (sub & ~15) : 0, lds, tid);
             else { const int tt = t * NWAVES + wave; nsa_tile(A, l, true, tt >> 1, tt & 1, 0, (LAS float*)(lds + NG_IMP) + wave * 1088, btl, lane); }
         }
     }
@@ -1821,22 +1860,24 @@
             REPS(1) { phase_m2x(A, l, lds, tid);
             __syncthreads();
             prep_layer_images(A, l, lds, gw, NGW, lane, wave); __syncthreads(); }
-            if (l == 0) phase_cmp2(A, 0, DEPTH, 1024, NCB - 1024, gw, NGW, lane);
+            if (l == 0) phase_cmp2<false>(A, 0, DEPTH, 1024, NCB - 1024, gw, NGW, lane);
         }
         SEAM(pb_ + 1);
         if (IN(pb_ + 2)) {
             const int tid = fresh_tid(wave_s), lane = tid & 63, wave = __builtin_amdgcn_readfirstlane(tid >> 6), gw = blockIdx.x * NWAVES + wave; (void)lane; (void)gw;
             REPS(2) phase_m3(A, l, tid);
-            phase_cmp2(A, l, 1, 0, 1024, gw, NGW, lane);
+            phase_cmp2<false>(A, l, 1, 0, 1024, gw, NGW, lane);
         }
         SEAM(pb_ + 2);
         if (IN(pb_ + 3)) {
             const int tid = fresh_tid(wave_s), lane = tid & 63, wave = __builtin_amdgcn_readfirstlane(tid >> 6), gw = blockIdx.x * NWAVES + wave; (void)lane; (void)gw;
-            REPS(3) { phase_m4x(A, l, lds, tid);
+            const int sub = A.pad_;
+            if (sub & 1) REPS(3) { phase_m4x(A, l, lds, tid);
             __syncthreads(); }
-            REPS(4) { phase_mls(A, l, lds, tid);
+            if (sub & 2) REPS(4) { phase_mls(A, l, lds, tid);
             __syncthreads(); }
-            REPS(5) phase_nsa2(A, l, rep_, lds, tid);
+            if (sub & 12)
+            REPS(5) phase_nsa2(A, l, rep_ + (A.bar_region == 1 ? 1 : 0), sub, lds, tid);
         }
         SEAM(pb_ + 3);
         if (IN(pb_ + 4)) {
@@ -1892,8 +1933,9 @@
     unsigned char* ws = A.ws;
     for (int u = threadIdx.x; u < (LDS_BYTES - LDSCTL_OFF) / 4; u += NTHR) ((LAS unsigned*)(lds + LDSCTL_OFF))[u] = 0u;
     __syncthreads();
-    XcdBarrier bar; bar.bar = (unsigned*)(ws + WS_CTL) + CW_BAR; bar.x = 0; bar.st = nullptr;
-    if (!MK_PER_PHASE) bar = xcd_barrier_post((unsigned*)(ws + WS_CTL) + CW_BAR, (volatile LAS unsigned*)(lds + MISC_OFF) + 8);
+    unsigned* barw = (unsigned*)(ws + WS_CTL) + CW_BAR + A.bar_region * XCD_BAR_WORDS;
+    XcdBarrier bar; bar.bar = barw; bar.x = 0; bar.st = nullptr;
+    if (!MK_PER_PHASE) bar = xcd_barrier_post(barw, (volatile LAS unsigned*)(lds + MISC_OFF) + 8);
     const int lo = A.ph_lo, hi = A.ph_hi;
 
     float* const ADA = (float*)(ws + WS_ADA);
@@ -1942,13 +1984,23 @@
     a.w_ada = (const float*)d_in[11]; a.b_ada = (const float*)d_in[12]; a.w_in = (const float*)d_in[13]; a.b_gate = (const float*)d_in[14]; a.ml_norm_g = (const float*)d_in[15]; a.cmp_pe = (const float*)d_in[16];
     a.cmp_w1 = (const float*)d_in[17]; a.cmp_w2 = (const float*)d_in[18]; a.rel_bias = (const float*)d_in[19]; a.w_out = (const float*)d_in[20]; a.ln_g = (const float*)d_in[21]; a.ln_b = (const float*)d_in[22];
     a.w_up = (const float*)d_in[23]; a.w_down = (const float*)d_in[24];
-    a.out = (float*)d_out; a.ws = (unsigned char*)d_ws;
+    a.out = (float*)d_out; a.ws = (unsigned char*)d_ws; a.pad_ = 15;
 #if MK_PER_PHASE
     for (int ph = 0; ph < N_PHASES; ++ph) { a.ph_lo = ph; a.ph_hi = ph + 1; hipLaunchKernelGGL(fwd_kernel, dim3(grid), dim3(NTHR), LDS_BYTES, stream, a); }
+#else
+#ifdef PROBE_DUP_PHASE
+    a.ph_lo = 0; a.ph_hi = PROBE_DUP_PHASE + 1; a.bar_region = 0; hipLaunchKernelGGL(fwd_kernel, dim3(grid), dim3(NTHR), LDS_BYTES, stream, a);
+    a.ph_lo = PROBE_DUP_PHASE; a.ph_hi = PROBE_DUP_PHASE + 1; a.bar_region = 1;
+#ifdef PROBE_SUB
+    a.pad_ = PROBE_SUB;
+#endif
+    hipLaunchKernelGGL(fwd_kernel, dim3(grid), dim3(NTHR), LDS_BYTES, stream, a);
+    a.pad_ = 15; a.ph_lo = PROBE_DUP_PHASE + 1; a.ph_hi = N_PHASES; a.bar_region = 2; hipLaunchKernelGGL(fwd_kernel, dim3(grid), dim3(NTHR), LDS_BYTES, stream, a);
 #else
     a.ph_lo = 0; a.ph_hi = N_PHASES;
     hipLaunchKernelGGL(fwd_kernel, dim3(grid), dim3(NTHR), LDS_BYTES, stream, a);
 #endif
+#endif
     const hipError_t le = hipPeekAtLastError();
     if (le != hipSuccess) fprintf(stderr, "kernel_launch: launch failed: %s\n", hipGetErrorName(le));
 }
```

New measurement: 3.125 ms. 1.03x faster.
